# Kernel tuning notes

Measured on AMD Instinct MI355X. Metric: run time of the kernel, lower is better.

The kernel has to match this reference:

```python
"""One inference step (2 trunk layers) of an interleaved hybrid decoder serving a prompt group and a sample group with the same weights.

Layer i uses token mixer (i mod 2): layer 0 = chunked causal gMLP spatial gating (chunks of 128, 8 head groups), layer 1 = S5 complex-diagonal state-space layer (96 channel groups of 16, 64-dim complex state per group) + GELU/GLU. In every layer a 4-head cross-attention into 256 memory tokens runs in parallel with the mixer. One combined input projection gives [mixer columns | cross-attn queries | SiLU gate], the gate multiplies the concatenated branch outputs, one output projection maps back to D_MODEL. Sandwich RMSNorm (pre + post), post-norm output added to the residual.

Inputs:
  x_prompt (BATCH, SEQ, D_MODEL), x_sample (DEC_BATCH, DEC_SEQ, D_MODEL)
  cache_mem_k, cache_mem_v (DEPTH, DEC_BATCH, N_MEM, N_XHEADS, XHEAD_DIM)   memory keys/values of the sample group
  state_ssm_re, state_ssm_im (N_B_LAYERS, DEC_BATCH, SSM_GROUPS, SSM_STATE)  S5 state of the sample group
  mem_prompt (BATCH, N_MEM, D_MODEL), then the weights.
Outputs (tuple):
  y_prompt (BATCH, SEQ, D_MODEL)
  y_sample (DEC_BATCH, DEC_SEQ, D_MODEL)
  mem_k_prompt, mem_v_prompt (DEPTH, BATCH, N_MEM, N_XHEADS, XHEAD_DIM)
  ssm_prompt_re, ssm_prompt_im (N_B_LAYERS, BATCH, SSM_GROUPS, SSM_STATE)
  ssm_sample_re, ssm_sample_im (N_B_LAYERS, DEC_BATCH, SSM_GROUPS, SSM_STATE)
  chunk_v_sample (N_A_LAYERS, DEC_BATCH, DEC_SEQ, BRANCH)  normalised v rows of the new chunk
"""
import math
import jax, jax.numpy as jnp
from jax import lax

D_MODEL = 1024
BATCH = 8
SEQ = 2048
DEPTH = 2
DEC_BATCH = 128
DEC_SEQ = 4

N_MIXERS = 2
N_A_LAYERS = (DEPTH + N_MIXERS - 1) // N_MIXERS
N_B_LAYERS = DEPTH // N_MIXERS
BRANCH = 3 * D_MODEL // 2
N_XHEADS = 4
XHEAD_DIM = 128
XATT = N_XHEADS * XHEAD_DIM
MIX_WIDTH = BRANCH + XATT
N_MEM = 256
CHUNK = 128
A_GROUPS = 8
A_GDIM = BRANCH // A_GROUPS
SSM_GCH = 16
SSM_GROUPS = BRANCH // SSM_GCH
SSM_STATE = 64
DT_MIN = 1e-3
DT_MAX = 1e-1
EPS = 1e-6


def rms_norm(x, g):
    xf = x.astype(jnp.float32)
    y = xf * lax.rsqrt(jnp.mean(xf * xf, axis=-1, keepdims=True) + EPS)
    return (y * g.astype(jnp.float32)).astype(x.dtype)


def layer_norm(x, g, b):
    xf = x.astype(jnp.float32)
    mu = jnp.mean(xf, axis=-1, keepdims=True)
    var = jnp.mean(jnp.square(xf - mu), axis=-1, keepdims=True)
    y = (xf - mu) * lax.rsqrt(var + EPS) * g.astype(jnp.float32) + b.astype(jnp.float32)
    return y.astype(x.dtype)


def memory_kv(mem, g, w_k, w_v):
    m = rms_norm(mem, g)
    k = (m @ w_k).reshape(mem.shape[0], mem.shape[1], N_XHEADS, XHEAD_DIM)
    v = (m @ w_v).reshape(mem.shape[0], mem.shape[1], N_XHEADS, XHEAD_DIM)
    return k, v


def cross_attend(q, k, v):
    s = jnp.einsum("blhd,bmhd->bhlm", q.astype(jnp.float32), k.astype(jnp.float32)) * (XHEAD_DIM ** -0.5)
    p = jax.nn.softmax(s, axis=-1)
    o = jnp.einsum("bhlm,bmhd->blhd", p, v.astype(jnp.float32))
    return o.reshape(q.shape[0], q.shape[1], XATT).astype(q.dtype)


def chunk_gating(z_uv, ln_g, ln_b, w_s, b_s):
    uv = jax.nn.gelu(z_uv)
    u, v = uv[..., :BRANCH], uv[..., BRANCH:]
    v = layer_norm(v, ln_g, ln_b)
    bsz, l, _ = v.shape
    n = min(l, CHUNK)
    nc = l // n
    mask = jnp.tril(jnp.ones((n, n), dtype=bool))
    w = jnp.where(mask, w_s[:, :n, :n], jnp.zeros((), w_s.dtype))
    vc = v.reshape(bsz, nc, n, A_GROUPS, A_GDIM)
    mixed = jnp.einsum("gts,bcsgd->bctgd", w, vc) + jnp.transpose(b_s[:, :n])[:, :, None]
    return u * mixed.reshape(bsz, l, BRANCH), v


def _combine(e1, e2):
    a1, b1 = e1
    a2, b2 = e2
    return a1 * a2, a2 * b1 + b2


def s5_branch(u, h0, lam_re, lam_im, log_dt, b_re, b_im, c_re, c_im, d, w_glu, b_glu):
    f32 = jnp.float32
    lam = lax.complex(lam_re.astype(f32), lam_im.astype(f32))
    dt = jnp.exp(log_dt.astype(f32))[:, None]
    lam_bar = jnp.exp(lam * dt)
    b_bar = ((lam_bar - 1.0) / lam)[..., None] * lax.complex(b_re.astype(f32), b_im.astype(f32))
    cr, ci = c_re.astype(f32), c_im.astype(f32)
    dg = d.astype(f32).reshape(SSM_GROUPS, SSM_GCH)
    bsz, l, _ = u.shape
    n = min(l, CHUNK)
    nc = l // n
    u_blocks = u.astype(f32).reshape(bsz, nc, n, SSM_GROUPS, SSM_GCH).transpose(1, 2, 0, 3, 4)
    a = jnp.broadcast_to(lam_bar, (n, 1, SSM_GROUPS, SSM_STATE))

    def step(h, uc):
        bu = jnp.einsum("tbgc,gpc->tbgp", uc.astype(jnp.complex64), b_bar)
        a_cum, hs = lax.associative_scan(_combine, (a, bu), axis=0)
        hs = hs + a_cum * h[None]
        yc = (jnp.einsum("tbgp,gcp->tbgc", hs.real, cr)
              - jnp.einsum("tbgp,gcp->tbgc", hs.imag, ci) + dg * uc)
        return hs[-1], yc

    h_last, ys = lax.scan(step, h0, u_blocks)
    y = ys.transpose(2, 0, 1, 3, 4).reshape(bsz, l, BRANCH)
    y = jax.nn.gelu(y)
    y = y * jax.nn.sigmoid(y @ w_glu.astype(f32) + b_glu.astype(f32))
    return y.astype(u.dtype), h_last


def setup_inputs(seed: int = 0) -> dict:
    key = jax.random.key(seed)
    ks = jax.random.split(key, 32)
    f32 = jnp.float32
    nrm = lambda k, s, sc: jax.random.normal(k, s, f32) * sc
    in_a = 2 * BRANCH + XATT + MIX_WIDTH
    in_b = BRANCH + XATT + MIX_WIDTH
    lam_im = jnp.broadcast_to(math.pi * jnp.arange(SSM_STATE, dtype=f32), (N_B_LAYERS, SSM_GROUPS, SSM_STATE))
    return {
        "x_prompt": nrm(ks[0], (BATCH, SEQ, D_MODEL), 1.0),
        "x_sample": nrm(ks[1], (DEC_BATCH, DEC_SEQ, D_MODEL), 1.0),
        "cache_mem_k": nrm(ks[2], (DEPTH, DEC_BATCH, N_MEM, N_XHEADS, XHEAD_DIM), 1.0),
        "cache_mem_v": nrm(ks[3], (DEPTH, DEC_BATCH, N_MEM, N_XHEADS, XHEAD_DIM), 1.0),
        "state_ssm_re": nrm(ks[4], (N_B_LAYERS, DEC_BATCH, SSM_GROUPS, SSM_STATE), 0.5),
        "state_ssm_im": nrm(ks[5], (N_B_LAYERS, DEC_BATCH, SSM_GROUPS, SSM_STATE), 0.5),
        "mem_prompt": nrm(ks[6], (BATCH, N_MEM, D_MODEL), 1.0),
        "w_in_a": nrm(ks[7], (N_A_LAYERS, D_MODEL, in_a), D_MODEL ** -0.5),
        "ln_v_g": 1.0 + nrm(ks[8], (N_A_LAYERS, BRANCH), 0.02),
        "ln_v_b": nrm(ks[9], (N_A_LAYERS, BRANCH), 0.02),
        "w_spatial": nrm(ks[10], (N_A_LAYERS, A_GROUPS, CHUNK, CHUNK), CHUNK ** -0.5),
        "b_spatial": 1.0 + nrm(ks[11], (N_A_LAYERS, A_GROUPS, CHUNK), 0.02),
        "w_in_b": nrm(ks[12], (N_B_LAYERS, D_MODEL, in_b), D_MODEL ** -0.5),
        "ssm_lambda_re": -0.5 * jnp.exp(nrm(ks[13], (N_B_LAYERS, SSM_GROUPS, SSM_STATE), 0.05)),
        "ssm_lambda_im": lam_im + nrm(ks[14], (N_B_LAYERS, SSM_GROUPS, SSM_STATE), 0.01),
        "ssm_log_dt": jax.random.uniform(ks[15], (N_B_LAYERS, SSM_GROUPS), f32, math.log(DT_MIN), math.log(DT_MAX)),
        "ssm_b_re": nrm(ks[16], (N_B_LAYERS, SSM_GROUPS, SSM_STATE, SSM_GCH), (2 * SSM_GCH) ** -0.5),
        "ssm_b_im": nrm(ks[17], (N_B_LAYERS, SSM_GROUPS, SSM_STATE, SSM_GCH), (2 * SSM_GCH) ** -0.5),
        "ssm_c_re": nrm(ks[18], (N_B_LAYERS, SSM_GROUPS, SSM_GCH, SSM_STATE), (2 * SSM_STATE) ** -0.5),
        "ssm_c_im": nrm(ks[19], (N_B_LAYERS, SSM_GROUPS, SSM_GCH, SSM_STATE), (2 * SSM_STATE) ** -0.5),
        "ssm_d": nrm(ks[20], (N_B_LAYERS, BRANCH), 1.0),
        "w_glu": nrm(ks[21], (N_B_LAYERS, BRANCH, BRANCH), BRANCH ** -0.5),
        "b_glu": nrm(ks[22], (N_B_LAYERS, BRANCH), 0.01),
        "mem_norm_g": 1.0 + nrm(ks[23], (DEPTH, D_MODEL), 0.02),
        "w_mem_k": nrm(ks[24], (DEPTH, D_MODEL, XATT), D_MODEL ** -0.5),
        "w_mem_v": nrm(ks[25], (DEPTH, D_MODEL, XATT), D_MODEL ** -0.5),
        "w_out": nrm(ks[26], (DEPTH, MIX_WIDTH, D_MODEL), MIX_WIDTH ** -0.5),
        "pre_norm_g": 1.0 + nrm(ks[27], (DEPTH, D_MODEL), 0.02),
        "post_norm_g": 1.0 + nrm(ks[28], (DEPTH, D_MODEL), 0.02),
    }


def reference(x_prompt, x_sample, cache_mem_k, cache_mem_v, state_ssm_re, state_ssm_im, mem_prompt,
              w_in_a, ln_v_g, ln_v_b, w_spatial, b_spatial,
              w_in_b, ssm_lambda_re, ssm_lambda_im, ssm_log_dt, ssm_b_re, ssm_b_im, ssm_c_re, ssm_c_im,
              ssm_d, w_glu, b_glu,
              mem_norm_g, w_mem_k, w_mem_v, w_out, pre_norm_g, post_norm_g):
    f32 = jnp.float32

    def layer(i, x, k_mem, v_mem, h0):
        j = i // N_MIXERS
        h = rms_norm(x, pre_norm_g[i])
        if i % N_MIXERS == 0:
            z = h @ w_in_a[j]
            branch, extra = chunk_gating(z[..., :2 * BRANCH], ln_v_g[j], ln_v_b[j], w_spatial[j], b_spatial[j])
            off = 2 * BRANCH
        else:
            z = h @ w_in_b[j]
            branch, extra = s5_branch(z[..., :BRANCH], h0, ssm_lambda_re[j], ssm_lambda_im[j], ssm_log_dt[j],
                                      ssm_b_re[j], ssm_b_im[j], ssm_c_re[j], ssm_c_im[j], ssm_d[j],
                                      w_glu[j], b_glu[j])
            off = BRANCH
        q = z[..., off:off + XATT].reshape(x.shape[0], x.shape[1], N_XHEADS, XHEAD_DIM)
        att = cross_attend(q, k_mem, v_mem)
        mixed = jnp.concatenate([branch, att], axis=-1) * jax.nn.silu(z[..., off + XATT:])
        return x + rms_norm(mixed @ w_out[i], post_norm_g[i]), extra

    yp, ys = x_prompt, x_sample
    mk_p, mv_p, hp_re, hp_im, hs_re, hs_im, v_s = [], [], [], [], [], [], []
    for i in range(DEPTH):
        j = i // N_MIXERS
        kp, vp = memory_kv(mem_prompt, mem_norm_g[i], w_mem_k[i], w_mem_v[i])
        mk_p.append(kp)
        mv_p.append(vp)
        if i % N_MIXERS == 0:
            yp, _ = layer(i, yp, kp, vp, None)
            ys, v_rows = layer(i, ys, cache_mem_k[i], cache_mem_v[i], None)
            v_s.append(v_rows)
        else:
            h0p = jnp.zeros((x_prompt.shape[0], SSM_GROUPS, SSM_STATE), jnp.complex64)
            h0s = lax.complex(state_ssm_re[j].astype(f32), state_ssm_im[j].astype(f32))
            yp, hlp = layer(i, yp, kp, vp, h0p)
            ys, hls = layer(i, ys, cache_mem_k[i], cache_mem_v[i], h0s)
            hp_re.append(hlp.real)
            hp_im.append(hlp.imag)
            hs_re.append(hls.real)
            hs_im.append(hls.imag)

    return (yp, ys, jnp.stack(mk_p), jnp.stack(mv_p), jnp.stack(hp_re), jnp.stack(hp_im),
            jnp.stack(hs_re), jnp.stack(hs_im), jnp.stack(v_s))
```

## Files before the change

### kernel.hip

```cpp
#include <hip/hip_runtime.h>
#include <cstdio>
#include <cstdint>

#ifndef MK_N_LAUNCHES
#define MK_N_LAUNCHES 1
#endif

#define DI __device__ __forceinline__
#define GAS __attribute__((address_space(1)))
#define LAS __attribute__((address_space(3)))
typedef unsigned short bf16_t;
typedef short bf16x8 __attribute__((ext_vector_type(8)));
typedef float f32x4 __attribute__((ext_vector_type(4)));
typedef float f32x2 __attribute__((ext_vector_type(2)));
typedef unsigned u32x4 __attribute__((ext_vector_type(4)));
typedef unsigned u32x2 __attribute__((ext_vector_type(2)));

constexpr int D = 1024, NB_P = 8, T_P = 2048, MP = NB_P * T_P, NB_S = 128, T_S = 4, MS = NB_S * T_S, M = MP + MS;
constexpr int BR = 1536, XA = 512, MW = 2048, NA = 2 * BR + XA + MW  , NBW = BR + XA + MW  ;
constexpr int ZA = 2 * BR + 2 * XA;
constexpr int NMEM = 256, CH = 128, AG = 8, AD = 192, SG = 96, SC = 16, SP = 64, NH = 4, HD = 128;
constexpr int MMEM = NB_P * NMEM;
constexpr float EPS = 1e-6f;
constexpr size_t O_Y = 0, O_MK = (size_t)M * D, O_MV = O_MK + 2ull * MMEM * XA, O_HPR = O_MV + 2ull * MMEM * XA, O_HPI = O_HPR + (size_t)NB_P * SG * SP,
                 O_HSR = O_HPI + (size_t)NB_P * SG * SP, O_HSI = O_HSR + (size_t)NB_S * SG * SP, O_CV = O_HSI + (size_t)NB_S * SG * SP, O_END = O_CV + (size_t)MS * BR;
static_assert(O_END == 23953408ull, "output size");

constexpr size_t MiB = 1u << 20;
constexpr size_t WS_CTL = 0, CTL_ZERO_BYTES = 1 * MiB;
constexpr size_t WS_WINA = 2 * MiB;
constexpr size_t WS_WINB = 13 * MiB;
constexpr size_t WS_WGLU = 21 * MiB;
constexpr size_t WS_WOUT0 = 26 * MiB, WS_WOUT1 = 30 * MiB;
constexpr size_t WS_WMEM = 34 * MiB;
constexpr size_t WS_MEMN = 38 * MiB;
constexpr size_t WS_KVBF = 42 * MiB;
constexpr size_t WS_SMALL = 50 * MiB;
constexpr size_t WS_XN = 52 * MiB;
constexpr size_t WS_Z = 86 * MiB;
constexpr size_t WS_YG = WS_Z + (size_t)M * NBW * 2;
constexpr size_t WS_MIX = 268 * MiB;
constexpr size_t WS_OUT = 334 * MiB;
constexpr size_t WS_Y1 = 400 * MiB;
constexpr size_t WS_VT = 466 * MiB;
constexpr size_t WS_PART = 470 * MiB;
constexpr size_t WS_END = 486 * MiB;
static_assert(WS_Z + (size_t)M * NA * 2 <= WS_MIX && WS_YG + (size_t)M * BR * 2 <= WS_MIX && WS_XN + (size_t)M * D * 2 <= WS_Z, "ws map");
constexpr size_t SM_VSTAT = 0;
constexpr size_t SM_SS0 = SM_VSTAT + 2 * (size_t)M;
constexpr size_t SM_SS1 = SM_SS0 + M;
constexpr size_t SM_SS2 = SM_SS1 + M;
constexpr size_t SM_ZERO_END = SM_SS2 + M;
constexpr size_t SM_LB = SM_ZERO_END;
constexpr size_t SM_BB = SM_LB + (size_t)SG * SP * 2;
constexpr size_t SM_BBT = SM_BB + (size_t)SG * SP * SC * 2;
constexpr size_t SM_CT = SM_BBT + (size_t)SG * 128 * SC / 2;
constexpr size_t SM_END = SM_CT + (size_t)SG * 128 * SC / 2;
static_assert(SM_END * 4 <= 2 * MiB, "small region");
constexpr int CW_BAR = 4096;
constexpr int CW_SUB = 30720;
constexpr int CW_PANEL = 16384;
constexpr int KSPLIT = 8;

DI float bf2f(bf16_t v) { return __uint_as_float(((unsigned)v) << 16); }
DI unsigned f2bf(float f) { unsigned u = __float_as_uint(f); return (u + 0x7fffu + ((u >> 16) & 1u)) >> 16; }
DI unsigned pk2(float lo, float hi) { return f2bf(lo) | (f2bf(hi) << 16); }
DI float wave_sum(float v) {
#pragma unroll
    for (int o = 1; o < 64; o <<= 1) v += __shfl_xor(v, o);
    return v;
}
DI float wave_max(float v) {
#pragma unroll
    for (int o = 1; o < 64; o <<= 1) v = fmaxf(v, __shfl_xor(v, o));
    return v;
}
DI float gelu_tanh(float x) {
    const float t = x * (1.0f + 0.044715f * x * x);
    const float e = __builtin_amdgcn_exp2f(t * (-2.0f * 0.7978845608028654f * 1.4426950408889634f));
    return x * __builtin_amdgcn_rcpf(1.0f + e);
}
DI float silu_f(float x) { return x * __builtin_amdgcn_rcpf(1.0f + __builtin_amdgcn_exp2f(x * -1.4426950408889634f)); }
DI float sigmoid_f(float x) { return __builtin_amdgcn_rcpf(1.0f + __builtin_amdgcn_exp2f(x * -1.4426950408889634f)); }
#define LDS_WAIT() asm volatile("s_waitcnt lgkmcnt(0)" ::: "memory")
#define VM_WAIT() asm volatile("s_waitcnt vmcnt(0)" ::: "memory")

namespace pg8 {
constexpr int BM = 256, BK = 64, HALF = 128, HTB = HALF * BK * 2, STAGE_BYTES = 8 * HTB, NXCD = 8, WGM = 8;
__host__ __device__ __forceinline__ int lds_byte(int r, int c) { const int st = (r >> 4) * 2 + (c >> 5), rr = r & 15, cc = c & 31, ob = rr * 64 + cc * 2; return st * 1024 + (ob ^ (((ob >> 9) & 1) << 5)); }
__host__ __device__ __forceinline__ void stage_rc(int b, int& R, int& C) { const int st = b / 1024, sb = b % 1024, swz = sb ^ (((sb >> 9) & 1) << 5); R = (st >> 1) * 16 + swz / 64; C = (st & 1) * 32 + (swz % 64) / 2; }
__host__ __device__ __forceinline__ int perm32(int rho) { const int n = rho >> 4, i = rho & 15; return 8 * (i >> 2) + 4 * n + (i & 3); }

struct Unit { int pm, pn, gi, ks; };

struct MultiOrder {
    const bf16_t* A0; const bf16_t* B0; const bf16_t* A1; const bf16_t* B1;
    int nM0, nN0, nM1, nN1, n0, n1, ntot, G, c, KS, nt0, nt1, sf; size_t tstep, tstep1;
    DI void init(const bf16_t* a0, const bf16_t* b0, int M0, int N0, const bf16_t* a1, const bf16_t* b1, int M1, int N1, int K, int G_, int c_, int KS1 = 1) {
        A0 = a0; B0 = b0; A1 = a1; B1 = b1; nM0 = M0 / BM; nN0 = N0 / BM; nM1 = M1 / BM; nN1 = N1 / BM; n0 = nM0 * nN0; KS = KS1; n1 = nM1 * nN1 * KS1; ntot = n0 + n1; G = G_; c = c_; tstep = (size_t)BM * K * 2; tstep1 = tstep;
        nt0 = K / BK; nt1 = K / BK / KS1; sf = 0;
    }
    DI void init2k(const bf16_t* a0, const bf16_t* b0, int M0, int N0, int K0, const bf16_t* a1, const bf16_t* b1, int M1, int N1, int K1, int G_, int c_) {
        A0 = a0; B0 = b0; A1 = a1; B1 = b1; nM0 = M0 / BM; nN0 = N0 / BM; nM1 = M1 / BM; nN1 = N1 / BM; n0 = nM0 * nN0; KS = 1; n1 = nM1 * nN1; ntot = n0 + n1; G = G_; c = c_;
        tstep = (size_t)BM * K0 * 2; tstep1 = (size_t)BM * K1 * 2; nt0 = K0 / BK; nt1 = K1 / BK; sf = 1;
    }
    DI bool next(int i, Unit& u) const {
        const long L = (long)i * G + c; if (L >= ntot) return false;
        const int gi = sf ? ((L < n1) ? 1 : 0) : ((L >= n0) ? 1 : 0);
        const int w = gi ? (sf ? (int)L : (int)L - n0) : 0; const int ks1 = w % KS, t1 = w / KS, pn1 = t1 % (nN1 > 0 ? nN1 : 1), pm1 = t1 / (nN1 > 0 ? nN1 : 1);
        int wgid = gi ? 0 : (sf ? (int)L - n1 : (int)L); const int nM = nM0, nN = nN0, nwg = n0;
        { const int q = nwg / NXCD, r = nwg % NXCD, xcd = wgid % NXCD, off = wgid / NXCD; wgid = (xcd < r ? xcd * (q + 1) : r * (q + 1) + (xcd - r) * q) + off; }
        const int nig = WGM * nN, gid = wgid / nig, fm = gid * WGM, gsz = (nM - fm) < WGM ? (nM - fm) : WGM;
        const int pm0 = fm + ((wgid % nig) % gsz), pn0 = (wgid % nig) / gsz;
        u.pm = gi ? pm1 : pm0; u.pn = gi ? pn1 : pn0; u.gi = gi; u.ks = gi ? ks1 : 0; return true;
    }
    DI const char* baseA(const Unit& u) const { return (const char*)(u.gi ? A1 : A0) + (size_t)u.pm * (u.gi ? tstep1 : tstep) + (size_t)(u.ks * nt1) * (BK * 2); }
    DI const char* baseB(const Unit& u) const { return (const char*)(u.gi ? B1 : B0) + (size_t)u.pn * (u.gi ? tstep1 : tstep) + (size_t)(u.ks * nt1) * (BK * 2); }
    DI int ktiles(const Unit& u) const { return u.gi ? nt1 : nt0; }
};

DI unsigned cvt_pk_bf16(float lo, float hi) { unsigned r; asm volatile("v_cvt_pk_bf16_f32 %0, %1, %2" : "=v"(r) : "v"(lo), "v"(hi)); return r; }

template <class Epi, class Sched, bool ALIGN_EPI = false, bool SP2 = false>
DI void gemm_phase(LAS unsigned char* lds, const int K, const Sched& S, const Epi& E) {
    int tid_o = threadIdx.x; asm volatile("" : "+v"(tid_o));
    const int tid = tid_o, wid = __builtin_amdgcn_readfirstlane(tid >> 6), lane = tid & 63, wr = wid >> 2, wc = wid & 3, fr = lane & 15, fq = lane >> 4;
    unsigned voffA[2], voffB[2];
#pragma unroll
    for (int i = 0; i < 2; ++i) { int R, C; stage_rc(tid * 16 + i * 8192, R, C); const int Rb = Epi::PERM ? ((R & ~31) + perm32(R & 31)) : R;
        voffA[i] = (unsigned)(R * K + C) * 2u; voffB[i] = (unsigned)(Rb * K + C) * 2u; }
    const size_t kstep = (size_t)(BK * 2);
    const size_t hstep = (size_t)HALF * K * 2;
    const unsigned ldsw = (unsigned)wid * 1024u;
    const int aoff = lds_byte(wr * 64 + fr, fq * 8), boff = lds_byte(wc * 32 + fr, fq * 8);
#define PG8_SA(b, h) (((b) * 2 + (h)) * HTB)
#define PG8_SB(b, h) ((4 + (b) * 2 + (h)) * HTB)
#define PG8_STAGE(bufoff, gbase, voff) do { _Pragma("unroll") for (int _i = 0; _i < 2; ++_i) \
        __builtin_amdgcn_global_load_lds((const unsigned*)((const char*)(gbase) + (voff)[_i]), (LAS unsigned*)(lds + (bufoff) + ldsw + _i * 8192), 16, 0, 0); } while (0)
#define PG8_LDA(dst, b, h) do { _Pragma("unroll") for (int m = 0; m < 4; ++m) _Pragma("unroll") for (int k = 0; k < 2; ++k) dst[m][k] = *(const LAS bf16x8*)(lds + PG8_SA(b, h) + aoff + m * 2048 + k * 1024); } while (0)
#define PG8_LDB(dst, b, h) do { _Pragma("unroll") for (int n = 0; n < 2; ++n) _Pragma("unroll") for (int k = 0; k < 2; ++k) dst[n][k] = *(const LAS bf16x8*)(lds + PG8_SB(b, h) + boff + n * 2048 + k * 1024); } while (0)
#define PG8_MMA(ai, bj, At, Bt) do { __builtin_amdgcn_s_setprio(1); _Pragma("unroll") for (int m = 0; m < 4; ++m) _Pragma("unroll") for (int n = 0; n < 2; ++n) _Pragma("unroll") for (int k = 0; k < 2; ++k) \
        acc[ai][bj][m][n] = __builtin_amdgcn_mfma_f32_16x16x32_bf16(Bt[n][k], At[m][k], acc[ai][bj][m][n], 0, 0, 0); __builtin_amdgcn_s_setprio(0); } while (0)
#define PG8_WAIT_V(n) asm volatile("s_waitcnt vmcnt(" #n ")" ::: "memory")
#define PG8_WAIT_L(n) asm volatile("s_waitcnt lgkmcnt(" #n ")" ::: "memory")
#define PG8_BAR __builtin_amdgcn_s_barrier()
#define PG8_SCHED __builtin_amdgcn_sched_barrier(0)
    Unit cur, nxt; int ui = 0;
    if (!S.next(0, cur)) return;
    int nt = S.ktiles(cur);
    f32x4 acc[2][2][4][2];
#pragma unroll
    for (int a = 0; a < 2; ++a)
#pragma unroll
        for (int b = 0; b < 2; ++b)
#pragma unroll
            for (int m = 0; m < 4; ++m)
#pragma unroll
                for (int n = 0; n < 2; ++n) acc[a][b][m][n] = (f32x4){0.f, 0.f, 0.f, 0.f};
    bf16x8 At[4][2], B0[2][2], B1[2][2];
    const char* cA = S.baseA(cur); const char* cB = S.baseB(cur);
    if constexpr (SP2) {
        PG8_STAGE(PG8_SB(0, 0), cB, voffB); PG8_STAGE(PG8_SB(0, 1), cB + hstep, voffB); PG8_STAGE(PG8_SA(0, 0), cA, voffA); PG8_STAGE(PG8_SA(0, 1), cA + hstep, voffA);
        if (wr == 1) PG8_BAR;
        PG8_WAIT_V(2); PG8_BAR;
        PG8_STAGE(PG8_SB(1, 0), cB + kstep, voffB); PG8_STAGE(PG8_SA(1, 0), cA + kstep, voffA); PG8_STAGE(PG8_SB(1, 1), cB + hstep + kstep, voffB);
        PG8_WAIT_V(6); PG8_BAR;
    } else {
        PG8_STAGE(PG8_SB(0, 0), cB, voffB); PG8_STAGE(PG8_SA(0, 0), cA, voffA); PG8_STAGE(PG8_SB(0, 1), cB + hstep, voffB); PG8_STAGE(PG8_SA(0, 1), cA + hstep, voffA);
        if (wr == 1) PG8_BAR;
        PG8_WAIT_V(4); PG8_BAR;
        PG8_STAGE(PG8_SB(1, 0), cB + kstep, voffB); PG8_STAGE(PG8_SA(1, 0), cA + kstep, voffA); PG8_STAGE(PG8_SB(1, 1), cB + hstep + kstep, voffB);
        PG8_WAIT_V(6); PG8_BAR;
    }
    for (;;) {
        const bool has_next = S.next(ui + 1, nxt);
        const char* nA = has_next ? S.baseA(nxt) : cA; const char* nB = has_next ? S.baseB(nxt) : cB;
        for (int t = 0; t < nt; t += 2) {
            const bool last = (t == nt - 2);
            const char* a1 = cA + (size_t)(t + 1) * kstep;
            const char* a2 = last ? nA : cA + (size_t)(t + 2) * kstep; const char* b2 = last ? nB : cB + (size_t)(t + 2) * kstep;
            const char* a3 = a2 + kstep; const char* b3 = b2 + kstep;
            if constexpr (SP2) {
            PG8_LDB(B0, 0, 0); PG8_LDB(B1, 0, 1); PG8_SCHED; PG8_LDA(At, 0, 0); PG8_STAGE(PG8_SA(1, 1), a1 + hstep, voffA);
            PG8_WAIT_V(8); PG8_WAIT_L(0); PG8_BAR; PG8_MMA(0, 0, At, B0); PG8_MMA(0, 1, At, B1); PG8_BAR; PG8_SCHED;
            PG8_LDA(At, 0, 1); PG8_STAGE(PG8_SB(0, 0), b2, voffB); PG8_STAGE(PG8_SB(0, 1), b2 + hstep, voffB); PG8_STAGE(PG8_SA(0, 0), a2, voffA);
            PG8_WAIT_V(8); PG8_WAIT_L(0); PG8_BAR; PG8_MMA(1, 0, At, B0); PG8_MMA(1, 1, At, B1); PG8_BAR; PG8_SCHED;
            PG8_LDB(B0, 1, 0); PG8_LDB(B1, 1, 1); PG8_SCHED; PG8_LDA(At, 1, 0); PG8_STAGE(PG8_SA(0, 1), a2 + hstep, voffA);
            PG8_WAIT_V(8); PG8_WAIT_L(0); PG8_BAR; PG8_MMA(0, 0, At, B0); PG8_MMA(0, 1, At, B1); PG8_BAR; PG8_SCHED;
            PG8_LDA(At, 1, 1); PG8_STAGE(PG8_SB(1, 0), b3, voffB); PG8_STAGE(PG8_SB(1, 1), b3 + hstep, voffB); PG8_STAGE(PG8_SA(1, 0), a3, voffA);
            PG8_WAIT_V(8); PG8_WAIT_L(0); PG8_BAR; PG8_MMA(1, 0, At, B0); PG8_MMA(1, 1, At, B1); PG8_BAR; PG8_SCHED;
            } else {
            PG8_LDB(B0, 0, 0); PG8_SCHED; PG8_LDA(At, 0, 0); PG8_STAGE(PG8_SA(1, 1), a1 + hstep, voffA);
            PG8_WAIT_L(8); PG8_BAR; PG8_WAIT_L(0); PG8_MMA(0, 0, At, B0); PG8_BAR; PG8_SCHED;
            PG8_LDB(B1, 0, 1); PG8_STAGE(PG8_SB(0, 0), b2, voffB);
            PG8_BAR; PG8_WAIT_L(0); PG8_MMA(0, 1, At, B1); PG8_BAR;
            PG8_LDA(At, 0, 1); PG8_STAGE(PG8_SA(0, 0), a2, voffA);
            PG8_BAR; PG8_WAIT_L(0); PG8_MMA(1, 0, At, B0); PG8_BAR; PG8_SCHED;
            PG8_STAGE(PG8_SB(0, 1), b2 + hstep, voffB);
            PG8_WAIT_V(6); PG8_BAR; PG8_MMA(1, 1, At, B1); PG8_BAR;
            PG8_LDB(B0, 1, 0); PG8_SCHED; PG8_LDA(At, 1, 0); PG8_STAGE(PG8_SA(0, 1), a2 + hstep, voffA);
            PG8_WAIT_L(8); PG8_BAR; PG8_WAIT_L(0); PG8_MMA(0, 0, At, B0); PG8_BAR; PG8_SCHED;
            PG8_LDB(B1, 1, 1); PG8_STAGE(PG8_SB(1, 0), b3, voffB);
            PG8_BAR; PG8_WAIT_L(0); PG8_MMA(0, 1, At, B1); PG8_BAR;
            PG8_LDA(At, 1, 1); PG8_STAGE(PG8_SA(1, 0), a3, voffA);
            PG8_BAR; PG8_WAIT_L(0); PG8_MMA(1, 0, At, B0); PG8_BAR; PG8_SCHED;
            PG8_STAGE(PG8_SB(1, 1), b3 + hstep, voffB);
            PG8_WAIT_V(6); PG8_BAR; PG8_MMA(1, 1, At, B1); PG8_BAR;
            }
        }
        if constexpr (ALIGN_EPI) { if (wr == 0) PG8_BAR; }
        { int fr_ = fr, fq_ = fq; asm volatile("" : "+v"(fr_), "+v"(fq_)); E(acc, cur, wr, wc, fr_, fq_); }
        if (!has_next) break;
#pragma unroll
        for (int a = 0; a < 2; ++a)
#pragma unroll
            for (int b = 0; b < 2; ++b)
#pragma unroll
                for (int m = 0; m < 4; ++m)
#pragma unroll
                    for (int n = 0; n < 2; ++n) acc[a][b][m][n] = (f32x4){0.f, 0.f, 0.f, 0.f};
        cur = nxt; cA = nA; cB = nB; ++ui; nt = S.ktiles(cur);
        if constexpr (ALIGN_EPI) { if (wr == 1) PG8_BAR; }
    }
    PG8_WAIT_V(0);
    if constexpr (!ALIGN_EPI) { if (wr == 0) PG8_BAR; }
    PG8_BAR;
#undef PG8_SA
#undef PG8_SB
#undef PG8_STAGE
#undef PG8_LDA
#undef PG8_LDB
#undef PG8_MMA
#undef PG8_WAIT_V
#undef PG8_WAIT_L
#undef PG8_BAR
#undef PG8_SCHED
}
}
#ifndef PG8_SP2
#define PG8_SP2 true
#endif
#ifndef PG8_ALIGN
#define PG8_ALIGN true
#endif

struct EpiInProj {
    static constexpr bool PERM = true;
    bf16_t* Z; int ldz; float* vstat;
    int e_gelu, e_stat, e_q, q_is_raw;
    float qscale;
    float* out_mk; float* out_mv; bf16_t* kvbf; bf16_t* vtb; int fused_ug;
    DI void operator()(const f32x4 (&acc)[2][2][4][2], const pg8::Unit& u, int wr, int wc, int fr, int fq) const {
        const int row0 = u.pm * 256 + wr * 64 + fr, col0_ = u.pn * 256 + wc * 32 + 8 * fq;
        if (u.gi == 1) {
            const int n0 = u.pn * 256; const int layer = n0 >> 10, kv = (n0 >> 9) & 1, cb = (n0 & 511) + wc * 32 + 8 * fq;
            float* ob = (kv ? out_mv : out_mk) + (size_t)layer * MMEM * XA; bf16_t* kb = kvbf + (size_t)(layer * 2 + kv) * MMEM * XA;
#pragma unroll
            for (int ai = 0; ai < 2; ++ai)
#pragma unroll
                for (int m = 0; m < 4; ++m) { const size_t ro = (size_t)(row0 + ai * 128 + m * 16) * XA + cb;
#pragma unroll
                    for (int bj = 0; bj < 2; ++bj) { const f32x4 v0 = acc[ai][bj][m][0], v1 = acc[ai][bj][m][1];
                        *(f32x4*)(ob + ro + bj * 128) = v0; *(f32x4*)(ob + ro + bj * 128 + 4) = v1;
                        u32x4 w; w.x = pg8::cvt_pk_bf16(v0[0], v0[1]); w.y = pg8::cvt_pk_bf16(v0[2], v0[3]); w.z = pg8::cvt_pk_bf16(v1[0], v1[1]); w.w = pg8::cvt_pk_bf16(v1[2], v1[3]);
                        *(u32x4*)(kb + ro + bj * 128) = w;
                        if (kv) { const int rr = row0 + ai * 128 + m * 16, bb = rr >> 8, mm = rr & 255, cc = cb + bj * 128, hh = cc >> 7, d0 = cc & 127;
                            bf16_t* vt = vtb + ((size_t)((layer * NB_P + bb) * NH + hh) * HD + d0) * NMEM + mm;
#pragma unroll
                            for (int e = 0; e < 4; ++e) { vt[(size_t)e * NMEM] = (bf16_t)f2bf(v0[e]); vt[(size_t)(e + 4) * NMEM] = (bf16_t)f2bf(v1[e]); } } } }
            return;
        }
        if (fused_ug && u.pn < 12) {
            const int oc = u.pn * 128 + wc * 32 + 8 * fq;
#pragma unroll
            for (int ai = 0; ai < 2; ++ai)
#pragma unroll
                for (int m = 0; m < 4; ++m) { const int row = row0 + ai * 128 + m * 16; float o[8];
#pragma unroll
                    for (int e = 0; e < 4; ++e) { o[e] = gelu_tanh(acc[ai][0][m][0][e]) * silu_f(acc[ai][1][m][0][e]); o[4 + e] = gelu_tanh(acc[ai][0][m][1][e]) * silu_f(acc[ai][1][m][1][e]); }
                    u32x4 w; w.x = pg8::cvt_pk_bf16(o[0], o[1]); w.y = pg8::cvt_pk_bf16(o[2], o[3]); w.z = pg8::cvt_pk_bf16(o[4], o[5]); w.w = pg8::cvt_pk_bf16(o[6], o[7]);
                    *(u32x4*)(Z + (size_t)row * ldz + oc) = w; }
            return; }
        const int kind = (u.pn < e_gelu) ? (q_is_raw ? 0 : 1) : (u.pn < e_stat) ? 2 : (u.pn < e_q) ? 3 : 4;
        const int col0 = fused_ug ? (u.pn - 6) * 256 + wc * 32 + 8 * fq : col0_;
#pragma unroll
        for (int ai = 0; ai < 2; ++ai)
#pragma unroll
            for (int m = 0; m < 4; ++m) { const int row = row0 + ai * 128 + m * 16; bf16_t* rowp = Z + (size_t)row * ldz + col0; float s1 = 0.f, s2 = 0.f;
#pragma unroll
                for (int bj = 0; bj < 2; ++bj) { f32x4 v0 = acc[ai][bj][m][0], v1 = acc[ai][bj][m][1];
                    if (kind == 1 || kind == 2) {
#pragma unroll
                        for (int e = 0; e < 4; ++e) { v0[e] = gelu_tanh(v0[e]); v1[e] = gelu_tanh(v1[e]); }
                    } else if (kind == 3) { v0 = v0 * qscale; v1 = v1 * qscale; }
                    else if (kind == 4) {
#pragma unroll
                        for (int e = 0; e < 4; ++e) { v0[e] = silu_f(v0[e]); v1[e] = silu_f(v1[e]); }
                    }
                    if (kind == 2) {
#pragma unroll
                        for (int e = 0; e < 4; ++e) { s1 += v0[e] + v1[e]; s2 += v0[e] * v0[e] + v1[e] * v1[e]; }
                    }
                    u32x4 w; w.x = pg8::cvt_pk_bf16(v0[0], v0[1]); w.y = pg8::cvt_pk_bf16(v0[2], v0[3]); w.z = pg8::cvt_pk_bf16(v1[0], v1[1]); w.w = pg8::cvt_pk_bf16(v1[2], v1[3]);
                    *(u32x4*)(rowp + bj * 128) = w; }
                if (kind == 2) { s1 += __shfl_xor(s1, 16); s1 += __shfl_xor(s1, 32); s2 += __shfl_xor(s2, 16); s2 += __shfl_xor(s2, 32);
                    if (fq == 0) { atomicAdd(vstat + 2 * (size_t)row, s1); atomicAdd(vstat + 2 * (size_t)row + 1, s2); } }
            }
    }
};
struct EpiOut {
    static constexpr bool PERM = true;
    bf16_t* O; float* part;
    DI void operator()(const f32x4 (&acc)[2][2][4][2], const pg8::Unit& u, int wr, int wc, int fr, int fq) const {
        const int row0 = u.pm * 256 + wr * 64 + fr, col0 = u.pn * 256 + wc * 32 + 8 * fq;
        if (u.gi) { float* base = part + (size_t)u.ks * MS * D;
#pragma unroll
            for (int ai = 0; ai < 2; ++ai)
#pragma unroll
                for (int m = 0; m < 4; ++m) { const int row = row0 + ai * 128 + m * 16; float* rowp = base + (size_t)row * D + col0;
#pragma unroll
                    for (int bj = 0; bj < 2; ++bj) { *(f32x4*)(rowp + bj * 128) = acc[ai][bj][m][0]; *(f32x4*)(rowp + bj * 128 + 4) = acc[ai][bj][m][1]; } }
        } else {
#pragma unroll
            for (int ai = 0; ai < 2; ++ai)
#pragma unroll
                for (int m = 0; m < 4; ++m) { const int row = row0 + ai * 128 + m * 16; bf16_t* rowp = O + (size_t)row * D + col0;
#pragma unroll
                    for (int bj = 0; bj < 2; ++bj) { const f32x4 v0 = acc[ai][bj][m][0], v1 = acc[ai][bj][m][1];
                        u32x4 w; w.x = pg8::cvt_pk_bf16(v0[0], v0[1]); w.y = pg8::cvt_pk_bf16(v0[2], v0[3]); w.z = pg8::cvt_pk_bf16(v1[0], v1[1]); w.w = pg8::cvt_pk_bf16(v1[2], v1[3]);
                        *(u32x4*)(rowp + bj * 128) = w; } }
        }
    }
};
DI void st_wt(float* p, const f32x4 v) {
    __hip_atomic_store((unsigned long long*)p, (unsigned long long)__float_as_uint(v.x) | ((unsigned long long)__float_as_uint(v.y) << 32), __ATOMIC_RELAXED, __HIP_MEMORY_SCOPE_AGENT);
    __hip_atomic_store((unsigned long long*)(p + 2), (unsigned long long)__float_as_uint(v.z) | ((unsigned long long)__float_as_uint(v.w) << 32), __ATOMIC_RELAXED, __HIP_MEMORY_SCOPE_AGENT);
}
struct EpiOutFused {
    static constexpr bool PERM = true;
    const bf16_t* base; const float* gain; float* yout; float* ss; unsigned* cnt; float* part; unsigned* subdone;
    DI void operator()(const f32x4 (&acc)[2][2][4][2], const pg8::Unit& u, int wr, int wc, int fr, int fq) const {
        const int row0 = u.pm * 256 + wr * 64 + fr, col0 = u.pn * 256 + wc * 32 + 8 * fq;
        if (u.gi) { float* pb = part + (size_t)u.ks * MS * D;
#pragma unroll
            for (int ai = 0; ai < 2; ++ai)
#pragma unroll
                for (int m = 0; m < 4; ++m) { const int row = row0 + ai * 128 + m * 16; float* rowp = pb + (size_t)row * D + col0;
#pragma unroll
                    for (int bj = 0; bj < 2; ++bj) { *(f32x4*)(rowp + bj * 128) = acc[ai][bj][m][0]; *(f32x4*)(rowp + bj * 128 + 4) = acc[ai][bj][m][1]; } }
            return; }
#pragma unroll
        for (int ai = 0; ai < 2; ++ai)
#pragma unroll
            for (int m = 0; m < 4; ++m) { float s2 = 0.f;
#pragma unroll
                for (int bj = 0; bj < 2; ++bj) { const f32x4 v0 = acc[ai][bj][m][0], v1 = acc[ai][bj][m][1];
#pragma unroll
                    for (int e = 0; e < 4; ++e) s2 += v0[e] * v0[e] + v1[e] * v1[e]; }
                s2 += __shfl_xor(s2, 16); s2 += __shfl_xor(s2, 32);
                if (fq == 0) atomicAdd(ss + row0 + ai * 128 + m * 16, s2); }
        asm volatile("s_waitcnt vmcnt(0)" ::: "memory");
        unsigned* pc = cnt + 64 * u.pm;
        if (fr == 0 && fq == 0) __hip_atomic_fetch_add(pc, 1u, __ATOMIC_RELAXED, __HIP_MEMORY_SCOPE_AGENT);
        { unsigned sp = 0; while ((unsigned)__builtin_amdgcn_readfirstlane((int)__hip_atomic_load(pc, __ATOMIC_RELAXED, __HIP_MEMORY_SCOPE_AGENT)) < 32u) { __builtin_amdgcn_s_sleep(2); if (++sp > (1u << 22)) break; } }
        __builtin_amdgcn_fence(__ATOMIC_ACQUIRE, "agent");
        asm volatile("s_waitcnt vmcnt(0)" ::: "memory");
        f32x4 gv[2][2];
#pragma unroll
        for (int bj = 0; bj < 2; ++bj)
#pragma unroll
            for (int n = 0; n < 2; ++n) gv[bj][n] = *(const f32x4*)(gain + col0 + bj * 128 + 4 * n);
        float rsv[8];
#pragma unroll
        for (int k = 0; k < 8; ++k) rsv[k] = __hip_atomic_load(ss + row0 + (k >> 2) * 128 + (k & 3) * 16, __ATOMIC_RELAXED, __HIP_MEMORY_SCOPE_AGENT);
#pragma unroll
        for (int ai = 0; ai < 2; ++ai)
#pragma unroll
            for (int m = 0; m < 4; ++m) { const int row = row0 + ai * 128 + m * 16;
                const float rs = 1.0f / sqrtf(rsv[ai * 4 + m] * (1.f / D) + EPS);
#pragma unroll
                for (int bj = 0; bj < 2; ++bj) { const u32x4 bw = __builtin_nontemporal_load((const u32x4*)(base + (size_t)(u.pm * 4 + u.pn) * 65536 + (size_t)((wr * 4 + wc) * 512 + (fq * 16 + fr) * 8) + (size_t)(((ai * 4 + m) * 2 + bj) * 4096)));
                    const f32x4 b0 = {__uint_as_float(bw.x << 16), __uint_as_float(bw.x & 0xffff0000u), __uint_as_float(bw.y << 16), __uint_as_float(bw.y & 0xffff0000u)};
                    const f32x4 b1 = {__uint_as_float(bw.z << 16), __uint_as_float(bw.z & 0xffff0000u), __uint_as_float(bw.w << 16), __uint_as_float(bw.w & 0xffff0000u)};
                    float* op = yout + (size_t)row * D + col0 + bj * 128;
                    *(f32x4*)op = b0 + acc[ai][bj][m][0] * rs * gv[bj][0]; *(f32x4*)(op + 4) = b1 + acc[ai][bj][m][1] * rs * gv[bj][1]; } }
    }
};
struct EpiOutFused2 {
    static constexpr bool PERM = true;
    const float* xin; const float* gain; bf16_t* y1o; bf16_t* xn; float* ssa; float* ssb; unsigned* cnta; unsigned* cntb; float* part; unsigned* subdone;
    DI void operator()(const f32x4 (&accin)[2][2][4][2], const pg8::Unit& u, int wr, int wc, int fr, int fq) const {
        const int row0 = u.pm * 256 + wr * 64 + fr, col0 = u.pn * 256 + wc * 32 + 8 * fq;
        if (u.gi) { float* pb = part + (size_t)u.ks * MS * D;
#pragma unroll
            for (int ai = 0; ai < 2; ++ai)
#pragma unroll
                for (int m = 0; m < 4; ++m) { const int row = row0 + ai * 128 + m * 16; float* rowp = pb + (size_t)row * D + col0;
#pragma unroll
                    for (int bj = 0; bj < 2; ++bj) { *(f32x4*)(rowp + bj * 128) = accin[ai][bj][m][0]; *(f32x4*)(rowp + bj * 128 + 4) = accin[ai][bj][m][1]; } }
            return; }
        const size_t y1blk = (size_t)(u.pm * 4 + u.pn) * 65536 + (size_t)((wr * 4 + wc) * 512 + (fq * 16 + fr) * 8);
        f32x4 acc[2][2][4][2];
#pragma unroll
        for (int ai = 0; ai < 2; ++ai)
#pragma unroll
            for (int bj = 0; bj < 2; ++bj)
#pragma unroll
                for (int m = 0; m < 4; ++m)
#pragma unroll
                    for (int n = 0; n < 2; ++n) acc[ai][bj][m][n] = accin[ai][bj][m][n];
#pragma unroll
        for (int ai = 0; ai < 2; ++ai)
#pragma unroll
            for (int m = 0; m < 4; ++m) { float s2 = 0.f;
#pragma unroll
                for (int bj = 0; bj < 2; ++bj) { const f32x4 v0 = acc[ai][bj][m][0], v1 = acc[ai][bj][m][1];
#pragma unroll
                    for (int e = 0; e < 4; ++e) s2 += v0[e] * v0[e] + v1[e] * v1[e]; }
                s2 += __shfl_xor(s2, 16); s2 += __shfl_xor(s2, 32);
                if (fq == 0) atomicAdd(ssa + row0 + ai * 128 + m * 16, s2); }
        asm volatile("s_waitcnt vmcnt(0)" ::: "memory");
        unsigned* pa = cnta + 64 * u.pm; unsigned* pb2 = cntb + 64 * u.pm;
        if (fr == 0 && fq == 0) __hip_atomic_fetch_add(pa, 1u, __ATOMIC_RELAXED, __HIP_MEMORY_SCOPE_AGENT);
        { unsigned sp = 0; while ((unsigned)__builtin_amdgcn_readfirstlane((int)__hip_atomic_load(pa, __ATOMIC_RELAXED, __HIP_MEMORY_SCOPE_AGENT)) < 32u) { __builtin_amdgcn_s_sleep(2); if (++sp > (1u << 22)) break; } }
        __builtin_amdgcn_fence(__ATOMIC_ACQUIRE, "agent");
        asm volatile("s_waitcnt vmcnt(0)" ::: "memory");
        f32x4 gv[2][2];
#pragma unroll
        for (int bj = 0; bj < 2; ++bj)
#pragma unroll
            for (int n = 0; n < 2; ++n) gv[bj][n] = *(const f32x4*)(gain + col0 + bj * 128 + 4 * n);
        float rsv[8];
#pragma unroll
        for (int k = 0; k < 8; ++k) rsv[k] = __hip_atomic_load(ssa + row0 + (k >> 2) * 128 + (k & 3) * 16, __ATOMIC_RELAXED, __HIP_MEMORY_SCOPE_AGENT);
#pragma unroll
        for (int ai = 0; ai < 2; ++ai)
#pragma unroll
            for (int m = 0; m < 4; ++m) { const int row = row0 + ai * 128 + m * 16;
                const float rs = 1.0f / sqrtf(rsv[ai * 4 + m] * (1.f / D) + EPS);
                float s2 = 0.f;
#pragma unroll
                for (int bj = 0; bj < 2; ++bj) { const float* xp = xin + (size_t)row * D + col0 + bj * 128;
                    const f32x4 y0 = __builtin_nontemporal_load((const f32x4*)xp) + acc[ai][bj][m][0] * rs * gv[bj][0], y1v = __builtin_nontemporal_load((const f32x4*)(xp + 4)) + acc[ai][bj][m][1] * rs * gv[bj][1];
                    acc[ai][bj][m][0] = y0; acc[ai][bj][m][1] = y1v;
                    u32x4 w; w.x = pg8::cvt_pk_bf16(y0[0], y0[1]); w.y = pg8::cvt_pk_bf16(y0[2], y0[3]); w.z = pg8::cvt_pk_bf16(y1v[0], y1v[1]); w.w = pg8::cvt_pk_bf16(y1v[2], y1v[3]);
                    *(u32x4*)(y1o + y1blk + (size_t)(((ai * 4 + m) * 2 + bj) * 4096)) = w;
#pragma unroll
                    for (int e = 0; e < 4; ++e) s2 += y0[e] * y0[e] + y1v[e] * y1v[e]; }
                s2 += __shfl_xor(s2, 16); s2 += __shfl_xor(s2, 32);
                if (fq == 0) atomicAdd(ssb + row, s2); }
        asm volatile("s_waitcnt vmcnt(0)" ::: "memory");
        if (fr == 0 && fq == 0) __hip_atomic_fetch_add(pb2, 1u, __ATOMIC_RELAXED, __HIP_MEMORY_SCOPE_AGENT);
        { unsigned sp = 0; while ((unsigned)__builtin_amdgcn_readfirstlane((int)__hip_atomic_load(pb2, __ATOMIC_RELAXED, __HIP_MEMORY_SCOPE_AGENT)) < 32u) { __builtin_amdgcn_s_sleep(2); if (++sp > (1u << 22)) break; } }
#pragma unroll
        for (int k = 0; k < 8; ++k) rsv[k] = __hip_atomic_load(ssb + row0 + (k >> 2) * 128 + (k & 3) * 16, __ATOMIC_RELAXED, __HIP_MEMORY_SCOPE_AGENT);
#pragma unroll
        for (int ai = 0; ai < 2; ++ai)
#pragma unroll
            for (int m = 0; m < 4; ++m) { const int row = row0 + ai * 128 + m * 16;
                const float rs1 = 1.0f / sqrtf(rsv[ai * 4 + m] * (1.f / D) + EPS);
#pragma unroll
                for (int bj = 0; bj < 2; ++bj) { const f32x4 y0 = acc[ai][bj][m][0] * rs1, y1v = acc[ai][bj][m][1] * rs1;
                    u32x4 w; w.x = pg8::cvt_pk_bf16(y0[0], y0[1]); w.y = pg8::cvt_pk_bf16(y0[2], y0[3]); w.z = pg8::cvt_pk_bf16(y1v[0], y1v[1]); w.w = pg8::cvt_pk_bf16(y1v[2], y1v[3]);
                    *(u32x4*)(xn + (size_t)row * D + col0 + bj * 128) = w; } }
    }
};
struct EpiGlu {
    static constexpr bool PERM = true;
    const bf16_t* YG; const bf16_t* Z1; const float* bglu; bf16_t* MIX;
    DI void operator()(const f32x4 (&acc)[2][2][4][2], const pg8::Unit& u, int wr, int wc, int fr, int fq) const {
        const int row0 = u.pm * 256 + wr * 64 + fr, col0 = u.pn * 256 + wc * 32 + 8 * fq;
        f32x4 bv[2][2];
#pragma unroll
        for (int bj = 0; bj < 2; ++bj)
#pragma unroll
            for (int n = 0; n < 2; ++n) bv[bj][n] = *(const f32x4*)(bglu + col0 + bj * 128 + 4 * n);
#pragma unroll
        for (int ai = 0; ai < 2; ++ai)
#pragma unroll
            for (int m = 0; m < 4; ++m) { const int row = row0 + ai * 128 + m * 16;
#pragma unroll
                for (int bj = 0; bj < 2; ++bj) { const int col = col0 + bj * 128;
                    const u32x4 yg = *(const u32x4*)(YG + (size_t)row * BR + col); const u32x4 sg = *(const u32x4*)(Z1 + (size_t)row * NBW + (BR + XA) + col);
                    const f32x4 v0 = acc[ai][bj][m][0] + bv[bj][0], v1 = acc[ai][bj][m][1] + bv[bj][1];
                    float o[8]; const float a8[8] = {v0[0], v0[1], v0[2], v0[3], v1[0], v1[1], v1[2], v1[3]};
#pragma unroll
                    for (int e = 0; e < 4; ++e) { const unsigned yw = yg[e], sw = sg[e];
                        const float y0 = __uint_as_float(yw << 16), y1 = __uint_as_float(yw & 0xffff0000u), g0 = __uint_as_float(sw << 16), g1 = __uint_as_float(sw & 0xffff0000u);
                        o[2 * e] = y0 * sigmoid_f(a8[2 * e]) * g0; o[2 * e + 1] = y1 * sigmoid_f(a8[2 * e + 1]) * g1; }
                    u32x4 w; w.x = pg8::cvt_pk_bf16(o[0], o[1]); w.y = pg8::cvt_pk_bf16(o[2], o[3]); w.z = pg8::cvt_pk_bf16(o[4], o[5]); w.w = pg8::cvt_pk_bf16(o[6], o[7]);
                    *(u32x4*)(MIX + (size_t)row * MW + col) = w; } }
    }
};

#define XB_TMO      128
#define XB_XCNT(j)  (256  + 64 * (j))
#define XB_XSUB(j)  (1280 + 64 * (j))
#define XB_XGEN(j)  (2304 + 64 * (j))
#define XB_TOP      3328
#define XB_TOPGEN   3392
#define XCD_BAR_WORDS 3456
#define XB_SPIN_CAP (1u << 18)
DI unsigned xb_ld(unsigned* p)              { return __hip_atomic_load(p, __ATOMIC_RELAXED, __HIP_MEMORY_SCOPE_AGENT); }
DI unsigned xb_add(unsigned* p, unsigned v) { return __hip_atomic_fetch_add(p, v, __ATOMIC_RELAXED, __HIP_MEMORY_SCOPE_AGENT); }
DI unsigned xb_xcc_id() { return (unsigned)__builtin_amdgcn_s_getreg((3 << 11) | 20) & 0xFu; }
#define XB_SPIN(cond, bar) do { unsigned _sp = 0; while (cond) { __builtin_amdgcn_s_sleep(1); \
    if ((++_sp & 255u) == 0u) { if (xb_ld(&(bar)[XB_TMO])) break; if (_sp > XB_SPIN_CAP) { atomicAdd(&(bar)[XB_TMO], 1u); break; } } } } while (0)
struct XcdBarrier { unsigned* bar; unsigned x; volatile LAS unsigned* st; };
DI XcdBarrier xcd_barrier_post(unsigned* bar, volatile LAS unsigned* st) {
    XcdBarrier b; b.bar = bar; b.x = xb_xcc_id(); b.st = st;
    if (threadIdx.x == 0) (void)xb_add(&bar[XB_XCNT(b.x)], 1u);
    return b;
}
DI void xcd_barrier_complete(unsigned* bar, unsigned x, unsigned& nloc, unsigned& nx) {
    const unsigned G = gridDim.x * gridDim.y * gridDim.z;
    unsigned sum, cnt, mine, sp = 0u;
    for (;;) {
        sum = 0u; cnt = 0u; mine = 0u;
#pragma unroll
        for (unsigned j = 0; j < 16; ++j) { const unsigned c = xb_ld(&bar[XB_XCNT(j)]); sum += c; cnt += (c > 0u) ? 1u : 0u; mine = (j == x) ? c : mine; }
        if (sum == G) break;
        __builtin_amdgcn_s_sleep(1);
        if ((++sp & 255u) == 0u) { if (xb_ld(&bar[XB_TMO])) break; if (sp > XB_SPIN_CAP) { atomicAdd(&bar[XB_TMO], 1u); break; } }
    }
    nloc = mine > 0u ? mine : 1u; nx = cnt > 0u ? cnt : 1u;
}
DI void xcd_barrier(const XcdBarrier& b) {
    asm volatile("s_waitcnt vmcnt(0)" ::: "memory");
    __syncthreads();
    if (threadIdx.x == 0) {
        unsigned* bar = b.bar;
        __builtin_amdgcn_s_waitcnt(0);
        unsigned nloc = b.st[0], nx = b.st[1];
        if (nloc == 0u) { xcd_barrier_complete(bar, b.x, nloc, nx); b.st[0] = nloc; b.st[1] = nx; }
        const unsigned old = xb_add(&bar[XB_XSUB(b.x)], 1u);
        const unsigned gen = old / nloc;
        if (old + 1u == (gen + 1u) * nloc) {
            __builtin_amdgcn_fence(__ATOMIC_RELEASE, "agent");
            asm volatile("s_waitcnt vmcnt(0)" ::: "memory");
            const unsigned og = xb_add(&bar[XB_TOP], 1u);
            const unsigned tg = og / nx;
            if (og + 1u == (tg + 1u) * nx) xb_add(&bar[XB_TOPGEN], 1u);
            else XB_SPIN(xb_ld(&bar[XB_TOPGEN]) == tg, bar);
            __builtin_amdgcn_fence(__ATOMIC_ACQUIRE, "agent");
            xb_add(&bar[XB_XGEN(b.x)], 1u);
            asm volatile("s_waitcnt vmcnt(0)" ::: "memory");
        } else {
            XB_SPIN(xb_ld(&bar[XB_XGEN(b.x)]) == gen, bar);
            __builtin_amdgcn_fence(__ATOMIC_ACQUIRE, "agent");
            asm volatile("s_waitcnt vmcnt(0)" ::: "memory");
        }
    }
    __syncthreads();
}

DI void publish_wg(unsigned* cnt) {
    if (threadIdx.x == 0) {
        __builtin_amdgcn_fence(__ATOMIC_RELEASE, "agent");
        asm volatile("s_waitcnt vmcnt(0)" ::: "memory");
        __hip_atomic_fetch_add(cnt, 1u, __ATOMIC_RELAXED, __HIP_MEMORY_SCOPE_AGENT);
    }
}
DI void wait_subunits(unsigned* cnt, const unsigned need) {
    if (threadIdx.x == 0) { unsigned sp = 0;
        while (__hip_atomic_load(cnt, __ATOMIC_RELAXED, __HIP_MEMORY_SCOPE_AGENT) < need) { __builtin_amdgcn_s_sleep(2); if (++sp > (1u << 22)) break; }
        __builtin_amdgcn_fence(__ATOMIC_ACQUIRE, "agent");
        asm volatile("s_waitcnt vmcnt(0)" ::: "memory"); }
    __syncthreads();
}
struct Args {
    const float* in[29]; float* out; unsigned char* ws; int ph_lo, ph_hi, li, pad;
};
constexpr int NWAVES = 8, NTHR = NWAVES * 64;
constexpr int RING_BYTES = 131072, MISC_OFF = RING_BYTES + 320, LDS_BYTES = 147456;

DI void p0_transpose_item(const float* W, const float* gk, int K, int N, bf16_t* WT, int row_off, LAS float* scr, int item, int lane_in) {
    int lane_o = lane_in; asm volatile("" : "+v"(lane_o)); const int lane = lane_o;
    const int nblk = N / 32, kb = item / nblk, nb = item % nblk, k0 = 64 * kb, n0 = 32 * nb;
    const int kq = lane >> 3, c4 = 4 * (lane & 7);
    f32x4 v[8];
#pragma unroll
    for (int i = 0; i < 8; ++i) v[i] = __builtin_nontemporal_load((const f32x4*)(W + (size_t)(k0 + 8 * i + kq) * N + n0 + c4));
#pragma unroll
    for (int i = 0; i < 8; ++i) { const int kk = 8 * i + kq; const float gg = gk ? gk[k0 + kk] : 1.0f; LAS float* d = scr + kk * 33 + c4;
        d[0] = v[i].x * gg; d[1] = v[i].y * gg; d[2] = v[i].z * gg; d[3] = v[i].w * gg; }
    LDS_WAIT();
    const int c = lane & 7;
#pragma unroll
    for (int j = 0; j < 4; ++j) { const int n = (lane >> 3) + 8 * j; const LAS float* s = scr + (8 * c) * 33 + n;
        u32x4 o; o.x = pk2(s[0 * 33], s[1 * 33]); o.y = pk2(s[2 * 33], s[3 * 33]); o.z = pk2(s[4 * 33], s[5 * 33]); o.w = pk2(s[6 * 33], s[7 * 33]);
        *(u32x4*)(WT + (size_t)(row_off + n0 + n) * K + k0 + 8 * c) = o; }
    LDS_WAIT();
}
DI void rms_row_to_bf16(const float* xrow, bf16_t* orow, int lane) {
    const f32x4* xr = (const f32x4*)xrow + lane;
    f32x4 v[4]; float s = 0.f;
#pragma unroll
    for (int j = 0; j < 4; ++j) { v[j] = xr[64 * j]; s += (v[j].x * v[j].x + v[j].y * v[j].y) + (v[j].z * v[j].z + v[j].w * v[j].w); }
    const float rs = 1.0f / sqrtf(wave_sum(s) * (1.f / D) + EPS);
    unsigned long long* o8 = (unsigned long long*)orow + lane;
#pragma unroll
    for (int j = 0; j < 4; ++j) o8[64 * j] = (unsigned long long)pk2(v[j].x * rs, v[j].y * rs) | ((unsigned long long)pk2(v[j].z * rs, v[j].w * rs) << 32);
}

DI void attn_naive(const bf16_t* Zb, int ldz, int qoff, int goff, const bf16_t* kbf, const bf16_t* vbf, const float* ck, const float* cv, bf16_t* MIX, LAS float* wscr, int gw, int NGW, int lane) {
    LAS float* qs = wscr; LAS float* ps = wscr + 128;
    for (int item = MP * NH + gw; item < M * NH; item += NGW) {
        const int row = item >> 2, h = item & 3;
        const bf16_t* zr = Zb + (size_t)row * ldz;
        { const unsigned qw = *(const unsigned*)(zr + qoff + h * HD + 2 * lane); qs[2 * lane] = __uint_as_float(qw << 16); qs[2 * lane + 1] = __uint_as_float(qw & 0xffff0000u); }
        LDS_WAIT();
        float sc[4];
        if (row < MP) {
            const int b = row >> 11; const bf16_t* kb = kbf + (size_t)(b * NMEM) * XA + h * HD;
#pragma unroll
            for (int kk = 0; kk < 4; ++kk) { const bf16_t* kr = kb + (size_t)(lane + 64 * kk) * XA; float a = 0.f;
#pragma unroll 2
                for (int d8 = 0; d8 < 16; ++d8) { const u32x4 kw = *(const u32x4*)(kr + 8 * d8); const LAS float* q = qs + 8 * d8;
#pragma unroll
                    for (int e = 0; e < 4; ++e) { a += q[2 * e] * __uint_as_float(kw[e] << 16); a += q[2 * e + 1] * __uint_as_float(kw[e] & 0xffff0000u); } }
                sc[kk] = a; }
        } else {
            const int b = (row - MP) >> 2; const float* kb = ck + (size_t)(b * NMEM) * XA + h * HD;
#pragma unroll
            for (int kk = 0; kk < 4; ++kk) { const float* kr = kb + (size_t)(lane + 64 * kk) * XA; float a = 0.f;
#pragma unroll 4
                for (int d4 = 0; d4 < 32; ++d4) { const f32x4 kw = *(const f32x4*)(kr + 4 * d4); const LAS float* q = qs + 4 * d4;
                    a += q[0] * kw.x + q[1] * kw.y + q[2] * kw.z + q[3] * kw.w; }
                sc[kk] = a; }
        }
        const float mx = wave_max(fmaxf(fmaxf(sc[0], sc[1]), fmaxf(sc[2], sc[3])));
        float sum = 0.f;
#pragma unroll
        for (int kk = 0; kk < 4; ++kk) { const float p = __builtin_amdgcn_exp2f((sc[kk] - mx) * 1.4426950408889634f); sum += p; ps[lane + 64 * kk] = p; }
        sum = wave_sum(sum);
        LDS_WAIT();
        float o0 = 0.f, o1 = 0.f;
        if (row < MP) {
            const int b = row >> 11; const bf16_t* vb = vbf + (size_t)(b * NMEM) * XA + h * HD + 2 * lane;
#pragma unroll 8
            for (int m = 0; m < NMEM; ++m) { const unsigned vw = *(const unsigned*)(vb + (size_t)m * XA); const float p = ps[m]; o0 += p * __uint_as_float(vw << 16); o1 += p * __uint_as_float(vw & 0xffff0000u); }
        } else {
            const int b = (row - MP) >> 2; const float* vb = cv + (size_t)(b * NMEM) * XA + h * HD + 2 * lane;
#pragma unroll 8
            for (int m = 0; m < NMEM; ++m) { const f32x2 vw = *(const f32x2*)(vb + (size_t)m * XA); const float p = ps[m]; o0 += p * vw.x; o1 += p * vw.y; }
        }
        const float inv = 1.0f / sum;
        const unsigned gwd = *(const unsigned*)(zr + goff + h * HD + 2 * lane);
        o0 *= inv * __uint_as_float(gwd << 16); o1 *= inv * __uint_as_float(gwd & 0xffff0000u);
        *(unsigned*)(MIX + (size_t)row * MW + BR + h * HD + 2 * lane) = pk2(o0, o1);
        LDS_WAIT();
    }
}


typedef float f32x16 __attribute__((ext_vector_type(16)));
typedef __bf16 bf16x2_t __attribute__((ext_vector_type(2)));
DI unsigned cvtpk(float lo, float hi) { f32x2 v = {lo, hi}; bf16x2_t b = __builtin_convertvector(v, bf16x2_t); return __builtin_bit_cast(unsigned, b); }
DI void attn_prompt_unit(const bf16_t* Zb, const int ldz, const int qoff, const int goff, const bf16_t* Kpl, const bf16_t* VTl, bf16_t* MIXp, LAS unsigned char* lds, const int unit, const int tid_in, const int wave, const int lane_in) {
    const int b = unit >> 5, h = (unit >> 3) & 3, qb = unit & 7;
    __syncthreads();
    {
        int tid_o = tid_in; asm volatile("" : "+v"(tid_o)); const int tid = tid_o;
        const bf16_t* kg = Kpl + (size_t)(b * NMEM) * XA + h * HD;
        const bf16_t* vg = VTl + (size_t)((b * NH + h) * HD) * NMEM;
#pragma unroll
        for (int i = 0; i < 8; ++i) { const int cid = tid + NTHR * i; const int row = cid >> 4, c = cid & 15;
            const u32x4 v = *(const u32x4*)(kg + (size_t)row * XA + c * 8);
            *(LAS u32x4*)(lds + row * 256 + ((c ^ (row & 15)) << 4)) = v; }
#pragma unroll
        for (int i = 0; i < 8; ++i) { const int cid = tid + NTHR * i; const int row = cid >> 5, c = cid & 31;
            const u32x4 v = *(const u32x4*)(vg + (size_t)row * NMEM + c * 8);
            *(LAS u32x4*)(lds + 65536 + row * 512 + ((c ^ (row & 15)) << 4)) = v; }
    }
    __syncthreads();
    int lane_o = lane_in; asm volatile("" : "+v"(lane_o)); const int lane = lane_o;
    const int qi = lane & 31, hh = lane >> 5;
    const int row = b * T_P + qb * 256 + wave * 32 + qi;
    const bf16_t* zr = Zb + (size_t)row * ldz;
    bf16x8 qf[8];
#pragma unroll
    for (int ks = 0; ks < 8; ++ks) qf[ks] = *(const bf16x8*)(zr + qoff + h * HD + 16 * ks + 8 * hh);
    const int pi = (qi & ~12) | ((qi & 4) << 1) | ((qi & 8) >> 1);
    int kb[8];
#pragma unroll
    for (int ks = 0; ks < 8; ++ks) kb[ks] = pi * 256 + (((2 * ks + hh) ^ (pi & 15)) << 4);
    int vb[8];
#pragma unroll
    for (int j = 0; j < 8; ++j) vb[j] = 65536 + qi * 512 + (((2 * j + hh) ^ (qi & 15)) << 4);
    f32x16 sacc[8];
#pragma unroll
    for (int T = 0; T < 8; ++T) {
#pragma unroll
        for (int r = 0; r < 16; ++r) sacc[T][r] = 0.f;
#pragma unroll
        for (int ks = 0; ks < 8; ++ks) { const bf16x8 kf = *(const LAS bf16x8*)(lds + kb[ks] + T * 8192);
            sacc[T] = __builtin_amdgcn_mfma_f32_32x32x16_bf16(kf, qf[ks], sacc[T], 0, 0, 0); }
    }
    float mx = -3.0e38f;
#pragma unroll
    for (int T = 0; T < 8; ++T)
#pragma unroll
        for (int r = 0; r < 16; ++r) mx = fmaxf(mx, sacc[T][r]);
    mx = fmaxf(mx, __shfl_xor(mx, 32));
    float sum = 0.f;
#pragma unroll
    for (int T = 0; T < 8; ++T)
#pragma unroll
        for (int r = 0; r < 16; ++r) { const float p = __builtin_amdgcn_exp2f((sacc[T][r] - mx) * 1.4426950408889634f); sacc[T][r] = p; sum += p; }
    sum += __shfl_xor(sum, 32);
    const float inv = 1.0f / sum;
    f32x16 oacc[4];
#pragma unroll
    for (int dt = 0; dt < 4; ++dt)
#pragma unroll
        for (int r = 0; r < 16; ++r) oacc[dt][r] = 0.f;
#pragma unroll
    for (int T = 0; T < 8; ++T)
#pragma unroll
        for (int s2 = 0; s2 < 2; ++s2) {
            u32x4 pw; pw.x = cvtpk(sacc[T][8 * s2 + 0], sacc[T][8 * s2 + 1]); pw.y = cvtpk(sacc[T][8 * s2 + 2], sacc[T][8 * s2 + 3]);
            pw.z = cvtpk(sacc[T][8 * s2 + 4], sacc[T][8 * s2 + 5]); pw.w = cvtpk(sacc[T][8 * s2 + 6], sacc[T][8 * s2 + 7]);
            const bf16x8 pf = __builtin_bit_cast(bf16x8, pw);
#pragma unroll
            for (int dt = 0; dt < 4; ++dt) {
                const bf16x8 vf = *(const LAS bf16x8*)(lds + vb[(T & 3) * 2 + s2] + (T >> 2) * 256 + dt * 16384);
                oacc[dt] = __builtin_amdgcn_mfma_f32_32x32x16_bf16(vf, pf, oacc[dt], 0, 0, 0); }
        }
    bf16_t* mr = MIXp + (size_t)row * MW + BR + h * HD;
#pragma unroll
    for (int dt = 0; dt < 4; ++dt)
#pragma unroll
        for (int g4 = 0; g4 < 4; ++g4) { const int d0 = 32 * dt + 8 * g4 + 4 * hh;
            const u32x2 gw2 = *(const u32x2*)(zr + goff + h * HD + d0);
            const float o0 = oacc[dt][4 * g4 + 0] * inv * __uint_as_float(gw2.x << 16), o1 = oacc[dt][4 * g4 + 1] * inv * __uint_as_float(gw2.x & 0xffff0000u);
            const float o2 = oacc[dt][4 * g4 + 2] * inv * __uint_as_float(gw2.y << 16), o3 = oacc[dt][4 * g4 + 3] * inv * __uint_as_float(gw2.y & 0xffff0000u);
            u32x2 w; w.x = cvtpk(o0, o1); w.y = cvtpk(o2, o3);
            *(u32x2*)(mr + d0) = w; }
}

DI void team_sync(volatile LAS unsigned* ctr, const unsigned target, const int lane) {
    LDS_WAIT();
    if (lane == 0) __hip_atomic_fetch_add((LAS unsigned*)ctr, 1u, __ATOMIC_RELAXED, __HIP_MEMORY_SCOPE_WORKGROUP);
    while (*ctr < target) { __builtin_amdgcn_s_sleep(1); }
    asm volatile("" ::: "memory");
}
DI void attn_prompt_unit4(const bf16_t* Zb, const int ldz, const int qoff, const int goff, const bf16_t* Kpl, const bf16_t* VTl, bf16_t* MIXp, LAS unsigned char* lds, volatile LAS unsigned* ctr, const unsigned epoch,
                          const int unit, const int t4_in, const int w4, const int lane_in) {
    const int b = unit >> 5, h = (unit >> 3) & 3, qb = unit & 7;
    {
        int t4_o = t4_in; asm volatile("" : "+v"(t4_o)); const int t4 = t4_o;
        const bf16_t* kg = Kpl + (size_t)(b * NMEM) * XA + h * HD;
        const bf16_t* vg = VTl + (size_t)((b * NH + h) * HD) * NMEM;
#pragma unroll
        for (int half = 0; half < 2; ++half) {
            u32x4 v[8];
#pragma unroll
            for (int i = 0; i < 8; ++i) { const int cid = t4 + 256 * (8 * half + i); const int row = cid >> 4, c = cid & 15; v[i] = *(const u32x4*)(kg + (size_t)row * XA + c * 8); }
#pragma unroll
            for (int i = 0; i < 8; ++i) { const int cid = t4 + 256 * (8 * half + i); const int row = cid >> 4, c = cid & 15; *(LAS u32x4*)(lds + row * 256 + ((c ^ (row & 15)) << 4)) = v[i]; }
        }
#pragma unroll
        for (int half = 0; half < 2; ++half) {
            u32x4 v[8];
#pragma unroll
            for (int i = 0; i < 8; ++i) { const int cid = t4 + 256 * (8 * half + i); const int row = cid >> 5, c = cid & 31; v[i] = *(const u32x4*)(vg + (size_t)row * NMEM + c * 8); }
#pragma unroll
            for (int i = 0; i < 8; ++i) { const int cid = t4 + 256 * (8 * half + i); const int row = cid >> 5, c = cid & 31; *(LAS u32x4*)(lds + 65536 + row * 512 + ((c ^ (row & 15)) << 4)) = v[i]; }
        }
    }
    team_sync(ctr, 8u * epoch + 4u, lane_in);
#pragma unroll 1
    for (int j = 0; j < 2; ++j) {
        int lane_o = lane_in; asm volatile("" : "+v"(lane_o)); const int lane = lane_o;
        const int qi = lane & 31, hh = lane >> 5;
        const int row = b * T_P + qb * 256 + (w4 + 4 * j) * 32 + qi;
        const bf16_t* zr = Zb + (size_t)row * ldz;
        bf16x8 qf[8];
#pragma unroll
        for (int ks = 0; ks < 8; ++ks) qf[ks] = *(const bf16x8*)(zr + qoff + h * HD + 16 * ks + 8 * hh);
        const int pi = (qi & ~12) | ((qi & 4) << 1) | ((qi & 8) >> 1);
        const int kbase = pi * 256, kx = pi & 15, vbase = 65536 + qi * 512, vx = qi & 15;
        f32x16 sacc[8];
#define AU_LDK(KF, T) do { _Pragma("unroll") for (int ks = 0; ks < 8; ++ks) KF[ks] = *(const LAS bf16x8*)(lds + kbase + (((2 * ks + hh) ^ kx) << 4) + (T) * 8192); } while (0)
#define AU_QK(KF, T) do { _Pragma("unroll") for (int r = 0; r < 16; ++r) sacc[T][r] = 0.f; \
            _Pragma("unroll") for (int ks = 0; ks < 8; ++ks) sacc[T] = __builtin_amdgcn_mfma_f32_32x32x16_bf16(KF[ks], qf[ks], sacc[T], 0, 0, 0); } while (0)
        { bf16x8 kfA[8], kfB[8];
          AU_LDK(kfA, 0);
#pragma unroll
          for (int T = 0; T < 8; T += 2) {
              AU_LDK(kfB, T + 1); __builtin_amdgcn_sched_barrier(0); AU_QK(kfA, T); __builtin_amdgcn_sched_barrier(0);
              if (T + 2 < 8) AU_LDK(kfA, T + 2);
              __builtin_amdgcn_sched_barrier(0); AU_QK(kfB, T + 1); __builtin_amdgcn_sched_barrier(0);
          } }
#undef AU_QK
#undef AU_LDK
        float mx = -3.0e38f;
#pragma unroll
        for (int T = 0; T < 8; ++T)
#pragma unroll
            for (int r = 0; r < 16; ++r) mx = fmaxf(mx, sacc[T][r]);
        mx = fmaxf(mx, __shfl_xor(mx, 32));
        float sum = 0.f;
#pragma unroll
        for (int T = 0; T < 8; ++T)
#pragma unroll
            for (int r = 0; r < 16; ++r) { const float p = __builtin_amdgcn_exp2f((sacc[T][r] - mx) * 1.4426950408889634f); sacc[T][r] = p; sum += p; }
        sum += __shfl_xor(sum, 32);
        const float inv = 1.0f / sum;
        f32x16 oacc[4];
#pragma unroll
        for (int dt = 0; dt < 4; ++dt)
#pragma unroll
            for (int r = 0; r < 16; ++r) oacc[dt][r] = 0.f;
#define AU_LDV(VF, TS) do { _Pragma("unroll") for (int dt = 0; dt < 4; ++dt) VF[dt] = *(const LAS bf16x8*)(lds + vbase + (((2 * ((((TS) >> 1) & 3) * 2 + ((TS) & 1)) + hh) ^ vx) << 4) + ((TS) >> 3) * 256 + dt * 16384); } while (0)
#define AU_PV(VF, TS) do { const int T_ = (TS) >> 1, s2_ = (TS) & 1; \
            u32x4 pw; pw.x = cvtpk(sacc[T_][8 * s2_ + 0], sacc[T_][8 * s2_ + 1]); pw.y = cvtpk(sacc[T_][8 * s2_ + 2], sacc[T_][8 * s2_ + 3]); \
            pw.z = cvtpk(sacc[T_][8 * s2_ + 4], sacc[T_][8 * s2_ + 5]); pw.w = cvtpk(sacc[T_][8 * s2_ + 6], sacc[T_][8 * s2_ + 7]); \
            const bf16x8 pf = __builtin_bit_cast(bf16x8, pw); \
            _Pragma("unroll") for (int dt = 0; dt < 4; ++dt) oacc[dt] = __builtin_amdgcn_mfma_f32_32x32x16_bf16(VF[dt], pf, oacc[dt], 0, 0, 0); } while (0)
        { bf16x8 vfA[4], vfB[4];
          AU_LDV(vfA, 0);
#pragma unroll
          for (int ts = 0; ts < 16; ts += 2) {
              AU_LDV(vfB, ts + 1); __builtin_amdgcn_sched_barrier(0); AU_PV(vfA, ts); __builtin_amdgcn_sched_barrier(0);
              if (ts + 2 < 16) AU_LDV(vfA, ts + 2);
              __builtin_amdgcn_sched_barrier(0); AU_PV(vfB, ts + 1); __builtin_amdgcn_sched_barrier(0);
          } }
#undef AU_PV
#undef AU_LDV
        bf16_t* mr = MIXp + (size_t)row * MW + BR + h * HD;
#pragma unroll
        for (int dt = 0; dt < 4; ++dt)
#pragma unroll
            for (int g4 = 0; g4 < 4; ++g4) { const int d0 = 32 * dt + 8 * g4 + 4 * hh;
                const u32x2 gw2 = *(const u32x2*)(zr + goff + h * HD + d0);
                const float o0 = oacc[dt][4 * g4 + 0] * inv * __uint_as_float(gw2.x << 16), o1 = oacc[dt][4 * g4 + 1] * inv * __uint_as_float(gw2.x & 0xffff0000u);
                const float o2 = oacc[dt][4 * g4 + 2] * inv * __uint_as_float(gw2.y << 16), o3 = oacc[dt][4 * g4 + 3] * inv * __uint_as_float(gw2.y & 0xffff0000u);
                u32x2 w; w.x = cvtpk(o0, o1); w.y = cvtpk(o2, o3);
                *(u32x2*)(mr + d0) = w; }
    }
    team_sync(ctr, 8u * epoch + 8u, lane_in);
}

DI void attn_prompt_unit_kv(const bf16_t* Zb, const int ldz, const int qoff, const int goff, const bf16_t* Kpl, const bf16_t* VTl, bf16_t* MIXp, LAS unsigned char* buf, volatile LAS unsigned* ctr, const unsigned epoch,
                            const int unit, const int t4_in, const int w4, const int lane_in) {
    const int b = unit >> 6, h = (unit >> 4) & 3, qb = unit & 15;
    int t4_o = t4_in, lane_o = lane_in; asm volatile("" : "+v"(t4_o), "+v"(lane_o)); const int t4 = t4_o, lane = lane_o;
    {   const bf16_t* kg = Kpl + (size_t)(b * NMEM) * XA + h * HD;
#pragma unroll
        for (int half = 0; half < 2; ++half) {
            u32x4 v[8];
#pragma unroll
            for (int i = 0; i < 8; ++i) { const int cid = t4 + 256 * (8 * half + i); const int row = cid >> 4, c = cid & 15; v[i] = *(const u32x4*)(kg + (size_t)row * XA + c * 8); }
#pragma unroll
            for (int i = 0; i < 8; ++i) { const int cid = t4 + 256 * (8 * half + i); const int row = cid >> 4, c = cid & 15; *(LAS u32x4*)(buf + row * 256 + ((c ^ (row & 15)) << 4)) = v[i]; }
        }
    }
    team_sync(ctr, 16u * epoch + 4u, lane);
    const int qi = lane & 31, hh = lane >> 5;
    const int row = b * T_P + qb * 128 + w4 * 32 + qi;
    const bf16_t* zr = Zb + (size_t)row * ldz;
    f32x16 sacc[8];
    {
        bf16x8 qf[8];
#pragma unroll
        for (int ks = 0; ks < 8; ++ks) qf[ks] = *(const bf16x8*)(zr + qoff + h * HD + 16 * ks + 8 * hh);
        const int pi = (qi & ~12) | ((qi & 4) << 1) | ((qi & 8) >> 1);
        const int kbase = pi * 256, kx = pi & 15;
#define AU_LDK(KF, T) do { _Pragma("unroll") for (int ks = 0; ks < 8; ++ks) KF[ks] = *(const LAS bf16x8*)(buf + kbase + (((2 * ks + hh) ^ kx) << 4) + (T) * 8192); } while (0)
#define AU_QK(KF, T) do { _Pragma("unroll") for (int r = 0; r < 16; ++r) sacc[T][r] = 0.f; \
            _Pragma("unroll") for (int ks = 0; ks < 8; ++ks) sacc[T] = __builtin_amdgcn_mfma_f32_32x32x16_bf16(KF[ks], qf[ks], sacc[T], 0, 0, 0); } while (0)
        { bf16x8 kfA[8], kfB[8];
          AU_LDK(kfA, 0);
#pragma unroll
          for (int T = 0; T < 8; T += 2) {
              AU_LDK(kfB, T + 1); __builtin_amdgcn_sched_barrier(0); AU_QK(kfA, T); __builtin_amdgcn_sched_barrier(0);
              if (T + 2 < 8) AU_LDK(kfA, T + 2);
              __builtin_amdgcn_sched_barrier(0); AU_QK(kfB, T + 1); __builtin_amdgcn_sched_barrier(0);
          } }
#undef AU_QK
#undef AU_LDK
    }
    team_sync(ctr, 16u * epoch + 8u, lane);
    {   const bf16_t* vg = VTl + (size_t)((b * NH + h) * HD) * NMEM;
#pragma unroll
        for (int half = 0; half < 2; ++half) {
            u32x4 v[8];
#pragma unroll
            for (int i = 0; i < 8; ++i) { const int cid = t4 + 256 * (8 * half + i); const int rw = cid >> 5, c = cid & 31; v[i] = *(const u32x4*)(vg + (size_t)rw * NMEM + c * 8); }
#pragma unroll
            for (int i = 0; i < 8; ++i) { const int cid = t4 + 256 * (8 * half + i); const int rw = cid >> 5, c = cid & 31; *(LAS u32x4*)(buf + rw * 512 + ((c ^ (rw & 15)) << 4)) = v[i]; }
        }
    }
    float mx = -3.0e38f;
#pragma unroll
    for (int T = 0; T < 8; ++T)
#pragma unroll
        for (int r = 0; r < 16; ++r) mx = fmaxf(mx, sacc[T][r]);
    mx = fmaxf(mx, __shfl_xor(mx, 32));
    float sum = 0.f;
#pragma unroll
    for (int T = 0; T < 8; ++T)
#pragma unroll
        for (int r = 0; r < 16; ++r) { const float p = __builtin_amdgcn_exp2f((sacc[T][r] - mx) * 1.4426950408889634f); sacc[T][r] = p; sum += p; }
    sum += __shfl_xor(sum, 32);
    const float inv = 1.0f / sum;
    team_sync(ctr, 16u * epoch + 12u, lane);
    f32x16 oacc[4];
#pragma unroll
    for (int dt = 0; dt < 4; ++dt)
#pragma unroll
        for (int r = 0; r < 16; ++r) oacc[dt][r] = 0.f;
    const int vbase = qi * 512, vx = qi & 15;
#define AU_LDV(VF, TS) do { _Pragma("unroll") for (int dt = 0; dt < 4; ++dt) VF[dt] = *(const LAS bf16x8*)(buf + vbase + (((2 * ((((TS) >> 1) & 3) * 2 + ((TS) & 1)) + hh) ^ vx) << 4) + ((TS) >> 3) * 256 + dt * 16384); } while (0)
#define AU_PV(VF, TS) do { const int T_ = (TS) >> 1, s2_ = (TS) & 1; \
            u32x4 pw; pw.x = cvtpk(sacc[T_][8 * s2_ + 0], sacc[T_][8 * s2_ + 1]); pw.y = cvtpk(sacc[T_][8 * s2_ + 2], sacc[T_][8 * s2_ + 3]); \
            pw.z = cvtpk(sacc[T_][8 * s2_ + 4], sacc[T_][8 * s2_ + 5]); pw.w = cvtpk(sacc[T_][8 * s2_ + 6], sacc[T_][8 * s2_ + 7]); \
            const bf16x8 pf = __builtin_bit_cast(bf16x8, pw); \
            _Pragma("unroll") for (int dt = 0; dt < 4; ++dt) oacc[dt] = __builtin_amdgcn_mfma_f32_32x32x16_bf16(VF[dt], pf, oacc[dt], 0, 0, 0); } while (0)
        { bf16x8 vfA[4], vfB[4];
          AU_LDV(vfA, 0);
#pragma unroll
          for (int ts = 0; ts < 16; ts += 2) {
              AU_LDV(vfB, ts + 1); __builtin_amdgcn_sched_barrier(0); AU_PV(vfA, ts); __builtin_amdgcn_sched_barrier(0);
              if (ts + 2 < 16) AU_LDV(vfA, ts + 2);
              __builtin_amdgcn_sched_barrier(0); AU_PV(vfB, ts + 1); __builtin_amdgcn_sched_barrier(0);
          } }
#undef AU_PV
#undef AU_LDV
    team_sync(ctr, 16u * epoch + 16u, lane);
    bf16_t* mr = MIXp + (size_t)row * MW + BR + h * HD;
#pragma unroll
    for (int dt = 0; dt < 4; ++dt)
#pragma unroll
        for (int g4 = 0; g4 < 4; ++g4) { const int d0 = 32 * dt + 8 * g4 + 4 * hh;
            const u32x2 gw2 = *(const u32x2*)(zr + goff + h * HD + d0);
            const float o0 = oacc[dt][4 * g4 + 0] * inv * __uint_as_float(gw2.x << 16), o1 = oacc[dt][4 * g4 + 1] * inv * __uint_as_float(gw2.x & 0xffff0000u);
            const float o2 = oacc[dt][4 * g4 + 2] * inv * __uint_as_float(gw2.y << 16), o3 = oacc[dt][4 * g4 + 3] * inv * __uint_as_float(gw2.y & 0xffff0000u);
            u32x2 w; w.x = cvtpk(o0, o1); w.y = cvtpk(o2, o3);
            *(u32x2*)(mr + d0) = w; }
}

typedef short s16x4 __attribute__((ext_vector_type(4)));
DI s16x4 tr_read16(const LAS unsigned char* p) { return __builtin_amdgcn_ds_read_tr16_b64_v4i16((LAS s16x4*)p); }
template <bool SAMPLE>
DI void s5_item(const bf16_t* Z1, const bf16_t* bbt, const bf16_t* ctt, const float* lbt, const float* dvec, const float* h0re, const float* h0im, float* hout_re, float* hout_im, bf16_t* YGp,
                LAS unsigned char* img, const int item, const int lane_in) {
    int lane_o = lane_in; asm volatile("" : "+v"(lane_o)); const int lane = lane_o;
    const int n = lane & 31, hh = lane >> 5, i16 = lane & 15, G4 = lane >> 4;
    const int g = SAMPLE ? item >> 4 : item >> 2, sub = SAMPLE ? (item & 15) : (item & 3);
    bf16x8 bfrag[4], cfrag[4];
#pragma unroll
    for (int j = 0; j < 4; ++j) { bfrag[j] = *(const bf16x8*)(bbt + ((size_t)g * 128 + 32 * j + n) * SC + 8 * hh); cfrag[j] = *(const bf16x8*)(ctt + ((size_t)g * SC + i16) * 128 + 32 * j + 8 * G4); }
    bf16x8 ifrag;
#pragma unroll
    for (int e = 0; e < 8; ++e) ifrag[e] = (n == 8 * hh + e) ? (short)0x3f80 : (short)0;
    bf16x8 dfrag; { const float dv = dvec[g * SC + i16];
#pragma unroll
        for (int e = 0; e < 8; ++e) dfrag[e] = (8 * G4 + e == i16) ? (short)f2bf(dv) : (short)0; }
    const float lbr0 = lbt[2 * (g * SP + n)], lbi0 = lbt[2 * (g * SP + n) + 1], lbr1 = lbt[2 * (g * SP + 32 + n)], lbi1 = lbt[2 * (g * SP + 32 + n) + 1];
    const int ha = (n >> 2) & 1, ra = (n & 3) + 4 * (n >> 3);
    int rowA, rowE[2];
    if (SAMPLE) { rowA = MP + (8 * sub + 4 * ha + (ra >> 2)) * T_S + (ra & 3); }
    else { rowA = (2 * sub + ha) * T_P + ra; }
#pragma unroll
    for (int rt = 0; rt < 2; ++rt) { const int rho = 16 * rt + i16, he = (rho >> 2) & 1, re = (rho & 3) + 4 * (rho >> 3);
        rowE[rt] = SAMPLE ? MP + (8 * sub + 4 * he + (re >> 2)) * T_S + (re & 3) : (2 * sub + he) * T_P + re; }
    const bf16_t* ua = Z1 + (size_t)rowA * NBW + g * SC + 8 * hh;
    bf16_t* yo0 = YGp + (size_t)rowE[0] * BR + g * SC + 4 * G4; bf16_t* yo1 = YGp + (size_t)rowE[1] * BR + g * SC + 4 * G4;
    const LAS unsigned char* trb = img + (8 * G4 + (i16 >> 2)) * 72 + 8 * (i16 & 3);
    LAS unsigned char* wrb = img + n * 72 + 8 * hh;
    float hr0 = 0.f, hi0 = 0.f, hr1 = 0.f, hi1 = 0.f;
    float s0r[4], s0i[4], s1r[4], s1i[4];
    if (SAMPLE) {
#pragma unroll
        for (int q = 0; q < 4; ++q) { const size_t o = ((size_t)(8 * sub + 4 * hh + q) * SG + g) * SP; s0r[q] = h0re[o + n]; s0i[q] = h0im[o + n]; s1r[q] = h0re[o + 32 + n]; s1i[q] = h0im[o + 32 + n]; }
    }
#define S5_STEP(UB, YO) do { \
        f32x16 T[5]; \
        _Pragma("unroll") for (int j = 0; j < 5; ++j) { \
            _Pragma("unroll") for (int r = 0; r < 16; ++r) T[j][r] = 0.f; \
            T[j] = __builtin_amdgcn_mfma_f32_32x32x16_bf16(UB, j < 4 ? bfrag[j] : ifrag, T[j], 0, 0, 0); } \
        _Pragma("unroll") for (int r = 0; r < 16; ++r) { \
            if (SAMPLE && (r & 3) == 0) { hr0 = s0r[r >> 2]; hi0 = s0i[r >> 2]; hr1 = s1r[r >> 2]; hi1 = s1i[r >> 2]; } \
            const float nr0 = fmaf(lbr0, hr0, fmaf(-lbi0, hi0, T[0][r])), ni0 = fmaf(lbr0, hi0, fmaf(lbi0, hr0, T[2][r])); \
            const float nr1 = fmaf(lbr1, hr1, fmaf(-lbi1, hi1, T[1][r])), ni1 = fmaf(lbr1, hi1, fmaf(lbi1, hr1, T[3][r])); \
            hr0 = nr0; hi0 = ni0; hr1 = nr1; hi1 = ni1; T[0][r] = nr0; T[2][r] = ni0; T[1][r] = nr1; T[3][r] = ni1; \
            if (SAMPLE && (r & 3) == 3) { const int b = 8 * sub + 4 * hh + (r >> 2); const size_t o = ((size_t)b * SG + g) * SP; \
                hout_re[o + n] = hr0; hout_im[o + n] = hi0; hout_re[o + 32 + n] = hr1; hout_im[o + 32 + n] = hi1; } \
        } \
        _Pragma("unroll") for (int j = 0; j < 5; ++j) \
            _Pragma("unroll") for (int gq = 0; gq < 4; ++gq) { u32x2 w; w.x = cvtpk(T[j][4 * gq], T[j][4 * gq + 1]); w.y = cvtpk(T[j][4 * gq + 2], T[j][4 * gq + 3]); \
                *(LAS u32x2*)(wrb + j * 2304 + 16 * gq) = w; } \
        LDS_WAIT(); \
        f32x4 ya[2]; \
        _Pragma("unroll") for (int rt = 0; rt < 2; ++rt) ya[rt] = (f32x4){0.f, 0.f, 0.f, 0.f}; \
        _Pragma("unroll") for (int kq = 0; kq < 5; ++kq) \
            _Pragma("unroll") for (int rt = 0; rt < 2; ++rt) { const s16x4 lo = tr_read16(trb + kq * 2304 + rt * 32), hi = tr_read16(trb + kq * 2304 + rt * 32 + 288); \
                const bf16x8 hb = __builtin_shufflevector(lo, hi, 0, 1, 2, 3, 4, 5, 6, 7); \
                ya[rt] = __builtin_amdgcn_mfma_f32_16x16x32_bf16(kq < 4 ? cfrag[kq] : dfrag, hb, ya[rt], 0, 0, 0); } \
        LDS_WAIT(); \
        _Pragma("unroll") for (int rt = 0; rt < 2; ++rt) { \
            const float y0 = gelu_tanh(ya[rt][0]), y1 = gelu_tanh(ya[rt][1]), y2 = gelu_tanh(ya[rt][2]), y3 = gelu_tanh(ya[rt][3]); \
            YO[rt].x = cvtpk(y0, y1); YO[rt].y = cvtpk(y2, y3); } \
    } while (0)
#define S5_LOAD4(U, GI) do { _Pragma("unroll") for (int q4 = 0; q4 < 4; ++q4) U[q4] = *(const bf16x8*)(ua + (size_t)((GI) * 4 + q4) * 16 * NBW); } while (0)
#define S5_STORE4(Y, GI) do { _Pragma("unroll") for (int q4 = 0; q4 < 4; ++q4) { *(u32x2*)(yo0 + (size_t)((GI) * 4 + q4) * 16 * BR) = Y[q4][0]; *(u32x2*)(yo1 + (size_t)((GI) * 4 + q4) * 16 * BR) = Y[q4][1]; } } while (0)
#define S5_GROUP(UC, UN, YP, YC, GI) do { \
        { const int gn = ((GI) + 1 < NGRP) ? (GI) + 1 : NGRP - 1; S5_LOAD4(UN, gn); } \
        if ((GI) > 0) S5_STORE4(YP, (GI) - 1); \
        __builtin_amdgcn_sched_barrier(0); \
        S5_STEP(UC[0], YC[0]); S5_STEP(UC[1], YC[1]); S5_STEP(UC[2], YC[2]); S5_STEP(UC[3], YC[3]); \
    } while (0)
    if (SAMPLE) { bf16x8 u1 = *(const bf16x8*)ua; u32x2 ysmp[2]; S5_STEP(u1, ysmp); *(u32x2*)yo0 = ysmp[0]; *(u32x2*)yo1 = ysmp[1]; }
    else {
        constexpr int NGRP = T_P / 64;
        bf16x8 uA[4], uB[4]; u32x2 yA[4][2], yB[4][2];
        S5_LOAD4(uA, 0);
#pragma unroll 1
        for (int gi = 0; gi < NGRP; gi += 2) { S5_GROUP(uA, uB, yB, yA, gi); S5_GROUP(uB, uA, yA, yB, gi + 1); }
        S5_STORE4(yB, NGRP - 1);
    }
#undef S5_GROUP
#undef S5_STORE4
#undef S5_LOAD4
#undef S5_STEP
    if (!SAMPLE) { const size_t o = ((size_t)(2 * sub + hh) * SG + g) * SP;
        hout_re[o + n] = hr0; hout_im[o + n] = hi0; hout_re[o + 32 + n] = hr1; hout_im[o + 32 + n] = hi1; }
}


DI void s5_item_split(const bf16_t* Z1, const bf16_t* bbt, const bf16_t* ctt, const float* lbt, const float* dvec, float* hout_re, float* hout_im, bf16_t* YGp,
                      LAS unsigned char* img2, volatile LAS unsigned* flags, const int item, const int r, const int lane_in) {
    int lane_o = lane_in; asm volatile("" : "+v"(lane_o)); const int lane = lane_o;
    const int n = lane & 31, hh = lane >> 5, i16 = lane & 15, G4 = lane >> 4;
    const int g = item >> 2, sub = item & 3;
    const bf16x8 bre = *(const bf16x8*)(bbt + ((size_t)g * 128 + 32 * r + n) * SC + 8 * hh), bim = *(const bf16x8*)(bbt + ((size_t)g * 128 + 64 + 32 * r + n) * SC + 8 * hh);
    bf16x8 cfrag[4];
#pragma unroll
    for (int j = 0; j < 4; ++j) cfrag[j] = *(const bf16x8*)(ctt + ((size_t)g * SC + i16) * 128 + 32 * j + 8 * G4);
    bf16x8 ifrag;
#pragma unroll
    for (int e = 0; e < 8; ++e) ifrag[e] = (n == 8 * hh + e) ? (short)0x3f80 : (short)0;
    bf16x8 dfrag; { const float dv = dvec[g * SC + i16];
#pragma unroll
        for (int e = 0; e < 8; ++e) dfrag[e] = (8 * G4 + e == i16) ? (short)f2bf(dv) : (short)0; }
    const float lbr = lbt[2 * (g * SP + 32 * r + n)], lbi = lbt[2 * (g * SP + 32 * r + n) + 1];
    const int ha = (n >> 2) & 1, ra = (n & 3) + 4 * (n >> 3);
    const int rowA = (2 * sub + ha) * T_P + ra;
    const int rho = 16 * r + i16, he = (rho >> 2) & 1, re = (rho & 3) + 4 * (rho >> 3);
    const int rowE = (2 * sub + he) * T_P + re;
    const bf16_t* ua = Z1 + (size_t)rowA * NBW + g * SC + 8 * hh;
    bf16_t* yo = YGp + (size_t)rowE * BR + g * SC + 4 * G4;
    const int trofs = (8 * G4 + (i16 >> 2)) * 72 + 8 * (i16 & 3) + r * 32;
    const int wrre = (32 * r + n) * 72 + 8 * hh, wrim = (64 + 32 * r + n) * 72 + 8 * hh, wru = (128 + n) * 72 + 8 * hh;
    volatile LAS unsigned* fmine = flags + r; volatile LAS unsigned* fother = flags + (1 - r);
    float hr = 0.f, hi = 0.f;
    constexpr int NGRP = T_P / 64;
#define S5S_STEP(UB, YO, SIDX) do { \
        LAS unsigned char* buf = img2 + (((SIDX) & 1) ? 11520 : 0); \
        f32x16 Tr, Ti, Tu; \
        _Pragma("unroll") for (int q = 0; q < 16; ++q) { Tr[q] = 0.f; Ti[q] = 0.f; Tu[q] = 0.f; } \
        Tr = __builtin_amdgcn_mfma_f32_32x32x16_bf16(UB, bre, Tr, 0, 0, 0); Ti = __builtin_amdgcn_mfma_f32_32x32x16_bf16(UB, bim, Ti, 0, 0, 0); \
        if (r == 0) Tu = __builtin_amdgcn_mfma_f32_32x32x16_bf16(UB, ifrag, Tu, 0, 0, 0); \
        _Pragma("unroll") for (int q = 0; q < 16; ++q) { \
            const float nr = fmaf(lbr, hr, fmaf(-lbi, hi, Tr[q])), ni = fmaf(lbr, hi, fmaf(lbi, hr, Ti[q])); hr = nr; hi = ni; Tr[q] = nr; Ti[q] = ni; } \
        _Pragma("unroll") for (int gq = 0; gq < 4; ++gq) { u32x2 w; w.x = cvtpk(Tr[4 * gq], Tr[4 * gq + 1]); w.y = cvtpk(Tr[4 * gq + 2], Tr[4 * gq + 3]); *(LAS u32x2*)(buf + wrre + 16 * gq) = w; \
            w.x = cvtpk(Ti[4 * gq], Ti[4 * gq + 1]); w.y = cvtpk(Ti[4 * gq + 2], Ti[4 * gq + 3]); *(LAS u32x2*)(buf + wrim + 16 * gq) = w; } \
        if (r == 0) { _Pragma("unroll") for (int gq = 0; gq < 4; ++gq) { u32x2 w; w.x = cvtpk(Tu[4 * gq], Tu[4 * gq + 1]); w.y = cvtpk(Tu[4 * gq + 2], Tu[4 * gq + 3]); *(LAS u32x2*)(buf + wru + 16 * gq) = w; } } \
        LDS_WAIT(); \
        *fmine = (unsigned)((SIDX) + 1); \
        while (*fother < (unsigned)((SIDX) + 1)) { __builtin_amdgcn_s_sleep(0); } \
        asm volatile("" ::: "memory"); \
        f32x4 ya = (f32x4){0.f, 0.f, 0.f, 0.f}; \
        _Pragma("unroll") for (int kq = 0; kq < 5; ++kq) { const s16x4 lo = tr_read16(buf + trofs + kq * 2304), hi2 = tr_read16(buf + trofs + kq * 2304 + 288); \
            const bf16x8 hb = __builtin_shufflevector(lo, hi2, 0, 1, 2, 3, 4, 5, 6, 7); \
            ya = __builtin_amdgcn_mfma_f32_16x16x32_bf16(kq < 4 ? cfrag[kq] : dfrag, hb, ya, 0, 0, 0); } \
        LDS_WAIT(); \
        { const float y0 = gelu_tanh(ya[0]), y1 = gelu_tanh(ya[1]), y2 = gelu_tanh(ya[2]), y3 = gelu_tanh(ya[3]); YO.x = cvtpk(y0, y1); YO.y = cvtpk(y2, y3); } \
    } while (0)
#define S5S_LOAD4(U, GI) do { _Pragma("unroll") for (int q4 = 0; q4 < 4; ++q4) U[q4] = *(const bf16x8*)(ua + (size_t)((GI) * 4 + q4) * 16 * NBW); } while (0)
#define S5S_STORE4(Y, GI) do { _Pragma("unroll") for (int q4 = 0; q4 < 4; ++q4) *(u32x2*)(yo + (size_t)((GI) * 4 + q4) * 16 * BR) = Y[q4]; } while (0)
#define S5S_GROUP(UC, UN, YP, YC, GI) do { \
        { const int gn = ((GI) + 1 < NGRP) ? (GI) + 1 : NGRP - 1; S5S_LOAD4(UN, gn); } \
        if ((GI) > 0) S5S_STORE4(YP, (GI) - 1); \
        __builtin_amdgcn_sched_barrier(0); \
        S5S_STEP(UC[0], YC[0], (GI) * 4 + 0); S5S_STEP(UC[1], YC[1], (GI) * 4 + 1); S5S_STEP(UC[2], YC[2], (GI) * 4 + 2); S5S_STEP(UC[3], YC[3], (GI) * 4 + 3); \
    } while (0)
    bf16x8 uA[4], uB[4]; u32x2 yA[4], yB[4];
    S5S_LOAD4(uA, 0);
#pragma unroll 1
    for (int gi = 0; gi < NGRP; gi += 2) { S5S_GROUP(uA, uB, yB, yA, gi); S5S_GROUP(uB, uA, yA, yB, gi + 1); }
    S5S_STORE4(yB, NGRP - 1);
#undef S5S_GROUP
#undef S5S_STORE4
#undef S5S_LOAD4
#undef S5S_STEP
    { const size_t o = ((size_t)(2 * sub + hh) * SG + g) * SP + 32 * r; hout_re[o + n] = hr; hout_im[o + n] = hi; }
}
constexpr int S5_NBUF = 4, S5_IMG = 11520;
template <int r>
DI void s5_prod(const bf16_t* Z1, const bf16_t* bbt, const float* lbt, float* hout_re, float* hout_im,
                LAS unsigned char* img, volatile LAS unsigned* flags, const int item, const int lane_in) {
    int lane_o = lane_in; asm volatile("" : "+v"(lane_o)); const int lane = lane_o;
    const int n = lane & 31, hh = lane >> 5;
    const int g = item >> 2, sub = item & 3;
    const bf16x8 bre = *(const bf16x8*)(bbt + ((size_t)g * 128 + 32 * r + n) * SC + 8 * hh), bim = *(const bf16x8*)(bbt + ((size_t)g * 128 + 64 + 32 * r + n) * SC + 8 * hh);
    bf16x8 ifrag;
#pragma unroll
    for (int e = 0; e < 8; ++e) ifrag[e] = (n == 8 * hh + e) ? (short)0x3f80 : (short)0;
    const float lbr = lbt[2 * (g * SP + 32 * r + n)], lbi = lbt[2 * (g * SP + 32 * r + n) + 1];
    const int ha = (n >> 2) & 1, ra = (n & 3) + 4 * (n >> 3);
    const int rowA = (2 * sub + ha) * T_P + ra;
    const bf16_t* ua = Z1 + (size_t)rowA * NBW + g * SC + 8 * hh;
    const int wrre = (32 * r + n) * 72 + 8 * hh, wrim = (64 + 32 * r + n) * 72 + 8 * hh, wru = (128 + n) * 72 + 8 * hh;
    volatile LAS unsigned* fmine = flags + r; volatile LAS unsigned long long* fcons = (volatile LAS unsigned long long*)(flags + 2);
    float hr = 0.f, hi = 0.f;
    constexpr int NGRP = T_P / 64;
#define S5P_STEP(UB, SIDX, J) do { \
        LAS unsigned char* buf = img + (J) * S5_IMG; \
        f32x16 Tr, Ti, Tu; \
        _Pragma("unroll") for (int q = 0; q < 16; ++q) { Tr[q] = 0.f; Ti[q] = 0.f; Tu[q] = 0.f; } \
        Tr = __builtin_amdgcn_mfma_f32_32x32x16_bf16(UB, bre, Tr, 0, 0, 0); Ti = __builtin_amdgcn_mfma_f32_32x32x16_bf16(UB, bim, Ti, 0, 0, 0); \
        if constexpr (r == 0) Tu = __builtin_amdgcn_mfma_f32_32x32x16_bf16(UB, ifrag, Tu, 0, 0, 0); \
        if (((J) & 1) == 0 && (SIDX) >= S5_NBUF) { const unsigned need = (unsigned)((SIDX) - 2);        \
            for (;;) { const unsigned long long fc = *fcons; if ((unsigned)fc >= need && (unsigned)(fc >> 32) >= need) break; __builtin_amdgcn_s_sleep(0); } \
            asm volatile("" ::: "memory"); } \
        _Pragma("unroll") for (int q = 0; q < 16; ++q) { \
            const float nr = fmaf(lbr, hr, fmaf(-lbi, hi, Tr[q])), ni = fmaf(lbr, hi, fmaf(lbi, hr, Ti[q])); hr = nr; hi = ni; \
            asm volatile("" : "+v"(hr)); asm volatile("" : "+v"(hi));         \
            Tr[q] = hr; Ti[q] = hi; } \
        if ((SIDX) > 0) { LDS_WAIT(); *fmine = (unsigned)(SIDX); }                                     \
        _Pragma("unroll") for (int gq = 0; gq < 4; ++gq) { u32x2 w; w.x = cvtpk(Tr[4 * gq], Tr[4 * gq + 1]); w.y = cvtpk(Tr[4 * gq + 2], Tr[4 * gq + 3]); *(LAS u32x2*)(buf + wrre + 16 * gq) = w; \
            w.x = cvtpk(Ti[4 * gq], Ti[4 * gq + 1]); w.y = cvtpk(Ti[4 * gq + 2], Ti[4 * gq + 3]); *(LAS u32x2*)(buf + wrim + 16 * gq) = w; } \
        if constexpr (r == 0) { _Pragma("unroll") for (int gq = 0; gq < 4; ++gq) { u32x2 w; w.x = cvtpk(Tu[4 * gq], Tu[4 * gq + 1]); w.y = cvtpk(Tu[4 * gq + 2], Tu[4 * gq + 3]); *(LAS u32x2*)(buf + wru + 16 * gq) = w; } } \
    } while (0)
#define S5P_LOAD4(U, GI) do { _Pragma("unroll") for (int q4 = 0; q4 < 4; ++q4) U[q4] = *(const bf16x8*)(ua + (size_t)((GI) * 4 + q4) * 16 * NBW); } while (0)
#define S5P_GROUP(UC, UN, GI) do { \
        { const int gn = ((GI) + 3 < NGRP) ? (GI) + 3 : NGRP - 1; S5P_LOAD4(UN, gn); } \
        __builtin_amdgcn_sched_barrier(0); \
        S5P_STEP(UC[0], (GI) * 4 + 0, 0); S5P_STEP(UC[1], (GI) * 4 + 1, 1); S5P_STEP(UC[2], (GI) * 4 + 2, 2); S5P_STEP(UC[3], (GI) * 4 + 3, 3); \
    } while (0)
    bf16x8 uA[4], uB[4], uC[4], uD[4];
    S5P_LOAD4(uA, 0); S5P_LOAD4(uB, 1); S5P_LOAD4(uC, 2);
#pragma unroll 1
    for (int gi = 0; gi < NGRP; gi += 4) { S5P_GROUP(uA, uD, gi); S5P_GROUP(uB, uA, gi + 1); S5P_GROUP(uC, uB, gi + 2); S5P_GROUP(uD, uC, gi + 3); }
#undef S5P_GROUP
#undef S5P_LOAD4
#undef S5P_STEP
    LDS_WAIT(); *fmine = (unsigned)(NGRP * 4);
    { const size_t o = ((size_t)(2 * sub + hh) * SG + g) * SP + 32 * r; hout_re[o + n] = hr; hout_im[o + n] = hi; }
}
DI void s5_cons(const bf16_t* ctt, const float* dvec, bf16_t* YGp, LAS unsigned char* img, volatile LAS unsigned* flags, const int item, const int c, const int lane_in) {
    int lane_o = lane_in; asm volatile("" : "+v"(lane_o)); const int lane = lane_o;
    const int i16 = lane & 15, G4 = lane >> 4;
    const int g = item >> 2, sub = item & 3;
    bf16x8 cfrag[4];
#pragma unroll
    for (int j = 0; j < 4; ++j) cfrag[j] = *(const bf16x8*)(ctt + ((size_t)g * SC + i16) * 128 + 32 * j + 8 * G4);
    bf16x8 dfrag; { const float dv = dvec[g * SC + i16];
#pragma unroll
        for (int e = 0; e < 8; ++e) dfrag[e] = (8 * G4 + e == i16) ? (short)f2bf(dv) : (short)0; }
    const int rho = 16 * c + i16, he = (rho >> 2) & 1, re = (rho & 3) + 4 * (rho >> 3);
    const int rowE = (2 * sub + he) * T_P + re;
    bf16_t* yo = YGp + (size_t)rowE * BR + g * SC + 4 * G4;
    const int trofs = (8 * G4 + (i16 >> 2)) * 72 + 8 * (i16 & 3) + c * 32;
    volatile LAS unsigned* fmine = flags + 2 + c; volatile LAS unsigned long long* fprod = (volatile LAS unsigned long long*)flags;
    constexpr int NGRP = T_P / 64;
#define S5C_BODY(YA, J) do { \
        const LAS unsigned char* buf = img + (J) * S5_IMG; \
        YA = (f32x4){0.f, 0.f, 0.f, 0.f}; \
        _Pragma("unroll") for (int kq = 0; kq < 5; ++kq) { const s16x4 lo = tr_read16(buf + trofs + kq * 2304), hi2 = tr_read16(buf + trofs + kq * 2304 + 288); \
            const bf16x8 hb = __builtin_shufflevector(lo, hi2, 0, 1, 2, 3, 4, 5, 6, 7); \
            YA = __builtin_amdgcn_mfma_f32_16x16x32_bf16(kq < 4 ? cfrag[kq] : dfrag, hb, YA, 0, 0, 0); } \
    } while (0)
#define S5C_GELU(YO, YA) do { const float y0 = gelu_tanh(YA[0]), y1 = gelu_tanh(YA[1]), y2 = gelu_tanh(YA[2]), y3 = gelu_tanh(YA[3]); YO.x = cvtpk(y0, y1); YO.y = cvtpk(y2, y3); } while (0)
#define S5C_PAIR(YO0, YO1, SIDX, J) do { \
        { const unsigned need = (unsigned)((SIDX) + 2); for (;;) { const unsigned long long fp = *fprod; if ((unsigned)fp >= need && (unsigned)(fp >> 32) >= need) break; __builtin_amdgcn_s_sleep(0); } \
          asm volatile("" ::: "memory"); } \
        f32x4 ya0, ya1; S5C_BODY(ya0, J); S5C_BODY(ya1, (J) + 1); \
        LDS_WAIT(); \
        *fmine = (unsigned)((SIDX) + 2); \
        S5C_GELU(YO0, ya0); S5C_GELU(YO1, ya1); \
    } while (0)
#define S5C_STORE4(Y, GI) do { _Pragma("unroll") for (int q4 = 0; q4 < 4; ++q4) *(u32x2*)(yo + (size_t)((GI) * 4 + q4) * 16 * BR) = Y[q4]; } while (0)
    u32x2 yA[4];
#pragma unroll 1
    for (int gi = 0; gi < NGRP; ++gi) {
        S5C_PAIR(yA[0], yA[1], gi * 4, 0); S5C_PAIR(yA[2], yA[3], gi * 4 + 2, 2);
        S5C_STORE4(yA, gi);
    }
#undef S5C_PAIR
#undef S5C_GELU
#undef S5C_BODY
#undef S5C_STORE4
}
DI void spatial_stage_w(const float* wg, LAS unsigned char* wimg, const int tid) {
#pragma unroll
    for (int i = 0; i < 4; ++i) { const int cid = tid + NTHR * i, t = cid >> 4, c = cid & 15;
        const f32x4 a = *(const f32x4*)(wg + t * CH + 8 * c), b = *(const f32x4*)(wg + t * CH + 8 * c + 4); const int s0 = 8 * c;
        u32x4 w; w.x = cvtpk(s0 + 0 <= t ? a.x : 0.f, s0 + 1 <= t ? a.y : 0.f); w.y = cvtpk(s0 + 2 <= t ? a.z : 0.f, s0 + 3 <= t ? a.w : 0.f);
        w.z = cvtpk(s0 + 4 <= t ? b.x : 0.f, s0 + 5 <= t ? b.y : 0.f); w.w = cvtpk(s0 + 6 <= t ? b.z : 0.f, s0 + 7 <= t ? b.w : 0.f);
        *(LAS u32x4*)(wimg + t * 256 + ((c ^ (t & 15)) << 4)) = w; }
}
DI void spatial_phase(const bf16_t* Zb, const float* vstat, const float* lng, const float* lnb, const float* wsp, const float* bsp, bf16_t* MIXp, LAS unsigned char* lds,
                      const int vcu, const int G, const int tid_in, const int wave, const int lane_in) {
    int tid_o = tid_in, lane_o = lane_in; asm volatile("" : "+v"(tid_o), "+v"(lane_o)); const int tid = tid_o, lane = lane_o;
    LAS unsigned char* wimg = lds; LAS unsigned char* vimg = lds + 32768; LAS unsigned char* oimg = vimg;
    constexpr int NITEM = (MP / CH) * AG;
    const bool act = tid < 504; const int cc = tid % 24, r0 = tid / 24;
    const int a = wave & 3, hf = wave >> 2, n = lane & 31, hh = lane >> 5, i16 = lane & 15, blk = (lane >> 4) & 1;
    const LAS unsigned char* trb = vimg + (8 * hh + (i16 >> 2)) * 448 + 32 * blk + 8 * (i16 & 3);
    u32x4 vw[7]; f32x2 st[7];
    int item = vcu, last_g = -1;
    if (item < NITEM && act) { const int g = item & 7, c = item >> 3;
#pragma unroll
        for (int i = 0; i < 7; ++i) { const int sr = r0 + 21 * i; if (sr < CH) { const int row = c * CH + sr; vw[i] = __builtin_nontemporal_load((const u32x4*)(Zb + (size_t)row * ZA + BR + g * AD + 8 * cc)); st[i] = *(const f32x2*)(vstat + 2 * row); } } }
    for (; item < NITEM; item += G) {
        const int g = item & 7, c = item >> 3;
        __syncthreads();
        if (g != last_g) { spatial_stage_w(wsp + (size_t)g * CH * CH, wimg, tid); last_g = g; }
        if (act) { const int vcol = g * AD + 8 * cc;
            const f32x4 g0 = *(const f32x4*)(lng + vcol), g1 = *(const f32x4*)(lng + vcol + 4), b0 = *(const f32x4*)(lnb + vcol), b1 = *(const f32x4*)(lnb + vcol + 4);
            const float gg[8] = {g0[0], g0[1], g0[2], g0[3], g1[0], g1[1], g1[2], g1[3]}, bv[8] = {b0[0], b0[1], b0[2], b0[3], b1[0], b1[1], b1[2], b1[3]};
#pragma unroll
            for (int i = 0; i < 7; ++i) { const int sr = r0 + 21 * i;
                if (sr < CH) { const float mean = st[i].x * (1.f / BR), var = st[i].y * (1.f / BR) - mean * mean; const float rstd = 1.0f / sqrtf(var + EPS), mr = -mean * rstd;
                    float o[8];
#pragma unroll
                    for (int e = 0; e < 4; ++e) { const float x0 = __uint_as_float(vw[i][e] << 16), x1 = __uint_as_float(vw[i][e] & 0xffff0000u);
                        o[2 * e] = (x0 * rstd + mr) * gg[2 * e] + bv[2 * e]; o[2 * e + 1] = (x1 * rstd + mr) * gg[2 * e + 1] + bv[2 * e + 1]; }
                    u32x4 w; w.x = cvtpk(o[0], o[1]); w.y = cvtpk(o[2], o[3]); w.z = cvtpk(o[4], o[5]); w.w = cvtpk(o[6], o[7]);
                    *(LAS u32x4*)(vimg + sr * 448 + cc * 16) = w; } } }
        __syncthreads();
        u32x4 uq[7];
        if (act) { const int nit = item + G;
            if (nit < NITEM) { const int g2 = nit & 7, c2 = nit >> 3;
#pragma unroll
                for (int i = 0; i < 7; ++i) { const int sr = r0 + 21 * i; if (sr < CH) { const int row = c2 * CH + sr; vw[i] = __builtin_nontemporal_load((const u32x4*)(Zb + (size_t)row * ZA + BR + g2 * AD + 8 * cc)); st[i] = *(const f32x2*)(vstat + 2 * row); } } }
#pragma unroll
            for (int i = 0; i < 7; ++i) { const int sr = r0 + 21 * i; if (sr < CH) { const bf16_t* zr = Zb + (size_t)(c * CH + sr) * ZA + g * AD + 8 * cc; uq[i] = __builtin_nontemporal_load((const u32x4*)zr); } } }
        f32x16 acc[3];
#pragma unroll
        for (int k = 0; k < 3; ++k) {
            const int tt = hf == 0 ? (k < 2 ? a : 3 - a) : (k < 1 ? a : 3 - a);
            const int dt = hf == 0 ? (k < 2 ? k : 3) : (k < 1 ? 2 : 3 + k);
            const int t = 32 * tt + n;
#pragma unroll
            for (int r = 0; r < 16; ++r) acc[k][r] = 0.f;
            const LAS unsigned char* wb = wimg + t * 256; const int tx = t & 15;
            const int nks = 2 * (tt + 1);
#pragma unroll 2
            for (int ks = 0; ks < nks; ++ks) {
                const s16x4 lo = tr_read16(trb + ks * 16 * 448 + dt * 64), hi = tr_read16(trb + ks * 16 * 448 + dt * 64 + 4 * 448);
                const bf16x8 af = __builtin_shufflevector(lo, hi, 0, 1, 2, 3, 4, 5, 6, 7);
                const bf16x8 bfr = *(const LAS bf16x8*)(wb + (((2 * ks + hh) ^ tx) << 4));
                acc[k] = __builtin_amdgcn_mfma_f32_32x32x16_bf16(af, bfr, acc[k], 0, 0, 0);
            }
        }
        __syncthreads();
#pragma unroll
        for (int k = 0; k < 3; ++k) {
            const int tt = hf == 0 ? (k < 2 ? a : 3 - a) : (k < 1 ? a : 3 - a);
            const int dt = hf == 0 ? (k < 2 ? k : 3) : (k < 1 ? 2 : 3 + k);
            const int t = 32 * tt + n; const float bs = bsp[g * CH + t];
#pragma unroll
            for (int q4 = 0; q4 < 4; ++q4) { u32x2 w; w.x = cvtpk(acc[k][4 * q4] + bs, acc[k][4 * q4 + 1] + bs); w.y = cvtpk(acc[k][4 * q4 + 2] + bs, acc[k][4 * q4 + 3] + bs);
                *(LAS u32x2*)(oimg + t * 400 + (32 * dt + 8 * q4 + 4 * hh) * 2) = w; }
        }
        __syncthreads();
        if (act) {
#pragma unroll
            for (int i = 0; i < 7; ++i) { const int sr = r0 + 21 * i;
                if (sr < CH) { const u32x4 mw = *(const LAS u32x4*)(oimg + sr * 400 + cc * 16); u32x4 w;
#pragma unroll
                    for (int e = 0; e < 4; ++e) { const float o0 = __uint_as_float(uq[i][e] << 16) * __uint_as_float(mw[e] << 16);
                        const float o1 = __uint_as_float(uq[i][e] & 0xffff0000u) * __uint_as_float(mw[e] & 0xffff0000u); w[e] = cvtpk(o0, o1); }
                    *(u32x4*)(MIXp + (size_t)(c * CH + sr) * MW + g * AD + 8 * cc) = w; } } }
    }
}

DI float selv(bool c, float a, float b) { asm volatile("" : "+v"(a), "+v"(b)); return c ? a : b; }
DI void attn_sample_seq(const bf16_t* Zb, const int ldz, const int qoff, const int goff, const float* ck, const float* cv, bf16_t* MIXp, LAS unsigned char* lds, const int item, const int wave, const int lane_in) {
    int lane_o = lane_in; asm volatile("" : "+v"(lane_o)); const int lane = lane_o;
    const int b = item >> 1, hb = wave & 1, h = 2 * (item & 1) + hb, kq = wave >> 1, hf = lane >> 5, dl = lane & 31;
    LAS float* sc = (LAS float*)(lds + wave * 1024);
    LAS float* xch = (LAS float*)(lds + 8192 + (hb * 3 + (kq - 1)) * 2176);
    const float L2E = 1.4426950408889634f;
    float q[4][4];
#pragma unroll
    for (int t = 0; t < 4; ++t) { const u32x2 w = *(const u32x2*)(Zb + (size_t)(MP + b * T_S + t) * ldz + qoff + h * HD + 4 * dl);
        q[t][0] = __uint_as_float(w.x << 16); q[t][1] = __uint_as_float(w.x & 0xffff0000u); q[t][2] = __uint_as_float(w.y << 16); q[t][3] = __uint_as_float(w.y & 0xffff0000u); }
    const size_t kvo = ((size_t)(b * NMEM + 64 * kq + hf)) * XA + h * HD + 4 * dl;
    const float* kbase = ck + kvo; const float* vbase = cv + kvo;
    const int t_l = ((lane >> 4) & 1) * 2 + ((lane >> 3) & 1);
    f32x4 kv[32];
#pragma unroll
    for (int mp = 0; mp < 32; ++mp) kv[mp] = __builtin_nontemporal_load((const f32x4*)(kbase + (size_t)mp * 2 * XA));
    f32x4 vv[16];
#pragma unroll
    for (int mp = 0; mp < 16; ++mp) vv[mp] = __builtin_nontemporal_load((const f32x4*)(vbase + (size_t)mp * 2 * XA));
    __builtin_amdgcn_sched_barrier(0);
#pragma unroll
    for (int mp = 0; mp < 32; ++mp) {
        const f32x4 k4 = kv[mp];
        const float s0 = q[0][0] * k4.x + q[0][1] * k4.y + q[0][2] * k4.z + q[0][3] * k4.w, s1 = q[1][0] * k4.x + q[1][1] * k4.y + q[1][2] * k4.z + q[1][3] * k4.w;
        const float s2 = q[2][0] * k4.x + q[2][1] * k4.y + q[2][2] * k4.z + q[2][3] * k4.w, s3 = q[3][0] * k4.x + q[3][1] * k4.y + q[3][2] * k4.z + q[3][3] * k4.w;
        const bool u16 = (lane & 16) != 0, u8 = (lane & 8) != 0;
        const float a = (u16 ? s2 : s0) + __shfl_xor(u16 ? s0 : s2, 16), c = (u16 ? s3 : s1) + __shfl_xor(u16 ? s1 : s3, 16);
        float v = (u8 ? c : a) + __shfl_xor(u8 ? a : c, 8);
        v += __shfl_xor(v, 4); v += __shfl_xor(v, 2); v += __shfl_xor(v, 1);
        if ((lane & 7) == 0) sc[(2 * mp + hf) * 4 + t_l] = v;
    }
    LDS_WAIT();
    float mx[4], l[4];
#pragma unroll
    for (int t = 0; t < 4; ++t) { const float x0 = sc[lane * 4 + t]; mx[t] = wave_max(x0);
        const float p0 = __builtin_amdgcn_exp2f((x0 - mx[t]) * L2E); l[t] = wave_sum(p0); sc[lane * 4 + t] = p0; }
    LDS_WAIT();
    f32x4 o[4];
#pragma unroll
    for (int t = 0; t < 4; ++t) o[t] = (f32x4){0.f, 0.f, 0.f, 0.f};
#pragma unroll
    for (int mp = 0; mp < 16; ++mp) { const f32x4 pv = *(const LAS f32x4*)(sc + (2 * mp + hf) * 4); o[0] += vv[mp] * pv.x; o[1] += vv[mp] * pv.y; o[2] += vv[mp] * pv.z; o[3] += vv[mp] * pv.w; }
#pragma unroll
    for (int mp = 0; mp < 16; ++mp) vv[mp] = __builtin_nontemporal_load((const f32x4*)(vbase + (size_t)(16 + mp) * 2 * XA));
#pragma unroll
    for (int mp = 0; mp < 16; ++mp) { const f32x4 pv = *(const LAS f32x4*)(sc + (2 * (16 + mp) + hf) * 4); o[0] += vv[mp] * pv.x; o[1] += vv[mp] * pv.y; o[2] += vv[mp] * pv.z; o[3] += vv[mp] * pv.w; }
#pragma unroll
    for (int t = 0; t < 4; ++t)
#pragma unroll
        for (int e = 0; e < 4; ++e) o[t][e] += __shfl_xor(o[t][e], 32);
    if (kq != 0) {
        if (lane < 32) {
#pragma unroll
            for (int t = 0; t < 4; ++t) *(LAS f32x4*)(xch + 8 + t * 128 + 4 * dl) = o[t]; }
        if (lane == 0) { *(LAS f32x4*)xch = (f32x4){mx[0], mx[1], mx[2], mx[3]}; *(LAS f32x4*)(xch + 4) = (f32x4){l[0], l[1], l[2], l[3]}; }
    }
    __syncthreads();
    if (kq == 0) {
        const LAS float* x1 = (const LAS float*)(lds + 8192 + (hb * 3 + 0) * 2176); const LAS float* x2 = x1 + 544; const LAS float* x3 = x2 + 544;
        const f32x4 m1 = *(const LAS f32x4*)x1, l1 = *(const LAS f32x4*)(x1 + 4), m2 = *(const LAS f32x4*)x2, l2 = *(const LAS f32x4*)(x2 + 4), m3 = *(const LAS f32x4*)x3, l3 = *(const LAS f32x4*)(x3 + 4);
#pragma unroll
        for (int j = 0; j < 2; ++j) {
            const int t = 2 * hf + j; const bool up = hf != 0;
            const float m0s = selv(up, mx[2 + j], mx[j]), l0s = selv(up, l[2 + j], l[j]), m1s = selv(up, m1[2 + j], m1[j]), l1s = selv(up, l1[2 + j], l1[j]);
            const float m2s = selv(up, m2[2 + j], m2[j]), l2s = selv(up, l2[2 + j], l2[j]), m3s = selv(up, m3[2 + j], m3[j]), l3s = selv(up, l3[2 + j], l3[j]);
            f32x4 o0; o0.x = selv(up, o[2 + j].x, o[j].x); o0.y = selv(up, o[2 + j].y, o[j].y); o0.z = selv(up, o[2 + j].z, o[j].z); o0.w = selv(up, o[2 + j].w, o[j].w);
            const f32x4 o1 = *(const LAS f32x4*)(x1 + 8 + t * 128 + 4 * dl), o2 = *(const LAS f32x4*)(x2 + 8 + t * 128 + 4 * dl), o3 = *(const LAS f32x4*)(x3 + 8 + t * 128 + 4 * dl);
            const float Mx = fmaxf(fmaxf(m0s, m1s), fmaxf(m2s, m3s));
            const float a0 = __builtin_amdgcn_exp2f((m0s - Mx) * L2E), a1 = __builtin_amdgcn_exp2f((m1s - Mx) * L2E), a2 = __builtin_amdgcn_exp2f((m2s - Mx) * L2E), a3 = __builtin_amdgcn_exp2f((m3s - Mx) * L2E);
            const float inv = 1.0f / (l0s * a0 + l1s * a1 + l2s * a2 + l3s * a3);
            const size_t row = (size_t)(MP + b * T_S + t);
            const u32x2 gw2 = *(const u32x2*)(Zb + row * ldz + goff + h * HD + 4 * dl);
            const f32x4 os = (o0 * a0 + o1 * a1 + o2 * a2 + o3 * a3) * inv;
            const float r0 = os.x * __uint_as_float(gw2.x << 16), r1 = os.y * __uint_as_float(gw2.x & 0xffff0000u), r2 = os.z * __uint_as_float(gw2.y << 16), r3 = os.w * __uint_as_float(gw2.y & 0xffff0000u);
            u32x2 w; w.x = cvtpk(r0, r1); w.y = cvtpk(r2, r3);
            *(u32x2*)(MIXp + row * MW + BR + h * HD + 4 * dl) = w;
        }
    }
    __syncthreads();
}

DI void attn_prompt_tile(const bf16_t* Zb, const int ldz, const int qoff, const int goff, const bf16_t* Kpl, const bf16_t* VTl, bf16_t* MIXp, const int tile, const int lane_in) {
    int lane_o = lane_in; asm volatile("" : "+v"(lane_o)); const int lane = lane_o;
    const int unit = tile >> 3, wt = tile & 7, b = unit >> 5, h = (unit >> 3) & 3, qb = unit & 7;
    const int qi = lane & 31, hh = lane >> 5;
    const int row = b * T_P + qb * 256 + wt * 32 + qi;
    const bf16_t* zr = Zb + (size_t)row * ldz;
    bf16x8 qf[8];
#pragma unroll
    for (int ks = 0; ks < 8; ++ks) qf[ks] = *(const bf16x8*)(zr + qoff + h * HD + 16 * ks + 8 * hh);
    const int pi = (qi & ~12) | ((qi & 4) << 1) | ((qi & 8) >> 1);
    const bf16_t* kg = Kpl + (size_t)(b * NMEM + pi) * XA + h * HD + 8 * hh;
    const bf16_t* vg = VTl + (size_t)((b * NH + h) * HD + qi) * NMEM + 8 * hh;
    f32x16 sacc[8];
#pragma unroll
    for (int T = 0; T < 8; ++T) {
#pragma unroll
        for (int r = 0; r < 16; ++r) sacc[T][r] = 0.f;
        bf16x8 kf[8];
#pragma unroll
        for (int ks = 0; ks < 8; ++ks) kf[ks] = *(const bf16x8*)(kg + (size_t)(32 * T) * XA + 16 * ks);
#pragma unroll
        for (int ks = 0; ks < 8; ++ks) sacc[T] = __builtin_amdgcn_mfma_f32_32x32x16_bf16(kf[ks], qf[ks], sacc[T], 0, 0, 0);
    }
    float mx = -3.0e38f;
#pragma unroll
    for (int T = 0; T < 8; ++T)
#pragma unroll
        for (int r = 0; r < 16; ++r) mx = fmaxf(mx, sacc[T][r]);
    mx = fmaxf(mx, __shfl_xor(mx, 32));
    float sum = 0.f;
#pragma unroll
    for (int T = 0; T < 8; ++T)
#pragma unroll
        for (int r = 0; r < 16; ++r) { const float p = __builtin_amdgcn_exp2f((sacc[T][r] - mx) * 1.4426950408889634f); sacc[T][r] = p; sum += p; }
    sum += __shfl_xor(sum, 32);
    const float inv = 1.0f / sum;
    f32x16 oacc[4];
#pragma unroll
    for (int dt = 0; dt < 4; ++dt)
#pragma unroll
        for (int r = 0; r < 16; ++r) oacc[dt][r] = 0.f;
#pragma unroll
    for (int T = 0; T < 8; ++T) {
#pragma unroll
        for (int s2 = 0; s2 < 2; ++s2) {
            bf16x8 vf[2][4];
#pragma unroll
            for (int dt = 0; dt < 4; ++dt) vf[s2][dt] = *(const bf16x8*)(vg + (size_t)(32 * dt) * NMEM + 32 * T + 16 * s2);
            u32x4 pw; pw.x = cvtpk(sacc[T][8 * s2 + 0], sacc[T][8 * s2 + 1]); pw.y = cvtpk(sacc[T][8 * s2 + 2], sacc[T][8 * s2 + 3]);
            pw.z = cvtpk(sacc[T][8 * s2 + 4], sacc[T][8 * s2 + 5]); pw.w = cvtpk(sacc[T][8 * s2 + 6], sacc[T][8 * s2 + 7]);
            const bf16x8 pf = __builtin_bit_cast(bf16x8, pw);
#pragma unroll
            for (int dt = 0; dt < 4; ++dt) oacc[dt] = __builtin_amdgcn_mfma_f32_32x32x16_bf16(vf[s2][dt], pf, oacc[dt], 0, 0, 0);
        }
    }
    bf16_t* mr = MIXp + (size_t)row * MW + BR + h * HD;
#pragma unroll
    for (int dt = 0; dt < 4; ++dt)
#pragma unroll
        for (int g4 = 0; g4 < 4; ++g4) { const int d0 = 32 * dt + 8 * g4 + 4 * hh;
            const u32x2 gw2 = *(const u32x2*)(zr + goff + h * HD + d0);
            const float o0 = oacc[dt][4 * g4 + 0] * inv * __uint_as_float(gw2.x << 16), o1 = oacc[dt][4 * g4 + 1] * inv * __uint_as_float(gw2.x & 0xffff0000u);
            const float o2 = oacc[dt][4 * g4 + 2] * inv * __uint_as_float(gw2.y << 16), o3 = oacc[dt][4 * g4 + 3] * inv * __uint_as_float(gw2.y & 0xffff0000u);
            u32x2 w; w.x = cvtpk(o0, o1); w.y = cvtpk(o2, o3);
            *(u32x2*)(mr + d0) = w; }
}
DI void attn_sample_item(const bf16_t* Zb, const int ldz, const int qoff, const int goff, const float* ck, const float* cv, bf16_t* MIXp, LAS float* sc, const int item, const int lane_in) {
    int lane_o = lane_in; asm volatile("" : "+v"(lane_o)); const int lane = lane_o;
    const int b = item >> 2, h = item & 3, hf = lane >> 5, dl = lane & 31;
    const float L2E = 1.4426950408889634f;
    float q[4][4];
#pragma unroll
    for (int t = 0; t < 4; ++t) { const u32x2 w = *(const u32x2*)(Zb + (size_t)(MP + b * T_S + t) * ldz + qoff + h * HD + 4 * dl);
        q[t][0] = __uint_as_float(w.x << 16); q[t][1] = __uint_as_float(w.x & 0xffff0000u); q[t][2] = __uint_as_float(w.y << 16); q[t][3] = __uint_as_float(w.y & 0xffff0000u); }
    const size_t kvo = ((size_t)(b * NMEM + hf)) * XA + h * HD + 4 * dl;
    const float* kbase = ck + kvo; const float* vbase = cv + kvo;
    const int t_l = ((lane >> 4) & 1) * 2 + ((lane >> 3) & 1);
    constexpr int NBT = 16;
#define SA_KLOAD(KV, BT) do { _Pragma("unroll") for (int mp = 0; mp < 8; ++mp) KV[mp] = __builtin_nontemporal_load((const f32x4*)(kbase + (size_t)((BT) * 8 + mp) * 2 * XA)); } while (0)
#define SA_KRED(KV, BT) do { _Pragma("unroll") for (int mp = 0; mp < 8; ++mp) { \
            const f32x4 k4 = KV[mp]; \
            const float s0 = q[0][0] * k4.x + q[0][1] * k4.y + q[0][2] * k4.z + q[0][3] * k4.w, s1 = q[1][0] * k4.x + q[1][1] * k4.y + q[1][2] * k4.z + q[1][3] * k4.w; \
            const float s2 = q[2][0] * k4.x + q[2][1] * k4.y + q[2][2] * k4.z + q[2][3] * k4.w, s3 = q[3][0] * k4.x + q[3][1] * k4.y + q[3][2] * k4.z + q[3][3] * k4.w; \
            const bool u16 = (lane & 16) != 0, u8 = (lane & 8) != 0; \
            const float a = (u16 ? s2 : s0) + __shfl_xor(u16 ? s0 : s2, 16), c = (u16 ? s3 : s1) + __shfl_xor(u16 ? s1 : s3, 16); \
            float v = (u8 ? c : a) + __shfl_xor(u8 ? a : c, 8); \
            v += __shfl_xor(v, 4); v += __shfl_xor(v, 2); v += __shfl_xor(v, 1); \
            if ((lane & 7) == 0) sc[(2 * ((BT) * 8 + mp) + hf) * 4 + t_l] = v; } } while (0)
    {
        f32x4 kvA[8], kvB[8], kvC[8];
        SA_KLOAD(kvA, 0); SA_KLOAD(kvB, 1);
#pragma unroll 1
        for (int bt = 0; bt < NBT - 1; bt += 3) {
            SA_KLOAD(kvC, bt + 2); __builtin_amdgcn_sched_barrier(0); SA_KRED(kvA, bt);
            SA_KLOAD(kvA, bt + 3); __builtin_amdgcn_sched_barrier(0); SA_KRED(kvB, bt + 1);
            { const int bn = (bt + 4 < NBT) ? bt + 4 : NBT - 1; SA_KLOAD(kvB, bn); } __builtin_amdgcn_sched_barrier(0); SA_KRED(kvC, bt + 2);
        }
        SA_KRED(kvA, NBT - 1);
    }
#undef SA_KRED
#undef SA_KLOAD
    LDS_WAIT();
    float inv[4];
#pragma unroll
    for (int t = 0; t < 4; ++t) { float x[4]; float m = -3.0e38f;
#pragma unroll
        for (int j = 0; j < 4; ++j) { x[j] = sc[(lane + 64 * j) * 4 + t]; m = fmaxf(m, x[j]); }
        m = wave_max(m); float l = 0.f;
#pragma unroll
        for (int j = 0; j < 4; ++j) { const float p = __builtin_amdgcn_exp2f((x[j] - m) * L2E); l += p; sc[(lane + 64 * j) * 4 + t] = p; }
        inv[t] = 1.0f / wave_sum(l); }
    LDS_WAIT();
    f32x4 o[4];
#pragma unroll
    for (int t = 0; t < 4; ++t) o[t] = (f32x4){0.f, 0.f, 0.f, 0.f};
#define SA_VLOAD(VV, BT) do { _Pragma("unroll") for (int mp = 0; mp < 8; ++mp) VV[mp] = __builtin_nontemporal_load((const f32x4*)(vbase + (size_t)((BT) * 8 + mp) * 2 * XA)); } while (0)
#define SA_VACC(VV, BT) do { _Pragma("unroll") for (int mp = 0; mp < 8; ++mp) { const f32x4 pv = *(const LAS f32x4*)(sc + (2 * ((BT) * 8 + mp) + hf) * 4); \
            o[0] += VV[mp] * pv.x; o[1] += VV[mp] * pv.y; o[2] += VV[mp] * pv.z; o[3] += VV[mp] * pv.w; } } while (0)
    {
        f32x4 vvA[8], vvB[8], vvC[8];
        SA_VLOAD(vvA, 0); SA_VLOAD(vvB, 1);
#pragma unroll 1
        for (int bt = 0; bt < NBT - 1; bt += 3) {
            SA_VLOAD(vvC, bt + 2); __builtin_amdgcn_sched_barrier(0); SA_VACC(vvA, bt);
            SA_VLOAD(vvA, bt + 3); __builtin_amdgcn_sched_barrier(0); SA_VACC(vvB, bt + 1);
            { const int bn = (bt + 4 < NBT) ? bt + 4 : NBT - 1; SA_VLOAD(vvB, bn); } __builtin_amdgcn_sched_barrier(0); SA_VACC(vvC, bt + 2);
        }
        SA_VACC(vvA, NBT - 1);
    }
#undef SA_VACC
#undef SA_VLOAD
#pragma unroll
    for (int t = 0; t < 4; ++t)
#pragma unroll
        for (int e = 0; e < 4; ++e) o[t][e] += __shfl_xor(o[t][e], 32);
#pragma unroll
    for (int j = 0; j < 2; ++j) {
        const int t = 2 * hf + j; const bool up = hf != 0;
        const float iv = selv(up, inv[2 + j], inv[j]);
        f32x4 o0; o0.x = selv(up, o[2 + j].x, o[j].x); o0.y = selv(up, o[2 + j].y, o[j].y); o0.z = selv(up, o[2 + j].z, o[j].z); o0.w = selv(up, o[2 + j].w, o[j].w);
        const size_t row = (size_t)(MP + b * T_S + t);
        const u32x2 gw2 = *(const u32x2*)(Zb + row * ldz + goff + h * HD + 4 * dl);
        const float r0 = o0.x * iv * __uint_as_float(gw2.x << 16), r1 = o0.y * iv * __uint_as_float(gw2.x & 0xffff0000u), r2 = o0.z * iv * __uint_as_float(gw2.y << 16), r3 = o0.w * iv * __uint_as_float(gw2.y & 0xffff0000u);
        u32x2 w; w.x = cvtpk(r0, r1); w.y = cvtpk(r2, r3);
        *(u32x2*)(MIXp + row * MW + BR + h * HD + 4 * dl) = w;
    }
    LDS_WAIT();
}

DI void attn_sample_half(const bf16_t* Zb, const int ldz, const int qoff, const float* ck, const float* cv, LAS float* sc, LAS float* part, const int item, const int half, const int lane_in) {
    int lane_o = lane_in; asm volatile("" : "+v"(lane_o)); const int lane = lane_o;
    const int b = item >> 2, h = item & 3, hf = lane >> 5, dl = lane & 31;
    const float L2E = 1.4426950408889634f;
    float q[4][4];
#pragma unroll
    for (int t = 0; t < 4; ++t) { const u32x2 w = *(const u32x2*)(Zb + (size_t)(MP + b * T_S + t) * ldz + qoff + h * HD + 4 * dl);
        q[t][0] = __uint_as_float(w.x << 16); q[t][1] = __uint_as_float(w.x & 0xffff0000u); q[t][2] = __uint_as_float(w.y << 16); q[t][3] = __uint_as_float(w.y & 0xffff0000u); }
    const size_t kvo = ((size_t)(b * NMEM + 128 * half + hf)) * XA + h * HD + 4 * dl;
    const float* kbase = ck + kvo; const float* vbase = cv + kvo;
    const int t_l = ((lane >> 4) & 1) * 2 + ((lane >> 3) & 1);
#pragma unroll 1
    for (int bt = 0; bt < 2; ++bt) {
        f32x4 kv[32];
#pragma unroll
        for (int mp = 0; mp < 32; ++mp) kv[mp] = __builtin_nontemporal_load((const f32x4*)(kbase + (size_t)(bt * 32 + mp) * 2 * XA));
#pragma unroll
        for (int mp = 0; mp < 32; ++mp) {
            const f32x4 k4 = kv[mp];
            const float s0 = q[0][0] * k4.x + q[0][1] * k4.y + q[0][2] * k4.z + q[0][3] * k4.w, s1 = q[1][0] * k4.x + q[1][1] * k4.y + q[1][2] * k4.z + q[1][3] * k4.w;
            const float s2 = q[2][0] * k4.x + q[2][1] * k4.y + q[2][2] * k4.z + q[2][3] * k4.w, s3 = q[3][0] * k4.x + q[3][1] * k4.y + q[3][2] * k4.z + q[3][3] * k4.w;
            const bool u16 = (lane & 16) != 0, u8 = (lane & 8) != 0;
            const float a = (u16 ? s2 : s0) + __shfl_xor(u16 ? s0 : s2, 16), c = (u16 ? s3 : s1) + __shfl_xor(u16 ? s1 : s3, 16);
            float v = (u8 ? c : a) + __shfl_xor(u8 ? a : c, 8);
            v += __shfl_xor(v, 4); v += __shfl_xor(v, 2); v += __shfl_xor(v, 1);
            if ((lane & 7) == 0) sc[(2 * (bt * 32 + mp) + hf) * 4 + t_l] = v;
        }
    }
    LDS_WAIT();
    float mx[4], l[4];
#pragma unroll
    for (int t = 0; t < 4; ++t) { const float x0 = sc[lane * 4 + t], x1 = sc[(lane + 64) * 4 + t]; mx[t] = wave_max(fmaxf(x0, x1));
        const float p0 = __builtin_amdgcn_exp2f((x0 - mx[t]) * L2E), p1 = __builtin_amdgcn_exp2f((x1 - mx[t]) * L2E); l[t] = wave_sum(p0 + p1);
        sc[lane * 4 + t] = p0; sc[(lane + 64) * 4 + t] = p1; }
    LDS_WAIT();
    f32x4 o[4];
#pragma unroll
    for (int t = 0; t < 4; ++t) o[t] = (f32x4){0.f, 0.f, 0.f, 0.f};
#pragma unroll 1
    for (int bt = 0; bt < 2; ++bt) {
        f32x4 vv[32];
#pragma unroll
        for (int mp = 0; mp < 32; ++mp) vv[mp] = __builtin_nontemporal_load((const f32x4*)(vbase + (size_t)(bt * 32 + mp) * 2 * XA));
#pragma unroll
        for (int mp = 0; mp < 32; ++mp) { const f32x4 pv = *(const LAS f32x4*)(sc + (2 * (bt * 32 + mp) + hf) * 4); o[0] += vv[mp] * pv.x; o[1] += vv[mp] * pv.y; o[2] += vv[mp] * pv.z; o[3] += vv[mp] * pv.w; }
    }
#pragma unroll
    for (int t = 0; t < 4; ++t)
#pragma unroll
        for (int e = 0; e < 4; ++e) o[t][e] += __shfl_xor(o[t][e], 32);
    if (lane < 32) {
#pragma unroll
        for (int t = 0; t < 4; ++t) *(LAS f32x4*)(part + 8 + t * 128 + 4 * dl) = o[t]; }
    if (lane == 0) { *(LAS f32x4*)part = (f32x4){mx[0], mx[1], mx[2], mx[3]}; *(LAS f32x4*)(part + 4) = (f32x4){l[0], l[1], l[2], l[3]}; }
    LDS_WAIT();
}
DI void attn_sample_merge(const bf16_t* Zb, const int ldz, const int goff, bf16_t* MIXp, const LAS float* p0, const LAS float* p1, const int item, const int lane) {
    const int b = item >> 2, h = item & 3, hf = lane >> 5, dl = lane & 31; const float L2E = 1.4426950408889634f;
#pragma unroll
    for (int j = 0; j < 2; ++j) {
        const int t = 2 * hf + j;
        const float m0 = p0[t], l0 = p0[4 + t], m1 = p1[t], l1 = p1[4 + t];
        const f32x4 o0 = *(const LAS f32x4*)(p0 + 8 + t * 128 + 4 * dl), o1 = *(const LAS f32x4*)(p1 + 8 + t * 128 + 4 * dl);
        const float Mx = fmaxf(m0, m1), a0 = __builtin_amdgcn_exp2f((m0 - Mx) * L2E), a1 = __builtin_amdgcn_exp2f((m1 - Mx) * L2E);
        const float inv = 1.0f / (l0 * a0 + l1 * a1);
        const f32x4 os = (o0 * a0 + o1 * a1) * inv;
        const size_t row = (size_t)(MP + b * T_S + t);
        const u32x2 gw2 = *(const u32x2*)(Zb + row * ldz + goff + h * HD + 4 * dl);
        const float r0 = os.x * __uint_as_float(gw2.x << 16), r1 = os.y * __uint_as_float(gw2.x & 0xffff0000u), r2 = os.z * __uint_as_float(gw2.y << 16), r3 = os.w * __uint_as_float(gw2.y & 0xffff0000u);
        u32x2 w; w.x = cvtpk(r0, r1); w.y = cvtpk(r2, r3);
        *(u32x2*)(MIXp + row * MW + BR + h * HD + 4 * dl) = w;
    }
}
template <int LO, int HI> __global__ void __launch_bounds__(NTHR, 2) mega(Args args) {
    extern __shared__ __attribute__((aligned(16))) unsigned char lds_raw[];
    LAS unsigned char* lds = (LAS unsigned char*)lds_raw;
    const int tid = threadIdx.x, lane = tid & 63, wave = __builtin_amdgcn_readfirstlane(tid >> 6);
    const int G = gridDim.x, bx = blockIdx.x;
    const int vcu = (G % 8 == 0) ? (bx % 8) * (G / 8) + bx / 8 : bx;
    const int gw = vcu * NWAVES + wave, NGW = G * NWAVES;
    unsigned char* ws = args.ws;
    unsigned* ctl = (unsigned*)(ws + WS_CTL);
    volatile LAS unsigned* MISC = (volatile LAS unsigned*)(lds + MISC_OFF);
    for (int u = tid; u < (LDS_BYTES - RING_BYTES) / 4; u += NTHR) ((LAS unsigned*)(lds + RING_BYTES))[u] = 0u;
    __syncthreads();
    XcdBarrier bar; bar.bar = ctl + CW_BAR; bar.x = 0; bar.st = nullptr;
    if constexpr (HI - LO > 1) bar = xcd_barrier_post(ctl + CW_BAR, MISC + 8);
#define IN(k) (LO <= (k) && (k) < HI)
#define SEAM(k) do { if constexpr (IN(k) && IN((k) + 1)) xcd_barrier(bar); } while (0)

#define x_prompt (args.in[0])
#define x_sample (args.in[1])
#define cache_k (args.in[2])
#define cache_v (args.in[3])
#define st_re (args.in[4])
#define st_im (args.in[5])
#define mem_prompt (args.in[6])
#define w_in_a (args.in[7])
#define ln_v_g (args.in[8])
#define ln_v_b (args.in[9])
#define w_spatial (args.in[10])
#define b_spatial (args.in[11])
#define w_in_b (args.in[12])
#define lam_re (args.in[13])
#define lam_im (args.in[14])
#define log_dt (args.in[15])
#define sb_re (args.in[16])
#define sb_im (args.in[17])
#define sc_re (args.in[18])
#define sc_im (args.in[19])
#define ssm_d (args.in[20])
#define w_glu (args.in[21])
#define b_glu (args.in[22])
#define mem_norm_g (args.in[23])
#define w_mem_k (args.in[24])
#define w_mem_v (args.in[25])
#define w_out (args.in[26])
#define pre_g (args.in[27])
#define post_g (args.in[28])
#define out (args.out)
#define WinA ((bf16_t*)(ws + WS_WINA))
#define WinB ((bf16_t*)(ws + WS_WINB))
#define Wglu ((bf16_t*)(ws + WS_WGLU))
#define Wout0 ((bf16_t*)(ws + WS_WOUT0))
#define Wout1 ((bf16_t*)(ws + WS_WOUT1))
#define Wmem ((bf16_t*)(ws + WS_WMEM))
#define MEMN ((bf16_t*)(ws + WS_MEMN))
#define KVBF ((bf16_t*)(ws + WS_KVBF))
#define VTB ((bf16_t*)(ws + WS_VT))
#define SMALL ((float*)(ws + WS_SMALL))
#define XN ((bf16_t*)(ws + WS_XN))
#define Z ((bf16_t*)(ws + WS_Z))
#define YG ((bf16_t*)(ws + WS_YG))
#define MIX ((bf16_t*)(ws + WS_MIX))
#define OUT ((bf16_t*)(ws + WS_OUT))
#define PART ((float*)(ws + WS_PART))
#define Y1 ((bf16_t*)(ws + WS_Y1))
#define VSTAT (SMALL + SM_VSTAT)
#define SS0 (SMALL + SM_SS0)
#define SS1 (SMALL + SM_SS1)
#define SS2 (SMALL + SM_SS2)
#define LB (SMALL + SM_LB)
#define BB (SMALL + SM_BB)
#define BBT ((bf16_t*)(SMALL + SM_BBT))
#define CTT ((bf16_t*)(SMALL + SM_CT))

    if constexpr (IN(0)) {
        LAS float* scr = (LAS float*)(lds + wave * 16384);
        constexpr int I_A = (D / 64) * (NA / 32), I_B = (D / 64) * (NBW / 32), I_G = (BR / 64) * (BR / 32), I_O = (MW / 64) * (D / 32), I_M = (D / 64) * (XA / 32);
        constexpr int NITEMS = I_A + I_B + I_O + 4 * I_M;
        for (int it = gw; it < NITEMS; it += NGW) {
            int r = it;
            if (r < I_A) { const int nb = r % (NA / 32), n_src = 32 * nb;
                const int n_dst = (n_src < BR) ? (n_src >> 7) * 256 + (n_src & 127)
                                : (n_src < 2 * BR) ? 2 * BR + (n_src - BR)
                                : (n_src < 2 * BR + XA) ? 3 * BR + (n_src - 2 * BR)
                                : (n_src < 3 * BR + XA) ? ((n_src - 2 * BR - XA) >> 7) * 256 + 128 + ((n_src - 2 * BR - XA) & 127)
                                : n_src;
                p0_transpose_item(w_in_a, pre_g, D, NA, WinA, n_dst - n_src, scr, r, lane); continue; } r -= I_A;
            if (r < I_B) { p0_transpose_item(w_in_b, pre_g + D, D, NBW, WinB, 0, scr, r, lane); continue; } r -= I_B;
            if (r < I_O) { p0_transpose_item(w_out, nullptr, MW, D, Wout0, 0, scr, r, lane); continue; } r -= I_O;
            const int which = r / I_M; r -= which * I_M;
            const int layer = which >> 1; const float* wsrc = ((which & 1) ? w_mem_v : w_mem_k) + (size_t)layer * D * XA;
            p0_transpose_item(wsrc, mem_norm_g + layer * D, D, XA, Wmem, which * XA, scr, r, lane);
        }
        for (int m0 = gw; m0 < M + MMEM; m0 += 2 * NGW) {
            const float* src[2]; bf16_t* dst[2]; f32x4 v[2][4]; float ss[2];
#pragma unroll
            for (int q = 0; q < 2; ++q) { int m = m0 + q * NGW; if (m >= M + MMEM) m = m0;
                src[q] = (m < MP) ? x_prompt + (size_t)m * D : (m < M) ? x_sample + (size_t)(m - MP) * D : mem_prompt + (size_t)(m - M) * D;
                dst[q] = (m < M) ? XN + (size_t)m * D : MEMN + (size_t)(m - M) * D; }
#pragma unroll
            for (int q = 0; q < 2; ++q)
#pragma unroll
                for (int j = 0; j < 4; ++j) v[q][j] = __builtin_nontemporal_load((const f32x4*)src[q] + lane + 64 * j);
#pragma unroll
            for (int q = 0; q < 2; ++q) { float s2 = 0.f;
#pragma unroll
                for (int j = 0; j < 4; ++j) s2 += (v[q][j].x * v[q][j].x + v[q][j].y * v[q][j].y) + (v[q][j].z * v[q][j].z + v[q][j].w * v[q][j].w);
                ss[q] = 1.0f / sqrtf(wave_sum(s2) * (1.f / D) + EPS); }
#pragma unroll
            for (int q = 0; q < 2; ++q) { unsigned long long* o8 = (unsigned long long*)dst[q] + lane;
#pragma unroll
                for (int j = 0; j < 4; ++j) o8[64 * j] = (unsigned long long)pk2(v[q][j].x * ss[q], v[q][j].y * ss[q]) | ((unsigned long long)pk2(v[q][j].z * ss[q], v[q][j].w * ss[q]) << 32); }
        }
        for (size_t i = (size_t)bx * NTHR + tid; i < SM_ZERO_END; i += (size_t)G * NTHR) SMALL[i] = 0.f;
        for (int e = bx * NTHR + tid; e < SG * SP * SC; e += G * NTHR) {
            const int i = e / SC, c = e % SC, g = i / SP, p = i % SP; const float dt = expf(log_dt[g]); const float lr = lam_re[i], li = lam_im[i];
            const float ar = lr * dt, ai = li * dt; const float ex = expf(ar), cs = cosf(ai), sn = sinf(ai);
            const float lbr = ex * cs, lbi = ex * sn; if (c == 0) { LB[2 * i] = lbr; LB[2 * i + 1] = lbi; }
            const float sh = sinf(0.5f * ai); const float nr = expm1f(ar) * cs - 2.0f * sh * sh, ni = lbi;
            const float den = lr * lr + li * li; const float qr = (nr * lr + ni * li) / den, qi = (ni * lr - nr * li) / den;
            const float br = sb_re[(size_t)i * SC + c], bi = sb_im[(size_t)i * SC + c];
            const float xr = qr * br - qi * bi, xi = qr * bi + qi * br;
            BB[((size_t)i * SC + c) * 2] = xr; BB[((size_t)i * SC + c) * 2 + 1] = xi;
            BBT[((size_t)g * 128 + p) * SC + c] = (bf16_t)f2bf(xr); BBT[((size_t)g * 128 + 64 + p) * SC + c] = (bf16_t)f2bf(xi);
            CTT[((size_t)g * SC + c) * 128 + p] = (bf16_t)f2bf(sc_re[((size_t)g * SC + c) * SP + p]); CTT[((size_t)g * SC + c) * 128 + 64 + p] = (bf16_t)f2bf(-sc_im[((size_t)g * SC + c) * SP + p]);
        }
    }
    SEAM(0);

    if constexpr (IN(1)) {
        pg8::MultiOrder S; S.init(XN, WinA, M, NA, MEMN, Wmem, MMEM, 2 * 2 * XA, D, G, bx);
        EpiInProj E{Z, ZA, VSTAT, 12, 18, 20, 0, 0.08838834764831845f, out + O_MK, out + O_MV, KVBF, VTB, 1};
        pg8::gemm_phase<EpiInProj, pg8::MultiOrder, PG8_ALIGN, PG8_SP2>(lds, D, S, E);
    }
    SEAM(1);

    if constexpr (IN(2)) {
        spatial_phase(Z, VSTAT, ln_v_g, ln_v_b, w_spatial, b_spatial, MIX, lds, vcu, G, tid, wave, lane);
        __syncthreads();
        for (int i = bx * NTHR + tid; i < NB_S * BR; i += G * NTHR) {
            const int b = i / BR, col = i % BR, g = col / AD; float vn[4];
#pragma unroll
            for (int t = 0; t < 4; ++t) { const int row = MP + b * 4 + t; const float v = bf2f(Z[(size_t)row * ZA + BR + col]); const float mean = VSTAT[2 * row] * (1.f / BR); const float var = VSTAT[2 * row + 1] * (1.f / BR) - mean * mean;
                vn[t] = (v - mean) * (1.0f / sqrtf(var + EPS)) * ln_v_g[col] + ln_v_b[col]; out[O_CV + (size_t)(b * 4 + t) * BR + col] = vn[t]; }
#pragma unroll
            for (int t = 0; t < 4; ++t) { float mx = b_spatial[g * CH + t];
#pragma unroll
                for (int s = 0; s < 4; ++s) if (s <= t) mx += w_spatial[(size_t)g * CH * CH + t * CH + s] * vn[s];
                const int row = MP + b * 4 + t; const bf16_t* zr = Z + (size_t)row * ZA;
                MIX[(size_t)row * MW + col] = (bf16_t)f2bf(bf2f(zr[col]) * mx); }
        }
        __syncthreads();
        {
            LAS float* parts = (LAS float*)(lds + RING_BYTES + 4096);
            if (wave < 4) { const int item = 2 * vcu + (wave >> 1); if (item < NB_S * NH) attn_sample_half(Z, ZA, 2 * BR, cache_k, cache_v, parts + wave * 576, parts + wave * 576, item, wave & 1, lane); }
            else { unsigned ep = 0; for (int u = vcu; u < NB_P * NH * 8; u += G, ++ep)
                       attn_prompt_unit4(Z, ZA, 2 * BR, 2 * BR + XA, KVBF, VTB, MIX, lds, (volatile LAS unsigned*)(lds + RING_BYTES + 2048 + 256), ep, u, tid - 256, wave - 4, lane); }
            __syncthreads();
            if (wave < 2) { const int item = 2 * vcu + wave; if (item < NB_S * NH) attn_sample_merge(Z, ZA, 2 * BR + XA, MIX, parts + (2 * wave) * 576, parts + (2 * wave + 1) * 576, item, lane); }
        }
    }
    SEAM(2);

    if constexpr (IN(3)) {
        pg8::MultiOrder S; S.init(MIX, Wout0, MP, D, MIX + (size_t)MP * MW, Wout0, MS, D, MW, G, bx, KSPLIT);
        EpiOutFused2 E{x_prompt, post_g, Y1, XN, SS0, SS2, ctl + CW_PANEL + 4096, ctl + CW_PANEL + 8192, PART, ctl + CW_SUB};
        pg8::gemm_phase<EpiOutFused2, pg8::MultiOrder, PG8_ALIGN, PG8_SP2>(lds, MW, S, E);
    }
    const bool fastseam = (G == 256);
    if constexpr (IN(3) && IN(4)) { if (!fastseam) xcd_barrier(bar); else if (bx < 64) { publish_wg(ctl + CW_SUB + 64 * (bx >> 5)); wait_subunits(ctl + CW_SUB + 64 * (bx >> 5), (D / 256) * KSPLIT); } } else SEAM(3);

    if constexpr (IN(4)) {
        constexpr int NR = 1;
        const int m_first = fastseam ? ((bx < 64) ? MP + (bx >> 5) * 256 + (bx & 31) * 8 + wave : M) : MP + gw, m_step = fastseam ? M : NR * NGW;
        for (int m0 = m_first; m0 < M; m0 += m_step) {
            f32x4 ov[NR][4], xv[NR][4]; float so[NR]; int mm[NR];
#pragma unroll
            for (int q = 0; q < NR; ++q) { const int m = m0 + q * NGW; mm[q] = m;
                if (m >= M) {
#pragma unroll
                    for (int j = 0; j < 4; ++j) { xv[q][j] = (f32x4){0.f, 0.f, 0.f, 0.f}; ov[q][j] = xv[q][j]; }
                    continue; }
                const float* xr = (m < MP) ? x_prompt + (size_t)m * D : x_sample + (size_t)(m - MP) * D;
#pragma unroll
                for (int j = 0; j < 4; ++j) { xv[q][j] = ((const f32x4*)xr)[lane + 64 * j];
                    if (m < MP) { const u32x2 w = ((const u32x2*)(OUT + (size_t)m * D))[lane + 64 * j]; ov[q][j] = (f32x4){__uint_as_float(w.x << 16), __uint_as_float(w.x & 0xffff0000u), __uint_as_float(w.y << 16), __uint_as_float(w.y & 0xffff0000u)}; }
                    else { ov[q][j] = (f32x4){0.f, 0.f, 0.f, 0.f};
#pragma unroll
                        for (int ks = 0; ks < KSPLIT; ++ks) ov[q][j] += ((const f32x4*)(PART + ((size_t)ks * MS + (m - MP)) * D))[lane + 64 * j]; } } }
#pragma unroll
            for (int q = 0; q < NR; ++q) { float a = 0.f;
#pragma unroll
                for (int j = 0; j < 4; ++j) a += (ov[q][j].x * ov[q][j].x + ov[q][j].y * ov[q][j].y) + (ov[q][j].z * ov[q][j].z + ov[q][j].w * ov[q][j].w);
                so[q] = a; }
#pragma unroll
            for (int q = 0; q < NR; ++q) so[q] = wave_sum(so[q]);
            float s1[NR];
#pragma unroll
            for (int q = 0; q < NR; ++q) { const float rs = 1.0f / sqrtf(so[q] * (1.f / D) + EPS); float a = 0.f;
#pragma unroll
                for (int j = 0; j < 4; ++j) { const f32x4 gv = ((const f32x4*)post_g)[lane + 64 * j]; const f32x4 v = xv[q][j] + ov[q][j] * rs * gv; xv[q][j] = v;
                    u32x2 w; w.x = pk2(v.x, v.y); w.y = pk2(v.z, v.w); if (mm[q] < M) ((u32x2*)(Y1 + (size_t)mm[q] * D))[lane + 64 * j] = w;
                    a += (v.x * v.x + v.y * v.y) + (v.z * v.z + v.w * v.w); }
                s1[q] = a; }
#pragma unroll
            for (int q = 0; q < NR; ++q) s1[q] = wave_sum(s1[q]);
#pragma unroll
            for (int q = 0; q < NR; ++q) { if (mm[q] >= M) continue; const float rs1 = 1.0f / sqrtf(s1[q] * (1.f / D) + EPS); unsigned long long* o8 = (unsigned long long*)(XN + (size_t)mm[q] * D) + lane;
#pragma unroll
                for (int j = 0; j < 4; ++j) o8[64 * j] = (unsigned long long)pk2(xv[q][j].x * rs1, xv[q][j].y * rs1) | ((unsigned long long)pk2(xv[q][j].z * rs1, xv[q][j].w * rs1) << 32); }
        }
    }
    SEAM(4);

    if constexpr (IN(5)) {
        pg8::MultiOrder S; S.init(XN, WinB, M, NBW, XN, WinB, 0, 0, D, G, bx);
        EpiInProj E{Z, NBW, VSTAT, BR / 256, BR / 256, (BR + XA) / 256, 1, 0.08838834764831845f, out + O_MK, out + O_MV, KVBF, VTB, 0};
        pg8::gemm_phase<EpiInProj, pg8::MultiOrder, PG8_ALIGN, PG8_SP2>(lds, D, S, E);
    }
    SEAM(5);

    if constexpr (IN(6)) {
        constexpr int NCA = SG * 4 - 256, NCB = 256 - NCA;
        const int slot = wave >> 2, pitem = vcu + 256 * slot, role = (slot == 0) ? (wave & 3) : ((wave + 2) & 3);
        LAS unsigned char* half = lds + slot * 65536;
        LAS unsigned char* wl = half + (wave & 3) * ((slot == 0) ? S5_IMG : 16384);
        volatile LAS unsigned* fl = (volatile LAS unsigned*)(lds + RING_BYTES + 2048 + slot * 64);
        if (pitem < SG * 4) {
            if (role == 0) { __builtin_amdgcn_s_setprio(3); s5_prod<0>(Z, BBT, LB, out + O_HPR, out + O_HPI, half, fl, pitem, lane); }
            else if (role == 1) { __builtin_amdgcn_s_setprio(3); s5_prod<1>(Z, BBT, LB, out + O_HPR, out + O_HPI, half, fl, pitem, lane); }
            else { __builtin_amdgcn_s_setprio(1); s5_cons(CTT, ssm_d, YG, half, fl, pitem, role - 2, lane); }
            __builtin_amdgcn_s_setprio(0);
        } else {
            for (int it = (vcu - NCA) + NCB * (wave - 4); it < NB_S * NH; it += 4 * NCB)
                attn_sample_item(Z, NBW, BR, BR + XA + BR, cache_k + (size_t)NB_S * NMEM * XA, cache_v + (size_t)NB_S * NMEM * XA, MIX, (LAS float*)wl, it, lane);
        }
        team_sync(fl + 8, 4u, lane);
        attn_prompt_unit_kv(Z, NBW, BR, BR + XA + BR, KVBF + 2ull * MMEM * XA, VTB + (size_t)NB_P * NH * HD * NMEM, MIX, half, fl + 9, 0u, vcu + 256 * slot, tid & 255, wave & 3, lane);
        {
            constexpr int N_SS = SG * 16 / 2, N_TG = (BR / 64) * (BR / 32) / 4, N_TO = (MW / 64) * (D / 32) / 4;
            LAS unsigned* wq = (LAS unsigned*)(lds + RING_BYTES + 2048 + 128);
            for (;;) {
                unsigned tk = 0; if (lane == 0) tk = __hip_atomic_fetch_add(wq, 1u, __ATOMIC_RELAXED, __HIP_MEMORY_SCOPE_WORKGROUP);
                const int it = __builtin_amdgcn_readfirstlane((int)tk) * 256 + vcu;
                if (it >= N_SS + N_TG + N_TO) break;
                if (it < N_SS) {
#pragma unroll 1
                    for (int q = 0; q < 2; ++q) s5_item<true>(Z, BBT, CTT, LB, ssm_d, st_re, st_im, out + O_HSR, out + O_HSI, YG, wl, 2 * it + q, lane); }
                else if (it < N_SS + N_TG) {
#pragma unroll 1
                    for (int q = 0; q < 4; ++q) p0_transpose_item(w_glu, nullptr, BR, BR, Wglu, 0, (LAS float*)wl, 4 * (it - N_SS) + q, lane); }
                else {
#pragma unroll 1
                    for (int q = 0; q < 4; ++q) p0_transpose_item(w_out + (size_t)MW * D, nullptr, MW, D, Wout1, 0, (LAS float*)wl, 4 * (it - N_SS - N_TG) + q, lane); }
            }
        }
    }
    SEAM(6);

    if constexpr (IN(8)) {
        pg8::MultiOrder S; S.init(YG, Wglu, M, BR, YG, Wglu, 0, 0, BR, G, bx);
        EpiGlu E{YG, Z, b_glu, MIX};
        pg8::gemm_phase<EpiGlu, pg8::MultiOrder, PG8_ALIGN, PG8_SP2>(lds, BR, S, E);
    }
    SEAM(8);

    if constexpr (IN(9)) {
        pg8::MultiOrder S; S.init(MIX, Wout1, MP, D, MIX + (size_t)MP * MW, Wout1, MS, D, MW, G, bx, KSPLIT);
        EpiOutFused E{Y1, post_g + D, out + O_Y, SS1, ctl + CW_PANEL, PART, ctl + CW_SUB + 128};
        pg8::gemm_phase<EpiOutFused, pg8::MultiOrder, PG8_ALIGN, PG8_SP2>(lds, MW, S, E);
    }
    if constexpr (IN(9) && IN(10)) { if (!fastseam) xcd_barrier(bar); else if (bx < 64) { publish_wg(ctl + CW_SUB + 128 + 64 * (bx >> 5)); wait_subunits(ctl + CW_SUB + 128 + 64 * (bx >> 5), (D / 256) * KSPLIT); } } else SEAM(9);

    if constexpr (IN(10)) {
        constexpr int NR = 1;
        const int m_first = fastseam ? ((bx < 64) ? MP + (bx >> 5) * 256 + (bx & 31) * 8 + wave : M) : MP + gw, m_step = fastseam ? M : NR * NGW;
        for (int m0 = m_first; m0 < M; m0 += m_step) {
            f32x4 ov[NR][4]; u32x2 yw[NR][4]; float so[NR]; int mm[NR];
#pragma unroll
            for (int q = 0; q < NR; ++q) { const int m = m0 + q * NGW; mm[q] = m;
                if (m >= M) {
#pragma unroll
                    for (int j = 0; j < 4; ++j) { ov[q][j] = (f32x4){0.f, 0.f, 0.f, 0.f}; yw[q][j] = (u32x2){0u, 0u}; }
                    continue; }
#pragma unroll
                for (int j = 0; j < 4; ++j) { yw[q][j] = ((const u32x2*)(Y1 + (size_t)m * D))[lane + 64 * j];
                    if (m < MP) { const u32x2 w = ((const u32x2*)(OUT + (size_t)m * D))[lane + 64 * j]; ov[q][j] = (f32x4){__uint_as_float(w.x << 16), __uint_as_float(w.x & 0xffff0000u), __uint_as_float(w.y << 16), __uint_as_float(w.y & 0xffff0000u)}; }
                    else { ov[q][j] = (f32x4){0.f, 0.f, 0.f, 0.f};
#pragma unroll
                        for (int ks = 0; ks < KSPLIT; ++ks) ov[q][j] += ((const f32x4*)(PART + ((size_t)ks * MS + (m - MP)) * D))[lane + 64 * j]; } } }
#pragma unroll
            for (int q = 0; q < NR; ++q) { float a = 0.f;
#pragma unroll
                for (int j = 0; j < 4; ++j) a += (ov[q][j].x * ov[q][j].x + ov[q][j].y * ov[q][j].y) + (ov[q][j].z * ov[q][j].z + ov[q][j].w * ov[q][j].w);
                so[q] = a; }
#pragma unroll
            for (int q = 0; q < NR; ++q) so[q] = wave_sum(so[q]);
#pragma unroll
            for (int q = 0; q < NR; ++q) { if (mm[q] >= M) continue; const float rs = 1.0f / sqrtf(so[q] * (1.f / D) + EPS);
#pragma unroll
                for (int j = 0; j < 4; ++j) { const f32x4 yv = {__uint_as_float(yw[q][j].x << 16), __uint_as_float(yw[q][j].x & 0xffff0000u), __uint_as_float(yw[q][j].y << 16), __uint_as_float(yw[q][j].y & 0xffff0000u)}, gv = ((const f32x4*)(post_g + D))[lane + 64 * j];
                    ((f32x4*)(out + O_Y + (size_t)mm[q] * D))[lane + 64 * j] = yv + ov[q][j] * rs * gv; } }
        }
    }
#undef IN
#undef SEAM
}
#undef x_prompt
#undef x_sample
#undef cache_k
#undef cache_v
#undef st_re
#undef st_im
#undef mem_prompt
#undef w_in_a
#undef ln_v_g
#undef ln_v_b
#undef w_spatial
#undef b_spatial
#undef w_in_b
#undef lam_re
#undef lam_im
#undef log_dt
#undef sb_re
#undef sb_im
#undef sc_re
#undef sc_im
#undef ssm_d
#undef w_glu
#undef b_glu
#undef mem_norm_g
#undef w_mem_k
#undef w_mem_v
#undef w_out
#undef pre_g
#undef post_g
#undef out
#undef WinA
#undef WinB
#undef Wglu
#undef Wout0
#undef Wout1
#undef Wmem
#undef MEMN
#undef KVBF
#undef VTB
#undef SMALL
#undef XN
#undef Z
#undef YG
#undef MIX
#undef OUT
#undef PART
#undef Y1
#undef VSTAT
#undef SS0
#undef SS1
#undef SS2
#undef LB
#undef BB
#undef BBT
#undef CTT

template <int LO, int HI> static bool prep_kernel() {
    return hipFuncSetAttribute((const void*)mega<LO, HI>, hipFuncAttributeMaxDynamicSharedMemorySize, LDS_BYTES) == hipSuccess;
}
template <int LO, int HI> static void launch_ph(int grid, hipStream_t stream, const Args& a) { hipLaunchKernelGGL((mega<LO, HI>), dim3(grid), dim3(NTHR), LDS_BYTES, stream, a); }
extern "C" void kernel_launch(void* const* d_in, const int* in_sizes, int n_in, void* d_out, int out_size, void* d_ws, size_t ws_size, hipStream_t stream) {
    static int grid = 0;
    if (grid == 0) {
        if (n_in != 29 || (size_t)out_size != O_END || ws_size < WS_END) { fprintf(stderr, "kernel_launch: unexpected shapes (n_in %d out %d ws %zu)\n", n_in, out_size, ws_size); grid = -1; return; }
        int dev = 0, cus = 0;
        if (hipGetDevice(&dev) != hipSuccess || hipDeviceGetAttribute(&cus, hipDeviceAttributeMultiprocessorCount, dev) != hipSuccess) { grid = -1; return; }
        bool ok = true;
#if MK_N_LAUNCHES == 1
        ok = prep_kernel<0, 11>();
        int per_cu = 0;
        if (hipOccupancyMaxActiveBlocksPerMultiprocessor(&per_cu, (const void*)mega<0, 11>, NTHR, LDS_BYTES) != hipSuccess || per_cu < 1) { fprintf(stderr, "kernel_launch: occupancy query says %d blocks per CU\n", per_cu); }
#else
        ok = prep_kernel<0, 1>() && prep_kernel<1, 2>() && prep_kernel<2, 3>() && prep_kernel<3, 4>() && prep_kernel<4, 5>() && prep_kernel<5, 6>() && prep_kernel<6, 7>() && prep_kernel<7, 8>() && prep_kernel<8, 9>() && prep_kernel<9, 10>() && prep_kernel<10, 11>();
#endif
        if (!ok) { fprintf(stderr, "kernel_launch: hipFuncSetAttribute failed\n"); grid = -1; return; }
        (void)hipGetLastError();
        grid = cus;
    }
    if (grid < 0) return;
    (void)hipMemsetAsync((char*)d_ws + WS_CTL, 0, CTL_ZERO_BYTES, stream);
    Args a{};
    for (int i = 0; i < 29; ++i) a.in[i] = (const float*)d_in[i];
    a.out = (float*)d_out; a.ws = (unsigned char*)d_ws;
#if MK_N_LAUNCHES == 1
    launch_ph<0, 11>(grid, stream, a);
#else
    launch_ph<0, 1>(grid, stream, a); launch_ph<1, 2>(grid, stream, a); launch_ph<2, 3>(grid, stream, a); launch_ph<3, 4>(grid, stream, a); launch_ph<4, 5>(grid, stream, a);
    launch_ph<5, 6>(grid, stream, a); launch_ph<6, 7>(grid, stream, a); launch_ph<7, 8>(grid, stream, a); launch_ph<8, 9>(grid, stream, a); launch_ph<9, 10>(grid, stream, a); launch_ph<10, 11>(grid, stream, a);
#endif
}
```

Baseline: 889.9 us.

## Store S5 input and output in group-major 16-channel layout for contiguous scans

The layer-1 input projection epilogue now writes the S5 mixer columns into a separate group-major buffer, laid out as [group][row][16 channels], instead of the row-major Z matrix. The S5 producer, consumer and sample kernels read and write that layout with stride SC rather than NBW or BR, and the GLU GEMM gets an A-operand addressing mode for the blocked layout. The aim is to turn strided per-row accesses in the sequential scan into contiguous streams, with nontemporal loads in the producer. The cost is more complex GEMM address arithmetic and an extra workspace region that reuses the OUT area, so correctness depends on the lifetimes of those two buffers not overlapping. Consumer priority is also lowered.

```diff
diff --git a/kernel.hip b/kernel.hip
--- a/kernel.hip
+++ b/kernel.hip
@@ -44,6 +44,7 @@
 constexpr size_t WS_Y1 = 400 * MiB;
 constexpr size_t WS_VT = 466 * MiB;
 constexpr size_t WS_PART = 470 * MiB;
+constexpr size_t WS_UG = 334 * MiB;
 constexpr size_t WS_END = 486 * MiB;
 static_assert(WS_Z + (size_t)M * NA * 2 <= WS_MIX && WS_YG + (size_t)M * BR * 2 <= WS_MIX && WS_XN + (size_t)M * D * 2 <= WS_Z, "ws map");
 constexpr size_t SM_VSTAT = 0;
@@ -95,14 +96,14 @@
 
 struct MultiOrder {
     const bf16_t* A0; const bf16_t* B0; const bf16_t* A1; const bf16_t* B1;
-    int nM0, nN0, nM1, nN1, n0, n1, ntot, G, c, KS, nt0, nt1, sf; size_t tstep, tstep1;
+    int nM0, nN0, nM1, nN1, n0, n1, ntot, G, c, KS, nt0, nt1, sf; size_t tstep, tstep1, tstepA;
     DI void init(const bf16_t* a0, const bf16_t* b0, int M0, int N0, const bf16_t* a1, const bf16_t* b1, int M1, int N1, int K, int G_, int c_, int KS1 = 1) {
-        A0 = a0; B0 = b0; A1 = a1; B1 = b1; nM0 = M0 / BM; nN0 = N0 / BM; nM1 = M1 / BM; nN1 = N1 / BM; n0 = nM0 * nN0; KS = KS1; n1 = nM1 * nN1 * KS1; ntot = n0 + n1; G = G_; c = c_; tstep = (size_t)BM * K * 2; tstep1 = tstep;
+        A0 = a0; B0 = b0; A1 = a1; B1 = b1; nM0 = M0 / BM; nN0 = N0 / BM; nM1 = M1 / BM; nN1 = N1 / BM; n0 = nM0 * nN0; KS = KS1; n1 = nM1 * nN1 * KS1; ntot = n0 + n1; G = G_; c = c_; tstep = (size_t)BM * K * 2; tstep1 = tstep; tstepA = tstep;
         nt0 = K / BK; nt1 = K / BK / KS1; sf = 0;
     }
     DI void init2k(const bf16_t* a0, const bf16_t* b0, int M0, int N0, int K0, const bf16_t* a1, const bf16_t* b1, int M1, int N1, int K1, int G_, int c_) {
         A0 = a0; B0 = b0; A1 = a1; B1 = b1; nM0 = M0 / BM; nN0 = N0 / BM; nM1 = M1 / BM; nN1 = N1 / BM; n0 = nM0 * nN0; KS = 1; n1 = nM1 * nN1; ntot = n0 + n1; G = G_; c = c_;
-        tstep = (size_t)BM * K0 * 2; tstep1 = (size_t)BM * K1 * 2; nt0 = K0 / BK; nt1 = K1 / BK; sf = 1;
+        tstep = (size_t)BM * K0 * 2; tstep1 = (size_t)BM * K1 * 2; tstepA = tstep; nt0 = K0 / BK; nt1 = K1 / BK; sf = 1;
     }
     DI bool next(int i, Unit& u) const {
         const long L = (long)i * G + c; if (L >= ntot) return false;
@@ -114,23 +115,24 @@
         const int pm0 = fm + ((wgid % nig) % gsz), pn0 = (wgid % nig) / gsz;
         u.pm = gi ? pm1 : pm0; u.pn = gi ? pn1 : pn0; u.gi = gi; u.ks = gi ? ks1 : 0; return true;
     }
-    DI const char* baseA(const Unit& u) const { return (const char*)(u.gi ? A1 : A0) + (size_t)u.pm * (u.gi ? tstep1 : tstep) + (size_t)(u.ks * nt1) * (BK * 2); }
+    DI const char* baseA(const Unit& u) const { return (const char*)(u.gi ? A1 : A0) + (size_t)u.pm * (u.gi ? tstep1 : tstepA) + (size_t)(u.ks * nt1) * (BK * 2); }
     DI const char* baseB(const Unit& u) const { return (const char*)(u.gi ? B1 : B0) + (size_t)u.pn * (u.gi ? tstep1 : tstep) + (size_t)(u.ks * nt1) * (BK * 2); }
     DI int ktiles(const Unit& u) const { return u.gi ? nt1 : nt0; }
 };
 
 DI unsigned cvt_pk_bf16(float lo, float hi) { unsigned r; asm volatile("v_cvt_pk_bf16_f32 %0, %1, %2" : "=v"(r) : "v"(lo), "v"(hi)); return r; }
 
-template <class Epi, class Sched, bool ALIGN_EPI = false, bool SP2 = false>
+template <class Epi, class Sched, bool ALIGN_EPI = false, bool SP2 = false, int AGM_ROWS = 0>
 DI void gemm_phase(LAS unsigned char* lds, const int K, const Sched& S, const Epi& E) {
     int tid_o = threadIdx.x; asm volatile("" : "+v"(tid_o));
     const int tid = tid_o, wid = __builtin_amdgcn_readfirstlane(tid >> 6), lane = tid & 63, wr = wid >> 2, wc = wid & 3, fr = lane & 15, fq = lane >> 4;
     unsigned voffA[2], voffB[2];
 #pragma unroll
     for (int i = 0; i < 2; ++i) { int R, C; stage_rc(tid * 16 + i * 8192, R, C); const int Rb = Epi::PERM ? ((R & ~31) + perm32(R & 31)) : R;
-        voffA[i] = (unsigned)(R * K + C) * 2u; voffB[i] = (unsigned)(Rb * K + C) * 2u; }
+        voffA[i] = AGM_ROWS ? (unsigned)(((C >> 4) * AGM_ROWS + R) * 16 + (C & 15)) * 2u : (unsigned)(R * K + C) * 2u; voffB[i] = (unsigned)(Rb * K + C) * 2u; }
     const size_t kstep = (size_t)(BK * 2);
     const size_t hstep = (size_t)HALF * K * 2;
+    const size_t kstepA = AGM_ROWS ? (size_t)4 * AGM_ROWS * 32 : kstep, hstepA = AGM_ROWS ? (size_t)HALF * 32 : hstep;
     const unsigned ldsw = (unsigned)wid * 1024u;
     const int aoff = lds_byte(wr * 64 + fr, fq * 8), boff = lds_byte(wc * 32 + fr, fq * 8);
 #define PG8_SA(b, h) (((b) * 2 + (h)) * HTB)
@@ -160,16 +162,16 @@
     bf16x8 At[4][2], B0[2][2], B1[2][2];
     const char* cA = S.baseA(cur); const char* cB = S.baseB(cur);
     if constexpr (SP2) {
-        PG8_STAGE(PG8_SB(0, 0), cB, voffB); PG8_STAGE(PG8_SB(0, 1), cB + hstep, voffB); PG8_STAGE(PG8_SA(0, 0), cA, voffA); PG8_STAGE(PG8_SA(0, 1), cA + hstep, voffA);
+        PG8_STAGE(PG8_SB(0, 0), cB, voffB); PG8_STAGE(PG8_SB(0, 1), cB + hstep, voffB); PG8_STAGE(PG8_SA(0, 0), cA, voffA); PG8_STAGE(PG8_SA(0, 1), cA + hstepA, voffA);
         if (wr == 1) PG8_BAR;
         PG8_WAIT_V(2); PG8_BAR;
-        PG8_STAGE(PG8_SB(1, 0), cB + kstep, voffB); PG8_STAGE(PG8_SA(1, 0), cA + kstep, voffA); PG8_STAGE(PG8_SB(1, 1), cB + hstep + kstep, voffB);
+        PG8_STAGE(PG8_SB(1, 0), cB + kstep, voffB); PG8_STAGE(PG8_SA(1, 0), cA + kstepA, voffA); PG8_STAGE(PG8_SB(1, 1), cB + hstep + kstep, voffB);
         PG8_WAIT_V(6); PG8_BAR;
     } else {
-        PG8_STAGE(PG8_SB(0, 0), cB, voffB); PG8_STAGE(PG8_SA(0, 0), cA, voffA); PG8_STAGE(PG8_SB(0, 1), cB + hstep, voffB); PG8_STAGE(PG8_SA(0, 1), cA + hstep, voffA);
+        PG8_STAGE(PG8_SB(0, 0), cB, voffB); PG8_STAGE(PG8_SA(0, 0), cA, voffA); PG8_STAGE(PG8_SB(0, 1), cB + hstep, voffB); PG8_STAGE(PG8_SA(0, 1), cA + hstepA, voffA);
         if (wr == 1) PG8_BAR;
         PG8_WAIT_V(4); PG8_BAR;
-        PG8_STAGE(PG8_SB(1, 0), cB + kstep, voffB); PG8_STAGE(PG8_SA(1, 0), cA + kstep, voffA); PG8_STAGE(PG8_SB(1, 1), cB + hstep + kstep, voffB);
+        PG8_STAGE(PG8_SB(1, 0), cB + kstep, voffB); PG8_STAGE(PG8_SA(1, 0), cA + kstepA, voffA); PG8_STAGE(PG8_SB(1, 1), cB + hstep + kstep, voffB);
         PG8_WAIT_V(6); PG8_BAR;
     }
     for (;;) {
@@ -177,20 +179,20 @@
         const char* nA = has_next ? S.baseA(nxt) : cA; const char* nB = has_next ? S.baseB(nxt) : cB;
         for (int t = 0; t < nt; t += 2) {
             const bool last = (t == nt - 2);
-            const char* a1 = cA + (size_t)(t + 1) * kstep;
-            const char* a2 = last ? nA : cA + (size_t)(t + 2) * kstep; const char* b2 = last ? nB : cB + (size_t)(t + 2) * kstep;
-            const char* a3 = a2 + kstep; const char* b3 = b2 + kstep;
+            const char* a1 = cA + (size_t)(t + 1) * kstepA;
+            const char* a2 = last ? nA : cA + (size_t)(t + 2) * kstepA; const char* b2 = last ? nB : cB + (size_t)(t + 2) * kstep;
+            const char* a3 = a2 + kstepA; const char* b3 = b2 + kstep;
             if constexpr (SP2) {
-            PG8_LDB(B0, 0, 0); PG8_LDB(B1, 0, 1); PG8_SCHED; PG8_LDA(At, 0, 0); PG8_STAGE(PG8_SA(1, 1), a1 + hstep, voffA);
+            PG8_LDB(B0, 0, 0); PG8_LDB(B1, 0, 1); PG8_SCHED; PG8_LDA(At, 0, 0); PG8_STAGE(PG8_SA(1, 1), a1 + hstepA, voffA);
             PG8_WAIT_V(8); PG8_WAIT_L(0); PG8_BAR; PG8_MMA(0, 0, At, B0); PG8_MMA(0, 1, At, B1); PG8_BAR; PG8_SCHED;
             PG8_LDA(At, 0, 1); PG8_STAGE(PG8_SB(0, 0), b2, voffB); PG8_STAGE(PG8_SB(0, 1), b2 + hstep, voffB); PG8_STAGE(PG8_SA(0, 0), a2, voffA);
             PG8_WAIT_V(8); PG8_WAIT_L(0); PG8_BAR; PG8_MMA(1, 0, At, B0); PG8_MMA(1, 1, At, B1); PG8_BAR; PG8_SCHED;
-            PG8_LDB(B0, 1, 0); PG8_LDB(B1, 1, 1); PG8_SCHED; PG8_LDA(At, 1, 0); PG8_STAGE(PG8_SA(0, 1), a2 + hstep, voffA);
+            PG8_LDB(B0, 1, 0); PG8_LDB(B1, 1, 1); PG8_SCHED; PG8_LDA(At, 1, 0); PG8_STAGE(PG8_SA(0, 1), a2 + hstepA, voffA);
             PG8_WAIT_V(8); PG8_WAIT_L(0); PG8_BAR; PG8_MMA(0, 0, At, B0); PG8_MMA(0, 1, At, B1); PG8_BAR; PG8_SCHED;
             PG8_LDA(At, 1, 1); PG8_STAGE(PG8_SB(1, 0), b3, voffB); PG8_STAGE(PG8_SB(1, 1), b3 + hstep, voffB); PG8_STAGE(PG8_SA(1, 0), a3, voffA);
             PG8_WAIT_V(8); PG8_WAIT_L(0); PG8_BAR; PG8_MMA(1, 0, At, B0); PG8_MMA(1, 1, At, B1); PG8_BAR; PG8_SCHED;
             } else {
-            PG8_LDB(B0, 0, 0); PG8_SCHED; PG8_LDA(At, 0, 0); PG8_STAGE(PG8_SA(1, 1), a1 + hstep, voffA);
+            PG8_LDB(B0, 0, 0); PG8_SCHED; PG8_LDA(At, 0, 0); PG8_STAGE(PG8_SA(1, 1), a1 + hstepA, voffA);
             PG8_WAIT_L(8); PG8_BAR; PG8_WAIT_L(0); PG8_MMA(0, 0, At, B0); PG8_BAR; PG8_SCHED;
             PG8_LDB(B1, 0, 1); PG8_STAGE(PG8_SB(0, 0), b2, voffB);
             PG8_BAR; PG8_WAIT_L(0); PG8_MMA(0, 1, At, B1); PG8_BAR;
@@ -198,7 +200,7 @@
             PG8_BAR; PG8_WAIT_L(0); PG8_MMA(1, 0, At, B0); PG8_BAR; PG8_SCHED;
             PG8_STAGE(PG8_SB(0, 1), b2 + hstep, voffB);
             PG8_WAIT_V(6); PG8_BAR; PG8_MMA(1, 1, At, B1); PG8_BAR;
-            PG8_LDB(B0, 1, 0); PG8_SCHED; PG8_LDA(At, 1, 0); PG8_STAGE(PG8_SA(0, 1), a2 + hstep, voffA);
+            PG8_LDB(B0, 1, 0); PG8_SCHED; PG8_LDA(At, 1, 0); PG8_STAGE(PG8_SA(0, 1), a2 + hstepA, voffA);
             PG8_WAIT_L(8); PG8_BAR; PG8_WAIT_L(0); PG8_MMA(0, 0, At, B0); PG8_BAR; PG8_SCHED;
             PG8_LDB(B1, 1, 1); PG8_STAGE(PG8_SB(1, 0), b3, voffB);
             PG8_BAR; PG8_WAIT_L(0); PG8_MMA(0, 1, At, B1); PG8_BAR;
@@ -249,7 +251,7 @@
     bf16_t* Z; int ldz; float* vstat;
     int e_gelu, e_stat, e_q, q_is_raw;
     float qscale;
-    float* out_mk; float* out_mv; bf16_t* kvbf; bf16_t* vtb; int fused_ug;
+    float* out_mk; float* out_mv; bf16_t* kvbf; bf16_t* vtb; int fused_ug; bf16_t* ug;
     DI void operator()(const f32x4 (&acc)[2][2][4][2], const pg8::Unit& u, int wr, int wc, int fr, int fq) const {
         const int row0 = u.pm * 256 + wr * 64 + fr, col0_ = u.pn * 256 + wc * 32 + 8 * fq;
         if (u.gi == 1) {
@@ -302,7 +304,8 @@
                         for (int e = 0; e < 4; ++e) { s1 += v0[e] + v1[e]; s2 += v0[e] * v0[e] + v1[e] * v1[e]; }
                     }
                     u32x4 w; w.x = pg8::cvt_pk_bf16(v0[0], v0[1]); w.y = pg8::cvt_pk_bf16(v0[2], v0[3]); w.z = pg8::cvt_pk_bf16(v1[0], v1[1]); w.w = pg8::cvt_pk_bf16(v1[2], v1[3]);
-                    *(u32x4*)(rowp + bj * 128) = w; }
+                    if (ug && u.pn < BR / 256) { const int c = col0 + bj * 128; *(u32x4*)(ug + ((size_t)(c >> 4) * M + row) * SC + (c & 8)) = w; }
+                    else *(u32x4*)(rowp + bj * 128) = w; }
                 if (kind == 2) { s1 += __shfl_xor(s1, 16); s1 += __shfl_xor(s1, 32); s2 += __shfl_xor(s2, 16); s2 += __shfl_xor(s2, 32);
                     if (fq == 0) { atomicAdd(vstat + 2 * (size_t)row, s1); atomicAdd(vstat + 2 * (size_t)row + 1, s2); } }
             }
@@ -481,7 +484,7 @@
             for (int m = 0; m < 4; ++m) { const int row = row0 + ai * 128 + m * 16;
 #pragma unroll
                 for (int bj = 0; bj < 2; ++bj) { const int col = col0 + bj * 128;
-                    const u32x4 yg = *(const u32x4*)(YG + (size_t)row * BR + col); const u32x4 sg = *(const u32x4*)(Z1 + (size_t)row * NBW + (BR + XA) + col);
+                    const u32x4 yg = *(const u32x4*)(YG + ((size_t)(col >> 4) * M + row) * SC + (col & 8)); const u32x4 sg = *(const u32x4*)(Z1 + (size_t)row * NBW + (BR + XA) + col);
                     const f32x4 v0 = acc[ai][bj][m][0] + bv[bj][0], v1 = acc[ai][bj][m][1] + bv[bj][1];
                     float o[8]; const float a8[8] = {v0[0], v0[1], v0[2], v0[3], v1[0], v1[1], v1[2], v1[3]};
 #pragma unroll
@@ -967,8 +970,8 @@
 #pragma unroll
     for (int rt = 0; rt < 2; ++rt) { const int rho = 16 * rt + i16, he = (rho >> 2) & 1, re = (rho & 3) + 4 * (rho >> 3);
         rowE[rt] = SAMPLE ? MP + (8 * sub + 4 * he + (re >> 2)) * T_S + (re & 3) : (2 * sub + he) * T_P + re; }
-    const bf16_t* ua = Z1 + (size_t)rowA * NBW + g * SC + 8 * hh;
-    bf16_t* yo0 = YGp + (size_t)rowE[0] * BR + g * SC + 4 * G4; bf16_t* yo1 = YGp + (size_t)rowE[1] * BR + g * SC + 4 * G4;
+    const bf16_t* ua = Z1 + ((size_t)g * M + rowA) * SC + 8 * hh;
+    bf16_t* yo0 = YGp + ((size_t)g * M + rowE[0]) * SC + 4 * G4; bf16_t* yo1 = YGp + ((size_t)g * M + rowE[1]) * SC + 4 * G4;
     const LAS unsigned char* trb = img + (8 * G4 + (i16 >> 2)) * 72 + 8 * (i16 & 3);
     LAS unsigned char* wrb = img + n * 72 + 8 * hh;
     float hr0 = 0.f, hi0 = 0.f, hr1 = 0.f, hi1 = 0.f;
@@ -1005,8 +1008,8 @@
             const float y0 = gelu_tanh(ya[rt][0]), y1 = gelu_tanh(ya[rt][1]), y2 = gelu_tanh(ya[rt][2]), y3 = gelu_tanh(ya[rt][3]); \
             YO[rt].x = cvtpk(y0, y1); YO[rt].y = cvtpk(y2, y3); } \
     } while (0)
-#define S5_LOAD4(U, GI) do { _Pragma("unroll") for (int q4 = 0; q4 < 4; ++q4) U[q4] = *(const bf16x8*)(ua + (size_t)((GI) * 4 + q4) * 16 * NBW); } while (0)
-#define S5_STORE4(Y, GI) do { _Pragma("unroll") for (int q4 = 0; q4 < 4; ++q4) { *(u32x2*)(yo0 + (size_t)((GI) * 4 + q4) * 16 * BR) = Y[q4][0]; *(u32x2*)(yo1 + (size_t)((GI) * 4 + q4) * 16 * BR) = Y[q4][1]; } } while (0)
+#define S5_LOAD4(U, GI) do { _Pragma("unroll") for (int q4 = 0; q4 < 4; ++q4) U[q4] = *(const bf16x8*)(ua + (size_t)((GI) * 4 + q4) * 16 * SC); } while (0)
+#define S5_STORE4(Y, GI) do { _Pragma("unroll") for (int q4 = 0; q4 < 4; ++q4) { *(u32x2*)(yo0 + (size_t)((GI) * 4 + q4) * 16 * SC) = Y[q4][0]; *(u32x2*)(yo1 + (size_t)((GI) * 4 + q4) * 16 * SC) = Y[q4][1]; } } while (0)
 #define S5_GROUP(UC, UN, YP, YC, GI) do { \
         { const int gn = ((GI) + 1 < NGRP) ? (GI) + 1 : NGRP - 1; S5_LOAD4(UN, gn); } \
         if ((GI) > 0) S5_STORE4(YP, (GI) - 1); \
@@ -1113,7 +1116,7 @@
     const float lbr = lbt[2 * (g * SP + 32 * r + n)], lbi = lbt[2 * (g * SP + 32 * r + n) + 1];
     const int ha = (n >> 2) & 1, ra = (n & 3) + 4 * (n >> 3);
     const int rowA = (2 * sub + ha) * T_P + ra;
-    const bf16_t* ua = Z1 + (size_t)rowA * NBW + g * SC + 8 * hh;
+    const bf16_t* ua = Z1 + ((size_t)g * M + rowA) * SC + 8 * hh;
     const int wrre = (32 * r + n) * 72 + 8 * hh, wrim = (64 + 32 * r + n) * 72 + 8 * hh, wru = (128 + n) * 72 + 8 * hh;
     volatile LAS unsigned* fmine = flags + r; volatile LAS unsigned long long* fcons = (volatile LAS unsigned long long*)(flags + 2);
     float hr = 0.f, hi = 0.f;
@@ -1136,7 +1139,7 @@
             w.x = cvtpk(Ti[4 * gq], Ti[4 * gq + 1]); w.y = cvtpk(Ti[4 * gq + 2], Ti[4 * gq + 3]); *(LAS u32x2*)(buf + wrim + 16 * gq) = w; } \
         if constexpr (r == 0) { _Pragma("unroll") for (int gq = 0; gq < 4; ++gq) { u32x2 w; w.x = cvtpk(Tu[4 * gq], Tu[4 * gq + 1]); w.y = cvtpk(Tu[4 * gq + 2], Tu[4 * gq + 3]); *(LAS u32x2*)(buf + wru + 16 * gq) = w; } } \
     } while (0)
-#define S5P_LOAD4(U, GI) do { _Pragma("unroll") for (int q4 = 0; q4 < 4; ++q4) U[q4] = *(const bf16x8*)(ua + (size_t)((GI) * 4 + q4) * 16 * NBW); } while (0)
+#define S5P_LOAD4(U, GI) do { _Pragma("unroll") for (int q4 = 0; q4 < 4; ++q4) U[q4] = __builtin_nontemporal_load((const bf16x8*)(ua + (size_t)((GI) * 4 + q4) * 16 * SC)); } while (0)
 #define S5P_GROUP(UC, UN, GI) do { \
         { const int gn = ((GI) + 3 < NGRP) ? (GI) + 3 : NGRP - 1; S5P_LOAD4(UN, gn); } \
         __builtin_amdgcn_sched_barrier(0); \
@@ -1164,7 +1167,7 @@
         for (int e = 0; e < 8; ++e) dfrag[e] = (8 * G4 + e == i16) ? (short)f2bf(dv) : (short)0; }
     const int rho = 16 * c + i16, he = (rho >> 2) & 1, re = (rho & 3) + 4 * (rho >> 3);
     const int rowE = (2 * sub + he) * T_P + re;
-    bf16_t* yo = YGp + (size_t)rowE * BR + g * SC + 4 * G4;
+    bf16_t* yo = YGp + ((size_t)g * M + rowE) * SC + 4 * G4;
     const int trofs = (8 * G4 + (i16 >> 2)) * 72 + 8 * (i16 & 3) + c * 32;
     volatile LAS unsigned* fmine = flags + 2 + c; volatile LAS unsigned long long* fprod = (volatile LAS unsigned long long*)flags;
     constexpr int NGRP = T_P / 64;
@@ -1184,7 +1187,7 @@
         *fmine = (unsigned)((SIDX) + 2); \
         S5C_GELU(YO0, ya0); S5C_GELU(YO1, ya1); \
     } while (0)
-#define S5C_STORE4(Y, GI) do { _Pragma("unroll") for (int q4 = 0; q4 < 4; ++q4) *(u32x2*)(yo + (size_t)((GI) * 4 + q4) * 16 * BR) = Y[q4]; } while (0)
+#define S5C_STORE4(Y, GI) do { _Pragma("unroll") for (int q4 = 0; q4 < 4; ++q4) *(u32x2*)(yo + (size_t)((GI) * 4 + q4) * 16 * SC) = Y[q4]; } while (0)
     u32x2 yA[4];
 #pragma unroll 1
     for (int gi = 0; gi < NGRP; ++gi) {
@@ -1648,6 +1651,7 @@
 #define MIX ((bf16_t*)(ws + WS_MIX))
 #define OUT ((bf16_t*)(ws + WS_OUT))
 #define PART ((float*)(ws + WS_PART))
+#define UGI ((bf16_t*)(ws + WS_UG))
 #define Y1 ((bf16_t*)(ws + WS_Y1))
 #define VSTAT (SMALL + SM_VSTAT)
 #define SS0 (SMALL + SM_SS0)
@@ -1715,7 +1719,7 @@
 
     if constexpr (IN(1)) {
         pg8::MultiOrder S; S.init(XN, WinA, M, NA, MEMN, Wmem, MMEM, 2 * 2 * XA, D, G, bx);
-        EpiInProj E{Z, ZA, VSTAT, 12, 18, 20, 0, 0.08838834764831845f, out + O_MK, out + O_MV, KVBF, VTB, 1};
+        EpiInProj E{Z, ZA, VSTAT, 12, 18, 20, 0, 0.08838834764831845f, out + O_MK, out + O_MV, KVBF, VTB, 1, nullptr};
         pg8::gemm_phase<EpiInProj, pg8::MultiOrder, PG8_ALIGN, PG8_SP2>(lds, D, S, E);
     }
     SEAM(1);
@@ -1800,7 +1804,7 @@
 
     if constexpr (IN(5)) {
         pg8::MultiOrder S; S.init(XN, WinB, M, NBW, XN, WinB, 0, 0, D, G, bx);
-        EpiInProj E{Z, NBW, VSTAT, BR / 256, BR / 256, (BR + XA) / 256, 1, 0.08838834764831845f, out + O_MK, out + O_MV, KVBF, VTB, 0};
+        EpiInProj E{Z, NBW, VSTAT, BR / 256, BR / 256, (BR + XA) / 256, 1, 0.08838834764831845f, out + O_MK, out + O_MV, KVBF, VTB, 0, UGI};
         pg8::gemm_phase<EpiInProj, pg8::MultiOrder, PG8_ALIGN, PG8_SP2>(lds, D, S, E);
     }
     SEAM(5);
@@ -1812,9 +1816,9 @@
         LAS unsigned char* wl = half + (wave & 3) * ((slot == 0) ? S5_IMG : 16384);
         volatile LAS unsigned* fl = (volatile LAS unsigned*)(lds + RING_BYTES + 2048 + slot * 64);
         if (pitem < SG * 4) {
-            if (role == 0) { __builtin_amdgcn_s_setprio(3); s5_prod<0>(Z, BBT, LB, out + O_HPR, out + O_HPI, half, fl, pitem, lane); }
-            else if (role == 1) { __builtin_amdgcn_s_setprio(3); s5_prod<1>(Z, BBT, LB, out + O_HPR, out + O_HPI, half, fl, pitem, lane); }
-            else { __builtin_amdgcn_s_setprio(1); s5_cons(CTT, ssm_d, YG, half, fl, pitem, role - 2, lane); }
+            if (role == 0) { __builtin_amdgcn_s_setprio(3); s5_prod<0>(UGI, BBT, LB, out + O_HPR, out + O_HPI, half, fl, pitem, lane); }
+            else if (role == 1) { __builtin_amdgcn_s_setprio(3); s5_prod<1>(UGI, BBT, LB, out + O_HPR, out + O_HPI, half, fl, pitem, lane); }
+            else { __builtin_amdgcn_s_setprio(0); s5_cons(CTT, ssm_d, YG, half, fl, pitem, role - 2, lane); }
             __builtin_amdgcn_s_setprio(0);
         } else {
             for (int it = (vcu - NCA) + NCB * (wave - 4); it < NB_S * NH; it += 4 * NCB)
@@ -1831,7 +1835,7 @@
                 if (it >= N_SS + N_TG + N_TO) break;
                 if (it < N_SS) {
 #pragma unroll 1
-                    for (int q = 0; q < 2; ++q) s5_item<true>(Z, BBT, CTT, LB, ssm_d, st_re, st_im, out + O_HSR, out + O_HSI, YG, wl, 2 * it + q, lane); }
+                    for (int q = 0; q < 2; ++q) s5_item<true>(UGI, BBT, CTT, LB, ssm_d, st_re, st_im, out + O_HSR, out + O_HSI, YG, wl, 2 * it + q, lane); }
                 else if (it < N_SS + N_TG) {
 #pragma unroll 1
                     for (int q = 0; q < 4; ++q) p0_transpose_item(w_glu, nullptr, BR, BR, Wglu, 0, (LAS float*)wl, 4 * (it - N_SS) + q, lane); }
@@ -1844,9 +1848,9 @@
     SEAM(6);
 
     if constexpr (IN(8)) {
-        pg8::MultiOrder S; S.init(YG, Wglu, M, BR, YG, Wglu, 0, 0, BR, G, bx);
+        pg8::MultiOrder S; S.init(YG, Wglu, M, BR, YG, Wglu, 0, 0, BR, G, bx); S.tstepA = (size_t)256 * 32;
         EpiGlu E{YG, Z, b_glu, MIX};
-        pg8::gemm_phase<EpiGlu, pg8::MultiOrder, PG8_ALIGN, PG8_SP2>(lds, BR, S, E);
+        pg8::gemm_phase<EpiGlu, pg8::MultiOrder, PG8_ALIGN, PG8_SP2, M>(lds, BR, S, E);
     }
     SEAM(8);
 
@@ -1937,6 +1941,7 @@
 #undef MIX
 #undef OUT
 #undef PART
+#undef UGI
 #undef Y1
 #undef VSTAT
 #undef SS0
```

Measured after the change: 884.5 us. Within noise of the previous version (-0.6%).
